# Kernel tuning notes

Measured on AMD Instinct MI355X. Metric: run time of the kernel, lower is better.

Reference implementation:

```python
"""Hybrid decoder trunk: DEPTH pre-norm residual layers. Each layer has one mixer sub-layer whose mixing width is split into two parallel head groups: an RG-LRU group (Griffin) and a native-sparse-attention group (NSA: compressed, selected top-k and sliding-window branches). A final RMSNorm follows the last layer.
Inputs: x (BATCH, SEQ, D_MODEL) float32 plus per-layer stacked weights. Output: (BATCH, SEQ, D_MODEL).
"""
import numpy as np
import jax, jax.numpy as jnp
from jax import lax

D_MODEL = 1024
BATCH = 4
SEQ = 4096
DEPTH = 4

D_MIX = D_MODEL
D_LRU = D_MIX // 2
H_LRU = 8
LRU_BLK = D_LRU // H_LRU
CONV_W = 4
LRU_C = 8.0
D_NSA = D_MIX - D_LRU
HEAD_DIM = 64
N_HEADS = D_NSA // HEAD_DIM
N_KV = 2
GROUP = N_HEADS // N_KV
KV_W = N_KV * HEAD_DIM
CMP_LEN = 32
CMP_STRIDE = 16
CMP_HID = 256
SLC_BLK = 64
SLC_TOPK = 16
WINDOW = 512
WIN_QBLK = 128
SLC_QBLK = 64
ROPE_THETA = 10000.0
EPS = 1e-6
NEG = -1e30
FORCE_BONUS = 1e4
SCALE = HEAD_DIM ** -0.5
D_IN = 2 * D_LRU + 2 * D_NSA + 6 * KV_W + 3 * N_HEADS


F32 = jnp.float32


def rmsnorm(x, g):
    xf = x.astype(F32)
    y = xf * lax.rsqrt(jnp.mean(xf * xf, axis=-1, keepdims=True) + EPS)
    return (y * g.astype(F32)).astype(x.dtype)


def rope_tables(seq):
    inv = 1.0 / (ROPE_THETA ** (jnp.arange(0, HEAD_DIM, 2, dtype=F32) / HEAD_DIM))
    ang = jnp.arange(seq, dtype=F32)[:, None] * inv[None, :]
    return jnp.cos(ang), jnp.sin(ang)


def apply_rope(t, cos, sin):
    x1, x2 = jnp.split(t.astype(F32), 2, axis=-1)
    c = cos[None, :, None, :]
    s = sin[None, :, None, :]
    return jnp.concatenate([x1 * c - x2 * s, x2 * c + x1 * s], axis=-1).astype(t.dtype)


def causal_depthwise_conv(u, w, b):
    out = lax.conv_general_dilated(u, w[:, None, :].astype(u.dtype), window_strides=(1,), padding=[(CONV_W - 1, 0)], dimension_numbers=('NWC', 'WIO', 'NWC'), feature_group_count=u.shape[-1])
    return out + b


def rg_lru(u, wa, ba, wi, bi, lam):
    B, S, _ = u.shape
    uf = u.astype(F32)
    uh = uf.reshape(B, S, H_LRU, LRU_BLK)
    r = jax.nn.sigmoid(jnp.einsum('bshi,hij->bshj', uh, wa.astype(F32)).reshape(B, S, D_LRU) + ba.astype(F32))
    i = jax.nn.sigmoid(jnp.einsum('bshi,hij->bshj', uh, wi.astype(F32)).reshape(B, S, D_LRU) + bi.astype(F32))
    log_a = -LRU_C * r * jax.nn.softplus(-lam.astype(F32))
    a = jnp.exp(log_a)
    drive = jnp.sqrt(-jnp.expm1(2.0 * log_a)) * (i * uf)

    def combine(lhs, rhs):
        a1, b1 = lhs
        a2, b2 = rhs
        return a1 * a2, a2 * b1 + b2

    _, h = lax.associative_scan(combine, (a, drive), axis=1)
    return h


def compress(kv, pos, w1, w2):
    B, S, Hk, dh = kv.shape
    n_sub = S // CMP_STRIDE
    ratio = CMP_LEN // CMP_STRIDE
    nc = n_sub - ratio + 1
    sub = kv.reshape(B, n_sub, CMP_STRIDE, Hk, dh)
    blocks = jnp.concatenate([sub[:, r:r + nc] for r in range(ratio)], axis=2)
    blocks = blocks + pos[None, None, :, None, :]
    flat = jnp.moveaxis(blocks, 3, 2).reshape(B, nc, Hk, CMP_LEN * dh)
    return jax.nn.silu(flat @ w1) @ w2


def cmp_attention(q, kc, vc):
    B, S, H, dh = q.shape
    nc = kc.shape[1]
    qg = q.reshape(B, S, N_KV, GROUP, dh)
    s = jnp.einsum('bskgd,bckd->bkgsc', qg, kc, preferred_element_type=F32) * SCALE
    t = jnp.arange(S)
    blk_end = jnp.arange(nc) * CMP_STRIDE + CMP_LEN - 1
    valid = blk_end[None, :] <= t[:, None]
    s = jnp.where(valid, s, NEG)
    p = jnp.where(valid, jax.nn.softmax(s, axis=-1), 0.0)
    o = jnp.einsum('bkgsc,bckd->bskgd', p, vc.astype(F32)).reshape(B, S, H, dh)
    return o, p


def selection_indices(p_cmp, seq):
    nc = p_cmp.shape[-1]
    n_slc = seq // SLC_BLK
    c0 = np.arange(nc)[:, None] * CMP_STRIDE
    j0 = np.arange(n_slc)[None, :] * SLC_BLK
    overlap = np.clip(np.minimum(c0 + CMP_LEN, j0 + SLC_BLK) - np.maximum(c0, j0), 0, None) / CMP_LEN
    m = jnp.asarray(overlap, dtype=F32)
    p_slc = jnp.einsum('bkgsc,cj->bksj', p_cmp, m)
    cur = (jnp.arange(seq) // SLC_BLK)[:, None]
    jj = jnp.arange(n_slc)[None, :]
    forced = (jj == 0) | (jj == cur) | (jj == cur - 1)
    score = jnp.where(forced, p_slc + FORCE_BONUS, p_slc)
    score = jnp.where(jj <= cur, score, NEG)
    k = min(SLC_TOPK, n_slc)
    top_s, idx = lax.top_k(score, k)
    return idx, top_s > NEG / 2


def slc_attention(q, k, v, idx, ok):
    B, S, H, dh = q.shape
    n_slc = S // SLC_BLK
    kk = idx.shape[-1]
    nq = S // SLC_QBLK
    kb = jnp.moveaxis(k.reshape(B, n_slc, SLC_BLK, N_KV, dh), 3, 1)
    vb = jnp.moveaxis(v.reshape(B, n_slc, SLC_BLK, N_KV, dh), 3, 1)
    qc = jnp.moveaxis(q.reshape(B, nq, SLC_QBLK, N_KV, GROUP, dh), 1, 0)
    ic = jnp.moveaxis(idx.reshape(B, N_KV, nq, SLC_QBLK, kk), 2, 0)
    okc = jnp.moveaxis(ok.reshape(B, N_KV, nq, SLC_QBLK, kk), 2, 0)
    tc = jnp.arange(S).reshape(nq, SLC_QBLK)
    gather = jax.vmap(jax.vmap(lambda blocks, ix: blocks[ix]))

    def one_block(args):
        qb, ib, okb, tb = args
        ks = gather(kb, ib)
        vs = gather(vb, ib)
        s = jnp.einsum('bqkgd,bkqnpd->bkgqnp', qb, ks, preferred_element_type=F32) * SCALE
        tok = ib[..., None] * SLC_BLK + jnp.arange(SLC_BLK)
        mask = okb[..., None] & (tok <= tb[None, None, :, None, None])
        s = jnp.where(mask[:, :, None], s, NEG)
        p = jax.nn.softmax(s.reshape(B, N_KV, GROUP, SLC_QBLK, kk * SLC_BLK), axis=-1).reshape(s.shape)
        return jnp.einsum('bkgqnp,bkqnpd->bqkgd', p, vs.astype(F32))

    out = lax.map(one_block, (qc, ic, okc, tc))
    return jnp.moveaxis(out, 0, 1).reshape(B, S, H, dh)


def win_attention(q, k, v):
    B, S, H, dh = q.shape
    nb = S // WIN_QBLK
    nback = WINDOW // WIN_QBLK
    pad = ((0, 0), (WINDOW, 0), (0, 0), (0, 0))
    kp = jnp.pad(k, pad).reshape(B, nb + nback, WIN_QBLK, N_KV, dh)
    vp = jnp.pad(v, pad).reshape(B, nb + nback, WIN_QBLK, N_KV, dh)
    kw = jnp.concatenate([kp[:, j:j + nb] for j in range(nback + 1)], axis=2)
    vw = jnp.concatenate([vp[:, j:j + nb] for j in range(nback + 1)], axis=2)
    qb = q.reshape(B, nb, WIN_QBLK, N_KV, GROUP, dh)
    s = jnp.einsum('bnqkgd,bnpkd->bnkgqp', qb, kw, preferred_element_type=F32) * SCALE
    n_idx = jnp.arange(nb)[:, None]
    tq = n_idx * WIN_QBLK + jnp.arange(WIN_QBLK)[None, :]
    tk = n_idx * WIN_QBLK - WINDOW + jnp.arange((nback + 1) * WIN_QBLK)[None, :]
    diff = tq[:, :, None] - tk[:, None, :]
    mask = (diff >= 0) & (diff < WINDOW) & (tk[:, None, :] >= 0)
    s = jnp.where(mask[None, :, None, None], s, NEG)
    p = jax.nn.softmax(s, axis=-1)
    return jnp.einsum('bnkgqp,bnpkd->bnqkgd', p, vw.astype(F32)).reshape(B, S, H, dh)


def hybrid_layer(x, g, w_in, conv_w, conv_b, wa, ba, wi, bi, lam, pos_k, pos_v, kw1, kw2, vw1, vw2, w_out, cos, sin):
    B, S, _ = x.shape
    h = rmsnorm(x, g)
    z = h @ w_in
    splits = [int(c) for c in np.cumsum([D_LRU, D_LRU, D_NSA, D_NSA, KV_W, KV_W, KV_W, KV_W, KV_W, KV_W])]
    u_lru, g_lru, q, g_nsa, kc, vc, ks, vs, kwn, vwn, gate_logits = jnp.split(z, splits, axis=-1)
    y_lru = rg_lru(causal_depthwise_conv(u_lru, conv_w, conv_b), wa, ba, wi, bi, lam)
    heads = lambda t: t.reshape(B, S, N_KV, HEAD_DIM)
    q = q.reshape(B, S, N_HEADS, HEAD_DIM)
    o_cmp, p_cmp = cmp_attention(q, compress(heads(kc), pos_k, kw1, kw2), compress(heads(vc), pos_v, vw1, vw2))
    idx, ok = selection_indices(p_cmp, S)
    q_rot = apply_rope(q, cos, sin)
    o_slc = slc_attention(q_rot, apply_rope(heads(ks), cos, sin), heads(vs), idx, ok)
    o_win = win_attention(q_rot, apply_rope(heads(kwn), cos, sin), heads(vwn))
    gates = jax.nn.sigmoid(gate_logits.astype(F32)).reshape(B, S, N_HEADS, 3)
    y_nsa = (gates[..., 0:1] * o_cmp + gates[..., 1:2] * o_slc + gates[..., 2:3] * o_win).reshape(B, S, D_NSA)
    y = jnp.concatenate([y_lru * jax.nn.silu(g_lru.astype(F32)), y_nsa * jax.nn.silu(g_nsa.astype(F32))], axis=-1).astype(x.dtype)
    return x + y @ w_out


def setup_inputs(seed: int = 0) -> dict:
    key = jax.random.key(seed)
    ks = jax.random.split(key, 20)
    nrm = lambda k, shape, scale: jax.random.normal(k, shape, dtype=F32) * scale
    u = jax.random.uniform(ks[7], (DEPTH, D_LRU), dtype=F32, minval=0.9, maxval=0.999)
    a0 = u ** (1.0 / LRU_C)
    return {
        'x': nrm(ks[0], (BATCH, SEQ, D_MODEL), 1.0),
        'norm_g': 1.0 + nrm(ks[1], (DEPTH, D_MODEL), 0.02),
        'w_in': nrm(ks[2], (DEPTH, D_MODEL, D_IN), D_MODEL ** -0.5),
        'conv_w': nrm(ks[3], (DEPTH, CONV_W, D_LRU), CONV_W ** -0.5),
        'conv_b': nrm(ks[4], (DEPTH, D_LRU), 0.02),
        'lru_wa': nrm(ks[5], (DEPTH, H_LRU, LRU_BLK, LRU_BLK), LRU_BLK ** -0.5),
        'lru_ba': nrm(ks[6], (DEPTH, D_LRU), 0.02),
        'lru_wi': nrm(ks[8], (DEPTH, H_LRU, LRU_BLK, LRU_BLK), LRU_BLK ** -0.5),
        'lru_bi': nrm(ks[9], (DEPTH, D_LRU), 0.02),
        'lru_lambda': jnp.log(a0) - jnp.log1p(-a0),
        'cmp_pos_k': nrm(ks[10], (DEPTH, CMP_LEN, HEAD_DIM), 0.1),
        'cmp_pos_v': nrm(ks[11], (DEPTH, CMP_LEN, HEAD_DIM), 0.1),
        'cmp_k_w1': nrm(ks[12], (DEPTH, CMP_LEN * HEAD_DIM, CMP_HID), (CMP_LEN * HEAD_DIM) ** -0.5),
        'cmp_k_w2': nrm(ks[13], (DEPTH, CMP_HID, HEAD_DIM), CMP_HID ** -0.5),
        'cmp_v_w1': nrm(ks[14], (DEPTH, CMP_LEN * HEAD_DIM, CMP_HID), (CMP_LEN * HEAD_DIM) ** -0.5),
        'cmp_v_w2': nrm(ks[15], (DEPTH, CMP_HID, HEAD_DIM), CMP_HID ** -0.5),
        'w_out': nrm(ks[16], (DEPTH, D_MIX, D_MODEL), D_MIX ** -0.5),
        'final_g': 1.0 + nrm(ks[17], (D_MODEL,), 0.02),
    }


def reference(x, norm_g, w_in, conv_w, conv_b, lru_wa, lru_ba, lru_wi, lru_bi, lru_lambda, cmp_pos_k, cmp_pos_v, cmp_k_w1, cmp_k_w2, cmp_v_w1, cmp_v_w2, w_out, final_g):
    cos, sin = rope_tables(x.shape[1])
    h = x
    for l in range(DEPTH):
        h = hybrid_layer(h, norm_g[l], w_in[l], conv_w[l], conv_b[l], lru_wa[l], lru_ba[l], lru_wi[l], lru_bi[l], lru_lambda[l], cmp_pos_k[l], cmp_pos_v[l], cmp_k_w1[l], cmp_k_w2[l], cmp_v_w1[l], cmp_v_w2[l], w_out[l], cos, sin)
    return rmsnorm(h, final_g)
```

## Files before the change

### kernel.hip

```cpp
#include <hip/hip_runtime.h>
#include <stdint.h>
#include <cstdio>

#ifndef NSA_MODE
#define NSA_MODE 1
#endif
#define NSA_PROBE (NSA_MODE == 2)
#ifndef REP_PH
#define REP_PH 0
#endif
#ifndef PHSEL
#define PHSEL 0xFF
#endif
#ifndef MK_N_LAUNCHES
#define MK_N_LAUNCHES 1
#endif

typedef unsigned short bf16_t;
typedef short bf16x8 __attribute__((ext_vector_type(8)));
typedef float f32x4 __attribute__((ext_vector_type(4)));
typedef unsigned u32x4 __attribute__((ext_vector_type(4)));
typedef unsigned u32x2 __attribute__((ext_vector_type(2)));
#define LAS __attribute__((address_space(3)))
#define GAS __attribute__((address_space(1)))
typedef GAS const float* gcf;
template <class Tp> __device__ __forceinline__ Tp* asg(Tp* p) { return (Tp*)(GAS Tp*)p; }

constexpr int NB = 4, S = 4096, T = NB * S, D = 1024, DEPTH = 4;
constexpr int DLRU = 512, HLRU = 8, DIN = 2840, NPAD = 3072, ZLD = 2848;
constexpr int ZU = 0, ZGL = 512, ZQ = 1024, ZGN = 1536, ZKC = 2048, ZVC = 2176, ZKS = 2304, ZVS = 2432, ZKW = 2560, ZVW = 2688, ZGATE = 2816;
constexpr int NC = 255, NCP = 256, CMPH = 256, CMPK = 2048;
constexpr float EPS = 1e-6f, NEGF = -1e30f, SCALE = 0.125f;
constexpr int NTHR = 512, NWAVE = 8;
constexpr int NPHASE = 2 + 4 * DEPTH;

constexpr size_t al256(size_t x) { return (x + 255) & ~(size_t)255; }
constexpr size_t WS_PANEL = 14400;
constexpr size_t WS_PROBE = 15360;
constexpr size_t WS_BAR   = 0;
constexpr size_t WS_WTIN  = 16384;
constexpr size_t WS_WTOUT = WS_WTIN  + al256((size_t)DEPTH * NPAD * D * 2);
constexpr size_t WS_W1T   = WS_WTOUT + al256((size_t)DEPTH * D * D * 2);
constexpr size_t WS_W2T   = WS_W1T   + al256((size_t)DEPTH * 2 * CMPH * CMPK * 2);
constexpr size_t WS_WAT   = WS_W2T   + al256((size_t)DEPTH * 2 * 64 * CMPH * 2);
constexpr size_t WS_BIAS1 = WS_WAT   + al256((size_t)DEPTH * 2 * HLRU * 64 * 64 * 2);
constexpr size_t WS_LRUC  = WS_BIAS1 + al256((size_t)DEPTH * 2 * CMPH * 4);
constexpr size_t WS_ROPEC = WS_LRUC  + al256((size_t)DEPTH * DLRU * 4);
constexpr size_t WS_ROPES = WS_ROPEC + al256((size_t)S * 32 * 4);
constexpr size_t WS_XB    = WS_ROPES + al256((size_t)S * 32 * 4);
constexpr size_t WS_SSQ   = WS_XB    + al256((size_t)T * D * 2);
constexpr size_t WS_Z     = WS_SSQ   + al256((size_t)T * 16 * 4);
constexpr size_t WS_KR    = WS_Z     + al256((size_t)T * ZLD * 2);
constexpr size_t WS_KCMP  = WS_KR    + al256((size_t)T * 256 * 2);
constexpr size_t WS_VCMP  = WS_KCMP  + al256((size_t)NB * 2 * NCP * 64 * 2);
constexpr size_t WS_DBUF  = WS_VCMP  + al256((size_t)NB * 2 * NCP * 64 * 2);
constexpr size_t WS_AGG   = WS_DBUF  + al256((size_t)T * DLRU * 4);
constexpr size_t WS_YBUF  = WS_AGG   + al256((size_t)NB * 128 * DLRU * 2 * 4);
constexpr size_t WS_END   = WS_YBUF  + al256((size_t)T * D * 2);
static_assert(WS_END <= (size_t)256 * 1024 * 1024, "workspace map exceeds 256 MiB");
#ifndef WT_MASK
#define WT_MASK 255
#endif
typedef unsigned wt_u32x4 __attribute__((ext_vector_type(4)));
__device__ __forceinline__ void st16wt(const unsigned char* ws, const void* ptr, wt_u32x4 v) {
    const __amdgpu_buffer_rsrc_t r = __builtin_amdgcn_make_buffer_rsrc((void*)ws, (short)0, (int)WS_END, 0x00020000);
    __builtin_amdgcn_raw_buffer_store_b128(v, r, (unsigned)((const unsigned char*)ptr - ws), 0,   16);
}
__device__ __forceinline__ void st16wt_out(const float* out, const void* ptr, wt_u32x4 v) {
    const __amdgpu_buffer_rsrc_t r = __builtin_amdgcn_make_buffer_rsrc((void*)out, (short)0, (int)((size_t)T * D * 4), 0x00020000);
    __builtin_amdgcn_raw_buffer_store_b128(v, r, (unsigned)((const unsigned char*)ptr - (const unsigned char*)out), 0,   16);
}

constexpr int LDS_BYTES = 156 * 1024;
constexpr int LDS_CTL = 0;
constexpr int LDS_INP = 16;
constexpr int LDS_WORK = 256;

struct Params {
    const float *x, *norm_g, *w_in, *conv_w, *conv_b, *lru_wa, *lru_ba, *lru_wi, *lru_bi, *lru_lambda, *pos_k, *pos_v, *k_w1, *k_w2, *v_w1, *v_w2, *w_out, *final_g;
    float* out; unsigned char* ws;
    int ph_lo, ph_hi;
};

__device__ __forceinline__ bf16_t f2bf(float f) { unsigned u = __float_as_uint(f); u += 0x7fffu + ((u >> 16) & 1u); return (bf16_t)(u >> 16); }
__device__ __forceinline__ float bf2f(bf16_t h) { return __uint_as_float(((unsigned)h) << 16); }
__device__ __forceinline__ unsigned pack2(float lo, float hi) { return (unsigned)f2bf(lo) | ((unsigned)f2bf(hi) << 16); }
__device__ __forceinline__ unsigned cvtpk_(float lo, float hi) { unsigned r; asm("v_cvt_pk_bf16_f32 %0, %1, %2" : "=v"(r) : "v"(lo), "v"(hi)); return r; }
__device__ __forceinline__ float bflo(unsigned w) { return __uint_as_float(w << 16); }
__device__ __forceinline__ float bfhi(unsigned w) { return __uint_as_float(w & 0xffff0000u); }
__device__ __forceinline__ float sigmoidf_(float x) { return 1.0f / (1.0f + __expf(-x)); }
__device__ __forceinline__ float siluf_(float x) { return x / (1.0f + __expf(-x)); }
__device__ __forceinline__ float wave_max(float v) {
#pragma unroll
    for (int o = 32; o > 0; o >>= 1) v = fmaxf(v, __shfl_xor(v, o));
    return v; }
__device__ __forceinline__ float wave_sum(float v) {
#pragma unroll
    for (int o = 32; o > 0; o >>= 1) v += __shfl_xor(v, o);
    return v; }

#define XB_TMO      128
#define XB_XCNT(j)  (256  + 64 * (j))
#define XB_XSUB(j)  (1280 + 64 * (j))
#define XB_XGEN(j)  (2304 + 64 * (j))
#define XB_TOP      3328
#define XB_TOPGEN   3392
#define XCD_BAR_WORDS 3456
#define XB_SPIN_CAP (1u << 22)
__device__ __forceinline__ unsigned xb_ld(unsigned* p)              { return __hip_atomic_load(p, __ATOMIC_RELAXED, __HIP_MEMORY_SCOPE_AGENT); }
__device__ __forceinline__ unsigned xb_add(unsigned* p, unsigned v) { return __hip_atomic_fetch_add(p, v, __ATOMIC_RELAXED, __HIP_MEMORY_SCOPE_AGENT); }
__device__ __forceinline__ unsigned xb_xcc_id() { return (unsigned)__builtin_amdgcn_s_getreg((3 << 11) | 20) & 0xFu; }
#define XB_SPIN(cond, bar) do { unsigned _sp = 0; while (cond) { __builtin_amdgcn_s_sleep(1); \
    if ((++_sp & 255u) == 0u) { if (xb_ld(&(bar)[XB_TMO])) break; if (_sp > XB_SPIN_CAP) { atomicAdd(&(bar)[XB_TMO], 1u); break; } } } } while (0)
struct XcdBarrier { unsigned* bar; unsigned x; volatile LAS unsigned* st; };
__device__ __forceinline__ XcdBarrier xcd_barrier_post(unsigned* bar, volatile LAS unsigned* st) {
    XcdBarrier b; b.bar = bar; b.x = xb_xcc_id(); b.st = st;
    if (threadIdx.x == 0) (void)xb_add(&bar[XB_XCNT(b.x)], 1u);
    return b;
}
__device__ __forceinline__ void xcd_barrier_complete(unsigned* bar, unsigned x, unsigned& nloc, unsigned& nx) {
    const unsigned G = gridDim.x * gridDim.y * gridDim.z;
    unsigned sum, cnt, mine, sp = 0u;
    for (;;) {
        sum = 0u; cnt = 0u; mine = 0u;
#pragma unroll
        for (unsigned j = 0; j < 16; ++j) { const unsigned c = xb_ld(&bar[XB_XCNT(j)]); sum += c; cnt += (c > 0u) ? 1u : 0u; mine = (j == x) ? c : mine; }
        if (sum == G) break;
        __builtin_amdgcn_s_sleep(1);
        if ((++sp & 255u) == 0u) { if (xb_ld(&bar[XB_TMO])) break; if (sp > XB_SPIN_CAP) { atomicAdd(&bar[XB_TMO], 1u); break; } }
    }
    nloc = mine > 0u ? mine : 1u; nx = cnt > 0u ? cnt : 1u;
}
__device__ __forceinline__ void xcd_barrier(const XcdBarrier& b) {
    asm volatile("s_waitcnt vmcnt(0)" ::: "memory");
    __syncthreads();
    if (threadIdx.x == 0) {
        unsigned* bar = b.bar;
        __builtin_amdgcn_s_waitcnt(0);
        unsigned nloc = b.st[0], nx = b.st[1];
        if (nloc == 0u) { xcd_barrier_complete(bar, b.x, nloc, nx); b.st[0] = nloc; b.st[1] = nx; }
        const unsigned old = xb_add(&bar[XB_XSUB(b.x)], 1u);
        const unsigned gen = old / nloc;
        if (old + 1u == (gen + 1u) * nloc) {
            __builtin_amdgcn_fence(__ATOMIC_RELEASE, "agent");
            asm volatile("s_waitcnt vmcnt(0)" ::: "memory");
            const unsigned og = xb_add(&bar[XB_TOP], 1u);
            const unsigned tg = og / nx;
            if (og + 1u == (tg + 1u) * nx) xb_add(&bar[XB_TOPGEN], 1u);
            else XB_SPIN(xb_ld(&bar[XB_TOPGEN]) == tg, bar);
            __builtin_amdgcn_fence(__ATOMIC_ACQUIRE, "agent");
            xb_add(&bar[XB_XGEN(b.x)], 1u);
            asm volatile("s_waitcnt vmcnt(0)" ::: "memory");
        } else {
            XB_SPIN(xb_ld(&bar[XB_XGEN(b.x)]) == gen, bar);
            __builtin_amdgcn_fence(__ATOMIC_ACQUIRE, "agent");
            asm volatile("s_waitcnt vmcnt(0)" ::: "memory");
        }
    }
    __syncthreads();
}

struct Frame {
    Params p;
    LAS unsigned char* lds;
    int tid, lane, wave, bid;
    __device__ __forceinline__ gcf in(int i) const { const unsigned long long v = *(const LAS unsigned long long*)(lds + LDS_INP + 8 * i);
        const unsigned lo = __builtin_amdgcn_readfirstlane((unsigned)v), hi = __builtin_amdgcn_readfirstlane((unsigned)(v >> 32)); return (gcf)(((unsigned long long)hi << 32) | lo); }
    __device__ __forceinline__ bf16_t* wt_in()  const { return (bf16_t*)(p.ws + WS_WTIN); }
    __device__ __forceinline__ bf16_t* wt_out() const { return (bf16_t*)(p.ws + WS_WTOUT); }
    __device__ __forceinline__ bf16_t* w1t()    const { return (bf16_t*)(p.ws + WS_W1T); }
    __device__ __forceinline__ bf16_t* w2t()    const { return (bf16_t*)(p.ws + WS_W2T); }
    __device__ __forceinline__ bf16_t* wat()    const { return (bf16_t*)(p.ws + WS_WAT); }
    __device__ __forceinline__ float*  bias1()  const { return (float*)(p.ws + WS_BIAS1); }
    __device__ __forceinline__ float*  lruc()   const { return (float*)(p.ws + WS_LRUC); }
    __device__ __forceinline__ float*  ropec()  const { return (float*)(p.ws + WS_ROPEC); }
    __device__ __forceinline__ float*  ropes()  const { return (float*)(p.ws + WS_ROPES); }
    __device__ __forceinline__ bf16_t* xb()     const { return (bf16_t*)(p.ws + WS_XB); }
    __device__ __forceinline__ unsigned* lrus()  const { return (unsigned*)(p.ws + WS_DBUF); }
    __device__ __forceinline__ float*  abuf()   const { return (float*)(p.ws + WS_XB); }
    __device__ __forceinline__ float*  ssq()    const { return (float*)(p.ws + WS_SSQ); }
    __device__ __forceinline__ bf16_t* z()      const { return (bf16_t*)(p.ws + WS_Z); }
    __device__ __forceinline__ bf16_t* kr()     const { return (bf16_t*)(p.ws + WS_KR); }
    __device__ __forceinline__ bf16_t* kcmp()   const { return (bf16_t*)(p.ws + WS_KCMP); }
    __device__ __forceinline__ bf16_t* vcmp()   const { return (bf16_t*)(p.ws + WS_VCMP); }
    __device__ __forceinline__ float*  dbuf()   const { return (float*)(p.ws + WS_DBUF); }
    __device__ __forceinline__ float*  agg()    const { return (float*)(p.ws + WS_AGG); }
    __device__ __forceinline__ bf16_t* ybuf()   const { return (bf16_t*)(p.ws + WS_YBUF); }
};

template <int BM, int BN, int WM, int WN, int PF, class APtr>
__device__ __forceinline__ void gemm_mainloop(const APtr& aptr, const bf16_t* __restrict__ Bt, int ldb, int K, int n0, LAS unsigned char* smem,
                                              f32x4 (&acc)[BM / WM / 16][BN / WN / 16], int tid) {
    constexpr int MT = BM / WM / 16, NT = BN / WN / 16;
    constexpr int ACH = BM * 8 / NTHR, BCH = BN * 8 / NTHR;
    static_assert(ACH >= 1 && BCH >= 1, "tile too small for 512 threads");
    constexpr int ABYTES = BM * 128, BBYTES = BN * 128;
    const int lane = tid & 63, wave = tid >> 6, wm = wave / WN, wn = wave % WN;
    const int fr = lane & 15, fq = lane >> 4;
#pragma unroll
    for (int i = 0; i < MT; ++i)
#pragma unroll
        for (int j = 0; j < NT; ++j) acc[i][j] = (f32x4){0.f, 0.f, 0.f, 0.f};
    u32x4 ra[PF][ACH], rb[PF][BCH];
    const int nk = K / 64;
#define GM_LOAD(slot, kt_) do { const int k1_ = (kt_) * 64; \
        _Pragma("unroll") for (int i = 0; i < ACH; ++i) { const int idx = tid + NTHR * i, r = idx >> 3, c = idx & 7; ra[slot][i] = *(const u32x4*)(aptr(r, k1_) + c * 8); } \
        _Pragma("unroll") for (int i = 0; i < BCH; ++i) { const int idx = tid + NTHR * i, r = idx >> 3, c = idx & 7; rb[slot][i] = *(const u32x4*)(Bt + (size_t)(n0 + r) * ldb + k1_ + c * 8); } } while (0)
#define GM_WRITE(slot, buf_) do { LAS unsigned char* An = smem + (buf_) * ABYTES; LAS unsigned char* Bn = smem + 2 * ABYTES + (buf_) * BBYTES; \
        _Pragma("unroll") for (int i = 0; i < ACH; ++i) { const int idx = tid + NTHR * i, r = idx >> 3, c = idx & 7; *(LAS u32x4*)(An + r * 128 + ((c ^ (r & 7)) << 4)) = ra[slot][i]; } \
        _Pragma("unroll") for (int i = 0; i < BCH; ++i) { const int idx = tid + NTHR * i, r = idx >> 3, c = idx & 7; *(LAS u32x4*)(Bn + r * 128 + ((c ^ (r & 7)) << 4)) = rb[slot][i]; } } while (0)
#pragma unroll
    for (int s = 0; s < PF; ++s) if (s < nk) GM_LOAD(s, s);
    GM_WRITE(0, 0);
    __syncthreads();
    for (int kt0 = 0; kt0 < nk; kt0 += PF) {
#pragma unroll
        for (int u = 0; u < PF; ++u) {
            const int kt = kt0 + u;
            if (kt < nk) {
                const int cur = kt & 1;
                if (kt + PF < nk) GM_LOAD(u, kt + PF);
                const LAS unsigned char* As = smem + cur * ABYTES;
                const LAS unsigned char* Bs = smem + 2 * ABYTES + cur * BBYTES;
#pragma unroll
                for (int kk = 0; kk < 2; ++kk) {
                    bf16x8 af[MT], bfr[NT];
#pragma unroll
                    for (int i = 0; i < MT; ++i) { const int r = wm * MT * 16 + i * 16 + fr, c = kk * 4 + fq; af[i] = *(const LAS bf16x8*)(As + r * 128 + ((c ^ (r & 7)) << 4)); }
#pragma unroll
                    for (int j = 0; j < NT; ++j) { const int r = wn * NT * 16 + j * 16 + fr, c = kk * 4 + fq; bfr[j] = *(const LAS bf16x8*)(Bs + r * 128 + ((c ^ (r & 7)) << 4)); }
#pragma unroll
                    for (int i = 0; i < MT; ++i)
#pragma unroll
                        for (int j = 0; j < NT; ++j) acc[i][j] = __builtin_amdgcn_mfma_f32_16x16x32_bf16(bfr[j], af[i], acc[i][j], 0, 0, 0);
                }
                if (kt + 1 < nk) GM_WRITE((u + 1) % PF, cur ^ 1);
                __syncthreads();
            }
        }
    }
#undef GM_LOAD
#undef GM_WRITE
}

struct APlain { const bf16_t* A; int lda; int m0; __device__ __forceinline__ const bf16_t* operator()(int r, int k0) const { return A + (size_t)(m0 + r) * lda + k0; } };

namespace pg8 {
#define PG8_LAS __attribute__((address_space(3)))
typedef unsigned short bf16_t;
typedef short bf16x8 __attribute__((ext_vector_type(8)));
typedef float f32x4 __attribute__((ext_vector_type(4)));
typedef unsigned u32x4 __attribute__((ext_vector_type(4)));
constexpr int BM = 256, BK = 64, HALF = 128, HTB = HALF * BK * 2  , STAGE_BYTES = 8 * HTB, NXCD = 8, WGM = 8;

__host__ __device__ __forceinline__ int lds_byte(int r, int c) { const int st = (r >> 4) * 2 + (c >> 5), rr = r & 15, cc = c & 31, ob = rr * 64 + cc * 2; return st * 1024 + (ob ^ (((ob >> 9) & 1) << 5)); }
__host__ __device__ __forceinline__ void stage_rc(int b, int& R, int& C) { const int st = b / 1024, sb = b % 1024, swz = sb ^ (((sb >> 9) & 1) << 5); R = (st >> 1) * 16 + swz / 64; C = (st & 1) * 32 + (swz % 64) / 2; }
__host__ __device__ __forceinline__ int perm32(int rho) { const int n = rho >> 4, i = rho & 15; return 8 * (i >> 2) + 4 * n + (i & 3); }

struct Unit { int pm, pn; };
struct Gemm { const bf16_t* A; const bf16_t* Bt; int M, N, K; };

struct StaticOrder {
    int nM, nN, nwg, G, c;
    __host__ __device__ void init(int M, int N, int G_, int c_) { nM = M / BM; nN = N / BM; nwg = nM * nN; G = G_; c = c_; }
    __host__ __device__ bool next(int i, Unit& u) const {
        const long L = (long)i * G + c; if (L >= nwg) return false;
        int wgid = (int)L; { const int q = nwg / NXCD, r = nwg % NXCD, xcd = wgid % NXCD, off = wgid / NXCD; wgid = (xcd < r ? xcd * (q + 1) : r * (q + 1) + (xcd - r) * q) + off; }
        const int nig = WGM * nN, gid = wgid / nig, fm = gid * WGM, gsz = (nM - fm) < WGM ? (nM - fm) : WGM;
        u.pm = fm + ((wgid % nig) % gsz); u.pn = (wgid % nig) / gsz; return true;
    }
    __device__ __forceinline__ void a_ready(const Unit&) const {}
    __device__ __forceinline__ void done(const Unit&) const {}
};

__device__ __forceinline__ unsigned cvt_pk_bf16(float lo, float hi) { unsigned r; asm volatile("v_cvt_pk_bf16_f32 %0, %1, %2" : "=v"(r) : "v"(lo), "v"(hi)); return r; }
struct EpiInProj {
    static constexpr bool PERM = true, AFTER_DRAIN = false;
    bf16_t* Z; const float* ssq; int ldz, ncol; const unsigned char* ws;
    __device__ __forceinline__ void operator()(const f32x4 (&acc)[2][2][4][2], const Unit& u, int wr, int wc, int fr, int fq) const {
        const int row0 = u.pm * BM + wr * 64 + fr, col0 = u.pn * BM + wc * 32 + 8 * fq;
#pragma unroll
        for (int ai = 0; ai < 2; ++ai)
#pragma unroll
            for (int m = 0; m < 4; ++m) {
                const int row = row0 + ai * HALF + m * 16;
                const f32x4* sp = (const f32x4*)(ssq + (size_t)row * 16);
                const f32x4 s4 = (sp[0] + sp[1]) + (sp[2] + sp[3]);
                const float rs = __builtin_amdgcn_rsqf(((s4[0] + s4[1]) + (s4[2] + s4[3])) * (1.0f / 1024.0f) + 1e-6f);
                bf16_t* rowp = Z + (size_t)row * ldz;
#pragma unroll
                for (int bj = 0; bj < 2; ++bj) {
                    const int col = col0 + bj * HALF;
                    if (col < ncol) { const f32x4 v0 = acc[ai][bj][m][0] * rs, v1 = acc[ai][bj][m][1] * rs;
                        u32x4 w; w.x = cvt_pk_bf16(v0[0], v0[1]); w.y = cvt_pk_bf16(v0[2], v0[3]); w.z = cvt_pk_bf16(v1[0], v1[1]); w.w = cvt_pk_bf16(v1[2], v1[3]);
                        if constexpr ((WT_MASK & 1) != 0) st16wt(ws, rowp + col, w); else *(u32x4*)(rowp + col) = w; }
                }
            }
    }
};
template <bool FIRST> struct EpiOutProj {
    static constexpr bool PERM = true, AFTER_DRAIN = false;
    GAS const float* xin; bf16_t* xb; float* ssq; const unsigned char* ws;
    __device__ __forceinline__ void operator()(const f32x4 (&acc)[2][2][4][2], const Unit& u, int wr, int wc, int fr, int fq) const {
        const int row0 = u.pm * BM + wr * 64 + fr, col0 = u.pn * BM + wc * 32 + 8 * fq;
#pragma unroll
        for (int ai = 0; ai < 2; ++ai)
#pragma unroll
            for (int m = 0; m < 4; ++m) {
                const int row = row0 + ai * HALF + m * 16;
                float ss = 0.f;
#pragma unroll
                for (int bj = 0; bj < 2; ++bj) {
                    const size_t o = (size_t)row * 1024 + col0 + bj * HALF;
                    f32x4 v0, v1;
                    if constexpr (FIRST) { v0 = __builtin_nontemporal_load((GAS const f32x4*)(xin + o)) + acc[ai][bj][m][0]; v1 = __builtin_nontemporal_load((GAS const f32x4*)(xin + o + 4)) + acc[ai][bj][m][1]; }
                    else { const u32x4 xw = *(const u32x4*)(xb + o);
                        v0 = (f32x4){__uint_as_float(xw.x << 16), __uint_as_float(xw.x & 0xffff0000u), __uint_as_float(xw.y << 16), __uint_as_float(xw.y & 0xffff0000u)} + acc[ai][bj][m][0];
                        v1 = (f32x4){__uint_as_float(xw.z << 16), __uint_as_float(xw.z & 0xffff0000u), __uint_as_float(xw.w << 16), __uint_as_float(xw.w & 0xffff0000u)} + acc[ai][bj][m][1]; }
                    u32x4 w; w.x = cvt_pk_bf16(v0[0], v0[1]); w.y = cvt_pk_bf16(v0[2], v0[3]); w.z = cvt_pk_bf16(v1[0], v1[1]); w.w = cvt_pk_bf16(v1[2], v1[3]);
                    if constexpr ((WT_MASK & 2) != 0) st16wt(ws, xb + o, w); else *(u32x4*)(xb + o) = w;
                    ss += ((v0[0] * v0[0] + v0[1] * v0[1]) + (v0[2] * v0[2] + v0[3] * v0[3])) + ((v1[0] * v1[0] + v1[1] * v1[1]) + (v1[2] * v1[2] + v1[3] * v1[3]));
                }
                ss += __shfl_xor(ss, 16); ss += __shfl_xor(ss, 32);
                if (fq == 0) ssq[(size_t)row * 16 + u.pn * 4 + wc] = ss;
            }
    }
};

struct EpiOutFinal {
    static constexpr bool PERM = true, AFTER_DRAIN = true;
    const bf16_t* xb; float* out; GAS const float* gain; unsigned* slot; unsigned* cnt; unsigned* tmo;
    __device__ __forceinline__ void operator()(const f32x4 (&)[2][2][4][2], const Unit&, int, int, int, int) const {}
    __device__ __forceinline__ void fused(f32x4 (&acc)[2][2][4][2], const Unit& u, int wr, int wc, int fr, int fq, PG8_LAS unsigned char* lds, int wid, int lane) const {
        PG8_LAS float* P = (PG8_LAS float*)lds;
        PG8_LAS float* Sr = (PG8_LAS float*)(lds + 4096);
        const int row0 = u.pm * BM + wr * 64 + fr, col0 = u.pn * BM + wc * 32 + 8 * fq;
#pragma unroll
        for (int ai = 0; ai < 2; ++ai)
#pragma unroll
            for (int m = 0; m < 4; ++m) {
                const int row = row0 + ai * HALF + m * 16;
                float ss = 0.f;
#pragma unroll
                for (int bj = 0; bj < 2; ++bj) {
                    const u32x4 xw = *(const u32x4*)(xb + (size_t)row * 1024 + col0 + bj * HALF);
                    const f32x4 v0 = (f32x4){__uint_as_float(xw.x << 16), __uint_as_float(xw.x & 0xffff0000u), __uint_as_float(xw.y << 16), __uint_as_float(xw.y & 0xffff0000u)} + acc[ai][bj][m][0];
                    const f32x4 v1 = (f32x4){__uint_as_float(xw.z << 16), __uint_as_float(xw.z & 0xffff0000u), __uint_as_float(xw.w << 16), __uint_as_float(xw.w & 0xffff0000u)} + acc[ai][bj][m][1];
                    acc[ai][bj][m][0] = v0; acc[ai][bj][m][1] = v1;
                    ss += ((v0[0] * v0[0] + v0[1] * v0[1]) + (v0[2] * v0[2] + v0[3] * v0[3])) + ((v1[0] * v1[0] + v1[1] * v1[1]) + (v1[2] * v1[2] + v1[3] * v1[3]));
                }
                ss += __shfl_xor(ss, 16); ss += __shfl_xor(ss, 32);
                if (fq == 0) P[(ai * HALF + wr * 64 + m * 16 + fr) * 4 + wc] = ss;
            }
        asm volatile("s_waitcnt lgkmcnt(0)" ::: "memory"); __builtin_amdgcn_s_barrier(); asm volatile("" ::: "memory");
        const int rowl = wid * 32 + (lane & 31);
        if (lane < 32) { const f32x4 p4 = *(const PG8_LAS f32x4*)(P + rowl * 4);
            __hip_atomic_store(slot + (size_t)(u.pm * BM + rowl) * 4 + u.pn, __float_as_uint((p4[0] + p4[1]) + (p4[2] + p4[3])), __ATOMIC_RELAXED, __HIP_MEMORY_SCOPE_AGENT); }
        asm volatile("s_waitcnt vmcnt(0)" ::: "memory");
        if (lane == 0) __hip_atomic_fetch_add(cnt + 2 * u.pm, 1u, __ATOMIC_RELAXED, __HIP_MEMORY_SCOPE_AGENT);
        if (wid == 0) {
            unsigned sp = 0u;
            for (;;) {
                if ((unsigned)__builtin_amdgcn_readfirstlane(__hip_atomic_load(cnt + 2 * u.pm, __ATOMIC_RELAXED, __HIP_MEMORY_SCOPE_AGENT)) >= 32u) break;
                __builtin_amdgcn_s_sleep(2);
                if ((++sp & 255u) == 0u) { if (__hip_atomic_load(tmo, __ATOMIC_RELAXED, __HIP_MEMORY_SCOPE_AGENT)) break; if (sp > (1u << 22)) { if (lane == 0) __hip_atomic_fetch_add(tmo, 1u, __ATOMIC_RELAXED, __HIP_MEMORY_SCOPE_AGENT); break; } }
            }
            __builtin_amdgcn_fence(__ATOMIC_ACQUIRE, "agent");
        }
        asm volatile("s_waitcnt vmcnt(0) lgkmcnt(0)" ::: "memory"); __builtin_amdgcn_s_barrier(); asm volatile("" ::: "memory");
        if (lane < 32) { const unsigned* sl = slot + (size_t)(u.pm * BM + rowl) * 4; float t = 0.f;
#pragma unroll
            for (int k = 0; k < 4; ++k) t += __uint_as_float(__hip_atomic_load(sl + k, __ATOMIC_RELAXED, __HIP_MEMORY_SCOPE_AGENT));
            Sr[rowl] = 1.0f / sqrtf(t * (1.0f / 1024.0f) + 1e-6f); }
        asm volatile("s_waitcnt lgkmcnt(0)" ::: "memory"); __builtin_amdgcn_s_barrier(); asm volatile("" ::: "memory");
        f32x4 g[2][2];
#pragma unroll
        for (int bj = 0; bj < 2; ++bj)
#pragma unroll
            for (int n = 0; n < 2; ++n) g[bj][n] = *(GAS const f32x4*)(gain + col0 + bj * HALF + 4 * n);
#pragma unroll
        for (int ai = 0; ai < 2; ++ai)
#pragma unroll
            for (int m = 0; m < 4; ++m) {
                const int row = row0 + ai * HALF + m * 16;
                const float rs = Sr[ai * HALF + wr * 64 + m * 16 + fr];
#pragma unroll
                for (int bj = 0; bj < 2; ++bj)
#pragma unroll
                    for (int n = 0; n < 2; ++n) *(f32x4*)(out + (size_t)row * 1024 + col0 + bj * HALF + 4 * n) = acc[ai][bj][m][n] * rs * g[bj][n];
            }
    }
};

template <class Epi, class Sched, bool ALIGN_EPI = false, bool SP2 = false>
__device__ __forceinline__ void gemm_phase(PG8_LAS unsigned char* lds, const Gemm g, const Sched& S, const Epi& E, const int tid_in) {
    const int tid = tid_in, wid = __builtin_amdgcn_readfirstlane(tid >> 6), lane = tid & 63, wr = wid >> 2, wc = wid & 3, fr = lane & 15, fq = lane >> 4;
    const int K = g.K, nt = K / BK;
    unsigned voffA[2], voffB[2];
#pragma unroll
    for (int i = 0; i < 2; ++i) { int R, C; stage_rc(tid * 16 + i * 8192, R, C); const int Rb = Epi::PERM ? ((R & ~31) + perm32(R & 31)) : R;
        voffA[i] = (unsigned)(R * K + C) * 2u; voffB[i] = (unsigned)(Rb * K + C) * 2u; }
    const size_t kstep = (size_t)(BK * 2);
    const size_t hstep = (size_t)HALF * K * 2;
    const size_t tstep = 2 * hstep;
    const unsigned ldsw = (unsigned)wid * 1024u;
    const int aoff = lds_byte(wr * 64 + fr, fq * 8), boff = lds_byte(wc * 32 + fr, fq * 8);
#define PG8_SA(b, h) (((b) * 2 + (h)) * HTB)
#define PG8_SB(b, h) ((4 + (b) * 2 + (h)) * HTB)
#define PG8_STAGE(bufoff, gbase, voff) do { _Pragma("unroll") for (int _i = 0; _i < 2; ++_i) \
        __builtin_amdgcn_global_load_lds((const unsigned*)((const char*)(gbase) + (voff)[_i]), (PG8_LAS unsigned*)(lds + (bufoff) + ldsw + _i * 8192), 16, 0, 0); } while (0)
#define PG8_LDA(dst, b, h) do { _Pragma("unroll") for (int m = 0; m < 4; ++m) _Pragma("unroll") for (int k = 0; k < 2; ++k) dst[m][k] = *(const PG8_LAS bf16x8*)(lds + PG8_SA(b, h) + aoff + m * 2048 + k * 1024); } while (0)
#define PG8_LDB(dst, b, h) do { _Pragma("unroll") for (int n = 0; n < 2; ++n) _Pragma("unroll") for (int k = 0; k < 2; ++k) dst[n][k] = *(const PG8_LAS bf16x8*)(lds + PG8_SB(b, h) + boff + n * 2048 + k * 1024); } while (0)
#define PG8_MMA(ai, bj, At, Bt) do { __builtin_amdgcn_s_setprio(1); _Pragma("unroll") for (int m = 0; m < 4; ++m) _Pragma("unroll") for (int n = 0; n < 2; ++n) _Pragma("unroll") for (int k = 0; k < 2; ++k) \
        acc[ai][bj][m][n] = __builtin_amdgcn_mfma_f32_16x16x32_bf16(Bt[n][k], At[m][k], acc[ai][bj][m][n], 0, 0, 0); __builtin_amdgcn_s_setprio(0); } while (0)
#define PG8_WAIT_V(n) asm volatile("s_waitcnt vmcnt(" #n ")" ::: "memory")
#define PG8_WAIT_L(n) asm volatile("s_waitcnt lgkmcnt(" #n ")" ::: "memory")
#define PG8_BAR __builtin_amdgcn_s_barrier()
#define PG8_SCHED __builtin_amdgcn_sched_barrier(0)
    Unit cur, nxt; int ui = 0;
    if (!S.next(0, cur)) return;
    f32x4 acc[2][2][4][2];
#pragma unroll
    for (int a = 0; a < 2; ++a)
#pragma unroll
        for (int b = 0; b < 2; ++b)
#pragma unroll
            for (int m = 0; m < 4; ++m)
#pragma unroll
                for (int n = 0; n < 2; ++n) acc[a][b][m][n] = (f32x4){0.f, 0.f, 0.f, 0.f};
    bf16x8 At[4][2], B0[2][2], B1[2][2];
    const char* cA = (const char*)g.A + (size_t)cur.pm * tstep; const char* cB = (const char*)g.Bt + (size_t)cur.pn * tstep;
    S.a_ready(cur);
    if constexpr (SP2) {
        PG8_STAGE(PG8_SB(0, 0), cB, voffB); PG8_STAGE(PG8_SB(0, 1), cB + hstep, voffB); PG8_STAGE(PG8_SA(0, 0), cA, voffA); PG8_STAGE(PG8_SA(0, 1), cA + hstep, voffA);
        if (wr == 1) PG8_BAR;
        PG8_WAIT_V(2); PG8_BAR;
        PG8_STAGE(PG8_SB(1, 0), cB + kstep, voffB); PG8_STAGE(PG8_SA(1, 0), cA + kstep, voffA); PG8_STAGE(PG8_SB(1, 1), cB + hstep + kstep, voffB);
        PG8_WAIT_V(6); PG8_BAR;
    } else {
        PG8_STAGE(PG8_SB(0, 0), cB, voffB); PG8_STAGE(PG8_SA(0, 0), cA, voffA); PG8_STAGE(PG8_SB(0, 1), cB + hstep, voffB); PG8_STAGE(PG8_SA(0, 1), cA + hstep, voffA);
        if (wr == 1) PG8_BAR;
        PG8_WAIT_V(4); PG8_BAR;
        PG8_STAGE(PG8_SB(1, 0), cB + kstep, voffB); PG8_STAGE(PG8_SA(1, 0), cA + kstep, voffA); PG8_STAGE(PG8_SB(1, 1), cB + hstep + kstep, voffB);
        PG8_WAIT_V(6); PG8_BAR;
    }
    for (;;) {
        const bool has_next = S.next(ui + 1, nxt);
        const char* nA = has_next ? (const char*)g.A + (size_t)nxt.pm * tstep : cA; const char* nB = has_next ? (const char*)g.Bt + (size_t)nxt.pn * tstep : cB;
        for (int t = 0; t < nt; t += 2) {
            const bool last = (t == nt - 2);
            const char* a1 = cA + (size_t)(t + 1) * kstep;
            const char* a2 = last ? nA : cA + (size_t)(t + 2) * kstep; const char* b2 = last ? nB : cB + (size_t)(t + 2) * kstep;
            const char* a3 = a2 + kstep; const char* b3 = b2 + kstep;
            if (last && has_next) S.a_ready(nxt);
            if constexpr (SP2) {
            PG8_LDB(B0, 0, 0); PG8_LDB(B1, 0, 1); PG8_SCHED; PG8_LDA(At, 0, 0); PG8_STAGE(PG8_SA(1, 1), a1 + hstep, voffA);
            PG8_WAIT_V(8); PG8_WAIT_L(0); PG8_BAR; PG8_MMA(0, 0, At, B0); PG8_MMA(0, 1, At, B1); PG8_BAR; PG8_SCHED;
            PG8_LDA(At, 0, 1); PG8_STAGE(PG8_SB(0, 0), b2, voffB); PG8_STAGE(PG8_SB(0, 1), b2 + hstep, voffB); PG8_STAGE(PG8_SA(0, 0), a2, voffA);
            PG8_WAIT_V(8); PG8_WAIT_L(0); PG8_BAR; PG8_MMA(1, 0, At, B0); PG8_MMA(1, 1, At, B1); PG8_BAR; PG8_SCHED;
            PG8_LDB(B0, 1, 0); PG8_LDB(B1, 1, 1); PG8_SCHED; PG8_LDA(At, 1, 0); PG8_STAGE(PG8_SA(0, 1), a2 + hstep, voffA);
            PG8_WAIT_V(8); PG8_WAIT_L(0); PG8_BAR; PG8_MMA(0, 0, At, B0); PG8_MMA(0, 1, At, B1); PG8_BAR; PG8_SCHED;
            PG8_LDA(At, 1, 1); PG8_STAGE(PG8_SB(1, 0), b3, voffB); PG8_STAGE(PG8_SB(1, 1), b3 + hstep, voffB); PG8_STAGE(PG8_SA(1, 0), a3, voffA);
            PG8_WAIT_V(8); PG8_WAIT_L(0); PG8_BAR; PG8_MMA(1, 0, At, B0); PG8_MMA(1, 1, At, B1); PG8_BAR; PG8_SCHED;
            } else {
            PG8_LDB(B0, 0, 0); PG8_SCHED; PG8_LDA(At, 0, 0); PG8_STAGE(PG8_SA(1, 1), a1 + hstep, voffA);
            PG8_WAIT_L(8); PG8_BAR; PG8_WAIT_L(0); PG8_MMA(0, 0, At, B0); PG8_BAR; PG8_SCHED;
            PG8_LDB(B1, 0, 1); PG8_STAGE(PG8_SB(0, 0), b2, voffB);
            PG8_BAR; PG8_WAIT_L(0); PG8_MMA(0, 1, At, B1); PG8_BAR;
            PG8_LDA(At, 0, 1); PG8_STAGE(PG8_SA(0, 0), a2, voffA);
            PG8_BAR; PG8_WAIT_L(0); PG8_MMA(1, 0, At, B0); PG8_BAR; PG8_SCHED;
            PG8_STAGE(PG8_SB(0, 1), b2 + hstep, voffB);
            PG8_WAIT_V(6); PG8_BAR; PG8_MMA(1, 1, At, B1); PG8_BAR;
            PG8_LDB(B0, 1, 0); PG8_SCHED; PG8_LDA(At, 1, 0); PG8_STAGE(PG8_SA(0, 1), a2 + hstep, voffA);
            PG8_WAIT_L(8); PG8_BAR; PG8_WAIT_L(0); PG8_MMA(0, 0, At, B0); PG8_BAR; PG8_SCHED;
            PG8_LDB(B1, 1, 1); PG8_STAGE(PG8_SB(1, 0), b3, voffB);
            PG8_BAR; PG8_WAIT_L(0); PG8_MMA(0, 1, At, B1); PG8_BAR;
            PG8_LDA(At, 1, 1); PG8_STAGE(PG8_SA(1, 0), a3, voffA);
            PG8_BAR; PG8_WAIT_L(0); PG8_MMA(1, 0, At, B0); PG8_BAR; PG8_SCHED;
            PG8_STAGE(PG8_SB(1, 1), b3 + hstep, voffB);
            PG8_WAIT_V(6); PG8_BAR; PG8_MMA(1, 1, At, B1); PG8_BAR;
            }
        }
        if constexpr (ALIGN_EPI) { if (wr == 0) PG8_BAR; }
        if constexpr (!Epi::AFTER_DRAIN) { E(acc, cur, wr, wc, fr, fq); S.done(cur); }
        if (!has_next) break;
#pragma unroll
        for (int a = 0; a < 2; ++a)
#pragma unroll
            for (int b = 0; b < 2; ++b)
#pragma unroll
                for (int m = 0; m < 4; ++m)
#pragma unroll
                    for (int n = 0; n < 2; ++n) acc[a][b][m][n] = (f32x4){0.f, 0.f, 0.f, 0.f};
        cur = nxt; cA = nA; cB = nB; ++ui;
        if constexpr (ALIGN_EPI) { if (wr == 1) PG8_BAR; }
    }
    PG8_WAIT_V(0);
    if constexpr (!ALIGN_EPI) { if (wr == 0) PG8_BAR; }
    PG8_BAR;
    if constexpr (Epi::AFTER_DRAIN) { E.fused(acc, cur, wr, wc, fr, fq, lds, wid, lane); S.done(cur); }
#undef PG8_SA
#undef PG8_SB
#undef PG8_STAGE
#undef PG8_LDA
#undef PG8_LDB
#undef PG8_MMA
#undef PG8_WAIT_V
#undef PG8_WAIT_L
#undef PG8_BAR
#undef PG8_SCHED
}
}

__device__ __forceinline__ void tr_tile(const Frame& F, gcf src, int R, int C, int ld_src, bf16_t* __restrict__ dst, int ld_dst, int Cpad, gcf rowscale, int r0, int c0) {
    LAS float* tile = (LAS float*)(F.lds + LDS_WORK);
#pragma unroll
    for (int i = 0; i < 2; ++i) {
        const int idx = F.tid + NTHR * i, rl = idx >> 4, c4 = (idx & 15) * 4;
        const int r = r0 + rl, c = c0 + c4;
        f32x4 v = (f32x4){0.f, 0.f, 0.f, 0.f};
        if (c < C) { v = __builtin_nontemporal_load((GAS const f32x4*)(src + (size_t)r * ld_src + c)); if (rowscale) v = v * rowscale[r]; }
        tile[rl * 65 + c4] = v[0]; tile[rl * 65 + c4 + 1] = v[1]; tile[rl * 65 + c4 + 2] = v[2]; tile[rl * 65 + c4 + 3] = v[3];
    }
    __syncthreads();
    {
        const int cl = F.tid >> 3, rg = (F.tid & 7) * 8;
        const int c = c0 + cl;
        if (c < Cpad) {
            u32x4 w;
            w.x = pack2(tile[(rg + 0) * 65 + cl], tile[(rg + 1) * 65 + cl]); w.y = pack2(tile[(rg + 2) * 65 + cl], tile[(rg + 3) * 65 + cl]);
            w.z = pack2(tile[(rg + 4) * 65 + cl], tile[(rg + 5) * 65 + cl]); w.w = pack2(tile[(rg + 6) * 65 + cl], tile[(rg + 7) * 65 + cl]);
            if constexpr ((WT_MASK & 4) != 0) st16wt(F.p.ws, dst + (size_t)c * ld_dst + r0 + rg, w); else *(u32x4*)(dst + (size_t)c * ld_dst + r0 + rg) = w;
        }
    }
    __syncthreads();
}

__device__ __forceinline__ void prep_layer(const Frame& F, int l) {
    const int G = gridDim.x, bid = F.bid;
    constexpr int T_IN = 16 * 48, T_OUT = 16 * 16, T_W1 = 32 * 4, T_W2 = 4, T_G = 8;
    constexpr int PER_L = T_IN + T_OUT + 2 * T_W1 + 2 * T_W2 + 2 * T_G;
    for (int it = bid; it < PER_L; it += G) {
        int j = it;
        if (j < T_IN) { tr_tile(F, F.in(2) + (size_t)l * D * DIN, D, DIN, DIN, F.wt_in() + (size_t)l * NPAD * D, D, NPAD, F.in(1) + l * D, (j % 16) * 64, (j / 16) * 64); continue; }
        j -= T_IN;
        if (j < T_OUT) { tr_tile(F, F.in(16) + (size_t)l * D * D, D, D, D, F.wt_out() + (size_t)l * D * D, D, D, nullptr, (j % 16) * 64, (j / 16) * 64); continue; }
        j -= T_OUT;
        if (j < 2 * T_W1) { const int kv = j / T_W1, jj = j % T_W1; gcf src = (kv ? F.in(14) : F.in(12)) + (size_t)l * CMPK * CMPH;
            tr_tile(F, src, CMPK, CMPH, CMPH, F.w1t() + (size_t)(l * 2 + kv) * CMPH * CMPK, CMPK, CMPH, nullptr, (jj % 32) * 64, (jj / 32) * 64); continue; }
        j -= 2 * T_W1;
        if (j < 2 * T_W2) { const int kv = j / T_W2, jj = j % T_W2; gcf src = (kv ? F.in(15) : F.in(13)) + (size_t)l * CMPH * 64;
            tr_tile(F, src, CMPH, 64, 64, F.w2t() + (size_t)(l * 2 + kv) * 64 * CMPH, CMPH, 64, nullptr, jj * 64, 0); continue; }
        j -= 2 * T_W2;
        { const int gsel = j / T_G, h = j % T_G; gcf src = (gsel ? F.in(7) : F.in(5)) + ((size_t)l * HLRU + h) * 64 * 64;
            tr_tile(F, src, 64, 64, 64, F.wat() + ((size_t)(l * 2 + gsel) * HLRU + h) * 64 * 64, 64, 64, nullptr, 0, 0); }
    }
    {
        LAS float* red = (LAS float*)(F.lds + LDS_WORK);
        for (int it = G - 1 - bid; it < 2 * 8; it += G) {
            const int kv = (it >> 3) & 1, jb = it & 7;
            gcf w1 = (kv ? F.in(14) : F.in(12)) + (size_t)l * CMPK * CMPH;
            gcf pos = (kv ? F.in(11) : F.in(10)) + (size_t)l * CMPK;
            const int j = jb * 32 + (F.tid & 31), ks = F.tid >> 5;
            float s = 0.f;
#pragma unroll 1
            for (int k0 = ks * 128; k0 < ks * 128 + 128; k0 += 16) {
                float wv[16], pv[16];
#pragma unroll
                for (int i = 0; i < 16; ++i) { wv[i] = w1[(size_t)(k0 + i) * CMPH + j]; pv[i] = pos[k0 + i]; }
#pragma unroll
                for (int i = 0; i < 16; ++i) s += pv[i] * wv[i];
            }
            red[ks * 32 + (F.tid & 31)] = s;
            __syncthreads();
            if (F.tid < 32) { float t = 0.f;
#pragma unroll
                for (int q = 0; q < 16; ++q) t += red[q * 32 + F.tid];
                F.bias1()[(l * 2 + kv) * CMPH + j] = t; }
            __syncthreads();
        }
    }
    for (int i = bid * NTHR + F.tid; i < DLRU; i += G * NTHR) {
        const float lm = F.in(9)[l * DLRU + i];
        const float sp = (lm > 20.f) ? expf(-lm) : log1pf(expf(-lm));
        F.lruc()[l * DLRU + i] = -8.0f * sp * 1.4426950408889634f;
    }
}

__device__ __forceinline__ void p0_prologue(const Frame& F) {
    const int G = gridDim.x, bid = F.bid;
    prep_layer(F, 0);
    for (int i = bid * NTHR + F.tid; i < S * 32; i += G * NTHR) {
        const int t = i >> 5, f = i & 31;
        const float inv = 1.0f / powf(10000.0f, (float)(2 * f) / 64.0f);
        const float ang = (float)t * inv;
        F.ropec()[i] = cosf(ang); F.ropes()[i] = sinf(ang);
    }
    for (int row = bid * NWAVE + F.wave; row < T; row += G * NWAVE) {
        gcf xr = F.in(0) + (size_t)row * D;
        float ss = 0.f;
#pragma unroll
        for (int i = 0; i < 2; ++i) {
            const f32x4 v = __builtin_nontemporal_load((GAS const f32x4*)(xr + (i * 64 + F.lane) * 8)), v2 = __builtin_nontemporal_load((GAS const f32x4*)(xr + (i * 64 + F.lane) * 8 + 4));
            ss += (v[0] * v[0] + v[1] * v[1] + v[2] * v[2] + v[3] * v[3]) + (v2[0] * v2[0] + v2[1] * v2[1] + v2[2] * v2[2] + v2[3] * v2[3]);
            u32x4 w; w.x = pack2(v[0], v[1]); w.y = pack2(v[2], v[3]); w.z = pack2(v2[0], v2[1]); w.w = pack2(v2[2], v2[3]);
            if constexpr ((WT_MASK & 64) != 0) st16wt(F.p.ws, F.xb() + (size_t)row * D + (i * 64 + F.lane) * 8, w); else *(u32x4*)(F.xb() + (size_t)row * D + (i * 64 + F.lane) * 8) = w;
        }
        ss = wave_sum(ss);
        if (F.lane < 16) F.ssq()[(size_t)row * 16 + F.lane] = (F.lane == 0) ? ss : 0.f;
    }
}

__device__ __forceinline__ void p1_inproj(const Frame& F, int l) {
    pg8::Gemm g{F.xb(), F.wt_in() + (size_t)l * NPAD * D, T, NPAD, D};
    pg8::StaticOrder So; So.init(T, NPAD, (int)gridDim.x, F.bid);
    pg8::EpiInProj E{F.z(), F.ssq(), ZLD, DIN, F.p.ws};
    pg8::gemm_phase<pg8::EpiInProj, pg8::StaticOrder, true, true>(F.lds + LDS_WORK, g, So, E, F.tid);
}

struct ACmp { const bf16_t* z; int zoff; int m0; __device__ __forceinline__ const bf16_t* operator()(int r, int k0) const {
    int m = m0 + r; if (m > NB * NC * 2 - 1) m = NB * NC * 2 - 1;
    const int h = m & 1, bc = m >> 1, b = bc / NC, c = bc % NC;
    return z + (size_t)(b * S + 16 * c + (k0 >> 6)) * ZLD + zoff + h * 64; } };

__device__ __forceinline__ void p2_compress_item(const Frame& F, int l, int item) {
    constexpr int BM = 64, BN = 256;
    const int kv = item & 1, mt0 = item >> 1;
    LAS unsigned char* smem = F.lds + LDS_WORK;
    LAS bf16_t* hid = (LAS bf16_t*)(smem + 2 * BM * 128 + 2 * BN * 128);
    constexpr int HLD = 264;
    f32x4 acc[4][2];
    ACmp ap{F.z(), kv ? ZVC : ZKC, mt0 * BM};
    gemm_mainloop<BM, BN, 1, 8, 3>(ap, F.w1t() + (size_t)(l * 2 + kv) * CMPH * CMPK, CMPK, CMPK, 0, smem, acc, F.tid);
    const int fr = F.lane & 15, fq = F.lane >> 4;
    const float* b1 = F.bias1() + (l * 2 + kv) * CMPH;
#pragma unroll
    for (int i = 0; i < 4; ++i)
#pragma unroll
        for (int j = 0; j < 2; ++j) {
            const int col = F.wave * 32 + j * 16 + 4 * fq, row = i * 16 + fr;
            const f32x4 bb = *(const f32x4*)(b1 + col);
            u32x2 w; w.x = pack2(siluf_(acc[i][j][0] + bb[0]), siluf_(acc[i][j][1] + bb[1])); w.y = pack2(siluf_(acc[i][j][2] + bb[2]), siluf_(acc[i][j][3] + bb[3]));
            *(LAS u32x2*)(hid + row * HLD + col) = w;
        }
    __syncthreads();
    const bf16_t* w2 = F.w2t() + (size_t)(l * 2 + kv) * 64 * CMPH;
    const int mt = F.wave >> 1;
    f32x4 o[2] = {(f32x4){0.f, 0.f, 0.f, 0.f}, (f32x4){0.f, 0.f, 0.f, 0.f}};
#pragma unroll
    for (int kk = 0; kk < 8; ++kk) {
        const bf16x8 a = *(const LAS bf16x8*)(hid + (mt * 16 + fr) * HLD + kk * 32 + fq * 8);
#pragma unroll
        for (int j = 0; j < 2; ++j) {
            const int n = ((F.wave & 1) * 2 + j) * 16 + fr;
            const bf16x8 b = *(const bf16x8*)(w2 + (size_t)n * CMPH + kk * 32 + fq * 8);
            o[j] = __builtin_amdgcn_mfma_f32_16x16x32_bf16(b, a, o[j], 0, 0, 0);
        }
    }
    const int m = mt0 * BM + mt * 16 + fr;
    if (m < NB * NC * 2) {
        const int h = m & 1, bc = m >> 1, b = bc / NC, c = bc % NC;
        bf16_t* dst = (kv ? F.vcmp() : F.kcmp()) + ((size_t)(b * 2 + h) * NCP + c) * 64;
#pragma unroll
        for (int j = 0; j < 2; ++j) { const int col = ((F.wave & 1) * 2 + j) * 16 + 4 * fq; u32x2 w; w.x = pack2(o[j][0], o[j][1]); w.y = pack2(o[j][2], o[j][3]); *(u32x2*)(dst + col) = w; }
    }
    __syncthreads();
}

__device__ __forceinline__ void p2_lru_item(const Frame& F, int l, int item) {
    const Params& p = F.p;
    const int b = item >> 7, ch = item & 127, t0 = ch * 32;
    const size_t tok0 = (size_t)b * S + t0;
    constexpr int ULD = 520;
    LAS bf16_t* U = (LAS bf16_t*)(F.lds + LDS_WORK);
    LAS bf16_t* UC = U + 35 * ULD + 8;
    constexpr int CLD = 72;
    float kw0[4], kw1[4], kw2[4], kw3[4], kbb[4], kbra[4], kbri[4], kc1[4];
    {
        gcf cw_ = F.in(3) + (size_t)l * 4 * DLRU; gcf cb_ = F.in(4) + (size_t)l * DLRU; gcf ba_ = F.in(6) + (size_t)l * DLRU; gcf bi2_ = F.in(8) + (size_t)l * DLRU; const float* lc_ = F.lruc() + (size_t)l * DLRU;
#pragma unroll
        for (int j = 0; j < 4; ++j) { const int chn = 64 * F.wave + 16 * j + (F.lane & 15);
            kw0[j] = cw_[chn]; kw1[j] = cw_[DLRU + chn]; kw2[j] = cw_[2 * DLRU + chn]; kw3[j] = cw_[3 * DLRU + chn]; kbb[j] = cb_[chn];
            kbra[j] = ba_[chn] * -1.4426950408889634f; kbri[j] = bi2_[chn] * -1.4426950408889634f; kc1[j] = lc_[chn]; }
    }
    for (int idx = F.tid; idx < 35 * 64; idx += NTHR) {
        const int r = idx >> 6, c = idx & 63; const int t = t0 - 3 + r;
        u32x4 v = (u32x4){0u, 0u, 0u, 0u};
        if (t >= 0) v = *(const u32x4*)(F.z() + ((size_t)b * S + t) * ZLD + ZU + c * 8);
        *(LAS u32x4*)(U + r * ULD + c * 8) = v;
    }
    __syncthreads();
    const int h = F.wave, fr = F.lane & 15, fq = F.lane >> 4;
    LAS bf16_t* uc = UC + F.wave * 32 * CLD;
#pragma unroll
    for (int nt = 0; nt < 4; ++nt) {
        const int chn = 64 * h + 16 * nt + fr;
        const float w0 = kw0[nt], w1 = kw1[nt], w2 = kw2[nt], w3 = kw3[nt], bb = kbb[nt];
#pragma unroll
        for (int mt = 0; mt < 2; ++mt) {
            float u[7];
#pragma unroll
            for (int q = 0; q < 7; ++q) u[q] = bf2f(U[(16 * mt + 4 * fq + q) * ULD + chn]);
#pragma unroll
            for (int r = 0; r < 4; ++r) uc[(16 * mt + 4 * fq + r) * CLD + 16 * nt + fr] = f2bf(w0 * u[r] + w1 * u[r + 1] + w2 * u[r + 2] + w3 * u[r + 3] + bb);
        }
    }
    __builtin_amdgcn_s_waitcnt(0xC07F);
    __builtin_amdgcn_wave_barrier();
    const bf16_t* wr_ = F.wat() + ((size_t)(l * 2 + 0) * HLRU + h) * 4096;
    const bf16_t* wi_ = F.wat() + ((size_t)(l * 2 + 1) * HLRU + h) * 4096;
    unsigned* lrs = F.lrus();
    LAS unsigned* ost = (LAS unsigned*)(UC + 8 * 32 * CLD) + F.wave * (32 * 68);
    bf16x8 brn[2], bin[2];
#pragma unroll
    for (int kk = 0; kk < 2; ++kk) { brn[kk] = *(const bf16x8*)(wr_ + fr * 64 + kk * 32 + fq * 8); bin[kk] = *(const bf16x8*)(wi_ + fr * 64 + kk * 32 + fq * 8); }
#pragma unroll
    for (int j = 0; j < 4; ++j) {
        const int chn = 64 * h + 16 * j + fr;
        bf16x8 br[2], bi[2];
#pragma unroll
        for (int kk = 0; kk < 2; ++kk) { br[kk] = brn[kk]; bi[kk] = bin[kk]; }
        { const int jn = j < 3 ? j + 1 : 3;
#pragma unroll
          for (int kk = 0; kk < 2; ++kk) { brn[kk] = *(const bf16x8*)(wr_ + (16 * jn + fr) * 64 + kk * 32 + fq * 8); bin[kk] = *(const bf16x8*)(wi_ + (16 * jn + fr) * 64 + kk * 32 + fq * 8); } }
        const float w0 = kw0[j], w1 = kw1[j], w2 = kw2[j], w3 = kw3[j], bb = kbb[j];
        const float bra = kbra[j], bri = kbri[j], c1 = kc1[j];
        float Arun = 1.f, Hrun = 0.f;
        LAS unsigned* ap_ = ost + (4 * fq) * 68 + 16 * j + fr;
#pragma unroll
        for (int mt = 0; mt < 2; ++mt) {
            f32x4 ar = (f32x4){0.f, 0.f, 0.f, 0.f}, ai = (f32x4){0.f, 0.f, 0.f, 0.f};
#pragma unroll
            for (int kk = 0; kk < 2; ++kk) {
                const bf16x8 af = *(const LAS bf16x8*)(uc + (16 * mt + fr) * CLD + kk * 32 + fq * 8);
                ar = __builtin_amdgcn_mfma_f32_16x16x32_bf16(af, br[kk], ar, 0, 0, 0); ai = __builtin_amdgcn_mfma_f32_16x16x32_bf16(af, bi[kk], ai, 0, 0, 0);
            }
            float u[7];
#pragma unroll
            for (int q = 0; q < 7; ++q) u[q] = bf2f(U[(16 * mt + 4 * fq + q) * ULD + chn]);
            float apf[4], hpf[4];
            float a4 = 1.f, h4 = 0.f;
#pragma unroll
            for (int r = 0; r < 4; ++r) {
                const float ucv = w0 * u[r] + w1 * u[r + 1] + w2 * u[r + 2] + w3 * u[r + 3] + bb;
                const float rg = __builtin_amdgcn_rcpf(1.0f + __builtin_amdgcn_exp2f(__builtin_fmaf(ar[r], -1.4426950408889634f, bra)));
                const float ig = __builtin_amdgcn_rcpf(1.0f + __builtin_amdgcn_exp2f(__builtin_fmaf(ai[r], -1.4426950408889634f, bri)));
                const float e2 = c1 * rg;
                const float av = __builtin_amdgcn_exp2f(e2);
                const float x = e2 * 1.3862943611198906f;
                float pl = __builtin_fmaf(x, 1.0f / 6.0f, 1.0f); pl = __builtin_fmaf(x * (1.0f / 5.0f), pl, 1.0f);
                pl = __builtin_fmaf(x * 0.25f, pl, 1.0f); pl = __builtin_fmaf(x * (1.0f / 3.0f), pl, 1.0f); pl = __builtin_fmaf(x * 0.5f, pl, 1.0f);
                const float dr = sqrtf(-x * pl) * (ig * ucv);
                h4 = av * h4 + dr; a4 *= av;
                apf[r] = a4; hpf[r] = h4;
            }
            float Ea, Eh, Ta, Th;
            { const float pa = __shfl_xor(a4, 16), ph = __shfl_xor(h4, 16);
              const float pairA = a4 * pa, pairH = (fq & 1) ? (a4 * ph + h4) : (pa * h4 + ph);
              const float qa = __shfl_xor(pairA, 32), qh = __shfl_xor(pairH, 32);
              Ta = pairA * qa; Th = (fq & 2) ? (pairA * qh + pairH) : (qa * pairH + qh);
              const float e1a = (fq & 1) ? pa : 1.f, e1h = (fq & 1) ? ph : 0.f;
              const float e2a = (fq & 2) ? qa : 1.f, e2h = (fq & 2) ? qh : 0.f;
              Ea = e2a * e1a; Eh = e1a * e2h + e1h; }
            const float Ca = Arun * Ea, Ch = Ea * Hrun + Eh;
#pragma unroll
            for (int r = 0; r < 4; ++r) ap_[(16 * mt + r) * 68] = cvtpk_(Ca * apf[r], apf[r] * Ch + hpf[r]);
            Hrun = Ta * Hrun + Th; Arun *= Ta;
        }
        if (fq == 0) { float* ag = F.agg() + ((size_t)(b * 128 + ch) * DLRU + chn) * 2; *(float2*)ag = make_float2(Arun, Hrun); }
    }
    __builtin_amdgcn_s_waitcnt(0xC07F);
    __builtin_amdgcn_wave_barrier();
#pragma unroll
    for (int i = 0; i < 8; ++i) {
        const int id = i * 64 + F.lane, tk = id >> 4, c4 = (id & 15) * 4;
        if constexpr ((WT_MASK & 32) != 0) st16wt(F.p.ws, lrs + (tok0 + tk) * DLRU + 64 * h + c4, *(const LAS u32x4*)(ost + tk * 68 + c4)); else *(u32x4*)(lrs + (tok0 + tk) * DLRU + 64 * h + c4) = *(const LAS u32x4*)(ost + tk * 68 + c4);
    }
    __syncthreads();
}

__device__ __forceinline__ void p2_ropek_item(const Frame& F, int item) {
    for (int e = F.tid; e < 256 * 16; e += NTHR) {
        const int fg = e & 3, hh = (e >> 2) & 3, tl = e >> 4;
        const int tok = item * 256 + tl, t = tok & (S - 1);
        const bf16_t* zr = F.z() + (size_t)tok * ZLD + ((hh < 2 ? ZKS : ZKW) + (hh & 1) * 64) + fg * 8;
        const u32x4 a = *(const u32x4*)zr, bq = *(const u32x4*)(zr + 32);
        const float* cp = F.ropec() + t * 32 + fg * 8; const float* sp = F.ropes() + t * 32 + fg * 8;
        const f32x4 c0 = *(const f32x4*)cp, c1 = *(const f32x4*)(cp + 4), s0 = *(const f32x4*)sp, s1 = *(const f32x4*)(sp + 4);
        const float x1[8] = {bflo(a.x), bfhi(a.x), bflo(a.y), bfhi(a.y), bflo(a.z), bfhi(a.z), bflo(a.w), bfhi(a.w)};
        const float x2[8] = {bflo(bq.x), bfhi(bq.x), bflo(bq.y), bfhi(bq.y), bflo(bq.z), bfhi(bq.z), bflo(bq.w), bfhi(bq.w)};
        float o1[8], o2[8];
#pragma unroll
        for (int j = 0; j < 8; ++j) { const float c = j < 4 ? c0[j & 3] : c1[j & 3], s = j < 4 ? s0[j & 3] : s1[j & 3]; o1[j] = x1[j] * c - x2[j] * s; o2[j] = x2[j] * c + x1[j] * s; }
        bf16_t* d = F.kr() + (size_t)tok * 256 + hh * 64 + fg * 8;
        u32x4 w1, w2; w1.x = pack2(o1[0], o1[1]); w1.y = pack2(o1[2], o1[3]); w1.z = pack2(o1[4], o1[5]); w1.w = pack2(o1[6], o1[7]);
        w2.x = pack2(o2[0], o2[1]); w2.y = pack2(o2[2], o2[3]); w2.z = pack2(o2[4], o2[5]); w2.w = pack2(o2[6], o2[7]);
        if constexpr ((WT_MASK & 8) != 0) { st16wt(F.p.ws, d, w1); st16wt(F.p.ws, d + 32, w2); } else { *(u32x4*)d = w1; *(u32x4*)(d + 32) = w2; }
    }
}

__device__ __forceinline__ void dot4(const bf16_t* krow, const LAS float* qs, float& d0, float& d1, float& d2, float& d3) {
    d0 = 0.f; d1 = 0.f; d2 = 0.f; d3 = 0.f;
#pragma unroll
    for (int c = 0; c < 8; ++c) {
        const u32x4 kw = *(const u32x4*)(krow + c * 8);
        const float kf[8] = {bflo(kw.x), bfhi(kw.x), bflo(kw.y), bfhi(kw.y), bflo(kw.z), bfhi(kw.z), bflo(kw.w), bfhi(kw.w)};
#pragma unroll
        for (int e4 = 0; e4 < 2; ++e4) {
            const f32x4 q0 = *(const LAS f32x4*)(qs + c * 8 + e4 * 4), q1 = *(const LAS f32x4*)(qs + 64 + c * 8 + e4 * 4), q2 = *(const LAS f32x4*)(qs + 128 + c * 8 + e4 * 4), q3 = *(const LAS f32x4*)(qs + 192 + c * 8 + e4 * 4);
#pragma unroll
            for (int e = 0; e < 4; ++e) { const float kk = kf[e4 * 4 + e]; d0 += q0[e] * kk; d1 += q1[e] * kk; d2 += q2[e] * kk; d3 += q3[e] * kk; }
        }
    }
}

struct OS { float m[4], l[4], o[4]; };
__device__ __forceinline__ void os_init(OS& s) {
#pragma unroll
    for (int g = 0; g < 4; ++g) { s.m[g] = NEGF; s.l[g] = 0.f; s.o[g] = 0.f; } }
__device__ __forceinline__ void os_segment(OS& s, int st, const LAS float* qs_, LAS float* pb, const bf16_t* kbase, const bf16_t* vbase, int t, int lane) {
    const LAS float* qs = qs_; asm volatile("" : "+v"(qs));
    const int key = st + lane;
    const bool valid = key >= 0 && key <= t;
    float d[4] = {0.f, 0.f, 0.f, 0.f};
    if (valid) dot4(kbase + (size_t)key * 256, qs, d[0], d[1], d[2], d[3]);
    float pv[4];
#pragma unroll
    for (int g = 0; g < 4; ++g) {
        const float sc = valid ? d[g] * SCALE : NEGF;
        const float mn = fmaxf(s.m[g], wave_max(sc));
        const float alpha = __expf(s.m[g] - mn);
        pv[g] = valid ? __expf(sc - mn) : 0.f;
        s.l[g] = s.l[g] * alpha + wave_sum(pv[g]); s.o[g] *= alpha; s.m[g] = mn;
    }
    *(LAS f32x4*)(pb + lane * 4) = (f32x4){pv[0], pv[1], pv[2], pv[3]};
    __builtin_amdgcn_s_waitcnt(0xC07F);
    __builtin_amdgcn_wave_barrier();
    const int k0 = st < 0 ? -st : 0;
    const int k1 = (t - st + 1) < 64 ? (t - st + 1) : 64;
    for (int kx = k0; kx < k1; ++kx) {
        const f32x4 pq = *(const LAS f32x4*)(pb + kx * 4);
        const float vv = bf2f(vbase[(size_t)(st + kx) * ZLD + lane]);
        s.o[0] += pq[0] * vv; s.o[1] += pq[1] * vv; s.o[2] += pq[2] * vv; s.o[3] += pq[3] * vv;
    }
    __builtin_amdgcn_wave_barrier();
}

__device__ __forceinline__ void p3_nsa_task(const Frame& F, int l, int tok, int kvh, LAS float* wl  ) {
    const int lane = F.lane;
    const int b = tok >> 12, t = tok & (S - 1);
    LAS float* qs = wl; LAS float* qr = wl + 256; LAS float* pc = wl + 512; LAS float* pb = wl + 1536;
    const bf16_t* zr = F.z() + (size_t)tok * ZLD;
    if (lane < 32) {
        const bf16_t* qp = zr + ZQ + kvh * 256;
        const float c = F.ropec()[t * 32 + lane], s = F.ropes()[t * 32 + lane];
#pragma unroll
        for (int g = 0; g < 4; ++g) {
            const float x1 = bf2f(qp[g * 64 + lane]), x2 = bf2f(qp[g * 64 + lane + 32]);
            qs[g * 64 + lane] = x1; qs[g * 64 + lane + 32] = x2;
            qr[g * 64 + lane] = x1 * c - x2 * s; qr[g * 64 + lane + 32] = x2 * c + x1 * s;
        }
    }
    __builtin_amdgcn_s_waitcnt(0xC07F);
    __builtin_amdgcn_wave_barrier();
    const int nv = (t >= 31) ? (((t - 31) >> 4) + 1) : 0;
    const bf16_t* kc = F.kcmp() + (size_t)(b * 2 + kvh) * NCP * 64;
    const bf16_t* vc = F.vcmp() + (size_t)(b * 2 + kvh) * NCP * 64;
    float ocmp[4] = {0.f, 0.f, 0.f, 0.f};
#pragma unroll 1
    for (int ps = 0; ps < 4; ++ps) {
        const LAS float* qq = qs; asm volatile("" : "+v"(qq));
        const int c = lane + 64 * ps; const bool valid = c < nv;
        float d0 = 0.f, d1 = 0.f, d2 = 0.f, d3 = 0.f;
        if (valid) dot4(kc + (size_t)c * 64, qq, d0, d1, d2, d3);
        pc[c] = valid ? d0 * SCALE : NEGF; pc[256 + c] = valid ? d1 * SCALE : NEGF; pc[512 + c] = valid ? d2 * SCALE : NEGF; pc[768 + c] = valid ? d3 * SCALE : NEGF;
    }
    __builtin_amdgcn_s_waitcnt(0xC07F);
    __builtin_amdgcn_wave_barrier();
#pragma unroll
    for (int g = 0; g < 4; ++g) {
        float sc[4];
#pragma unroll
        for (int ps = 0; ps < 4; ++ps) sc[ps] = pc[g * 256 + lane + 64 * ps];
        const float mm = wave_max(fmaxf(fmaxf(sc[0], sc[1]), fmaxf(sc[2], sc[3])));
        float e[4], su = 0.f;
#pragma unroll
        for (int ps = 0; ps < 4; ++ps) { e[ps] = (sc[ps] > -1e29f) ? __expf(sc[ps] - mm) : 0.f; su += e[ps]; }
        su = wave_sum(su);
        const float inv = (nv > 0) ? 1.0f / su : 0.f;
#pragma unroll
        for (int ps = 0; ps < 4; ++ps) pc[g * 256 + lane + 64 * ps] = e[ps] * inv;
    }
    __builtin_amdgcn_s_waitcnt(0xC07F);
    __builtin_amdgcn_wave_barrier();
    for (int c = 0; c < nv; ++c) {
        const float vv = bf2f(vc[(size_t)c * 64 + lane]);
        ocmp[0] += pc[c] * vv; ocmp[1] += pc[256 + c] * vv; ocmp[2] += pc[512 + c] * vv; ocmp[3] += pc[768 + c] * vv;
    }
    unsigned long long selmask;
    {
        const int j = lane, cur = t >> 6;
        float pslc = 0.f;
#pragma unroll
        for (int q = -1; q <= 3; ++q) {
            const int c = 4 * j + q;
            if (c >= 0 && c < NC) { const float ps = (pc[c] + pc[256 + c]) + (pc[512 + c] + pc[768 + c]); pslc += (q == -1 || q == 3) ? 0.5f * ps : ps; }
        }
        const bool cand = j <= cur;
        const bool forced = (j == 0) || (j == cur) || (j == cur - 1);
        const float score = cand ? (forced ? pslc + 1e4f : pslc) : NEGF;
        int rank = 0;
        for (int i = 0; i < 64; ++i) { const float si = __shfl(score, i); rank += (si > score || (si == score && i < j)) ? 1 : 0; }
        selmask = __ballot(cand && rank < 16);
    }
    __builtin_amdgcn_wave_barrier();
    OS ss; os_init(ss);
    {
        const bf16_t* kb = F.kr() + (size_t)b * S * 256 + kvh * 64;
        const bf16_t* vb = F.z() + (size_t)b * S * ZLD + ZVS + kvh * 64;
        unsigned long long m = selmask;
        while (m) { const int j = (int)__builtin_ctzll(m); m &= (m - 1); os_segment(ss, j * 64, qr, pb, kb, vb, t, lane); }
    }
    OS sw; os_init(sw);
    {
        const bf16_t* kb = F.kr() + (size_t)b * S * 256 + 128 + kvh * 64;
        const bf16_t* vb = F.z() + (size_t)b * S * ZLD + ZVW + kvh * 64;
#pragma unroll 1
        for (int i = 0; i < 8; ++i) { const int st = t - 511 + 64 * i; if (st + 63 >= 0) os_segment(sw, st, qr, pb, kb, vb, t, lane); }
    }
    bf16_t* yb = F.ybuf();
#pragma unroll
    for (int g = 0; g < 4; ++g) {
        const int head = kvh * 4 + g;
        const float g0 = sigmoidf_(bf2f(zr[ZGATE + head * 3 + 0])), g1 = sigmoidf_(bf2f(zr[ZGATE + head * 3 + 1])), g2 = sigmoidf_(bf2f(zr[ZGATE + head * 3 + 2]));
        const float y = g0 * ocmp[g] + g1 * (ss.o[g] / ss.l[g]) + g2 * (sw.o[g] / sw.l[g]);
        const float gn = bf2f(zr[ZGN + head * 64 + lane]);
        yb[(size_t)tok * D + DLRU + head * 64 + lane] = f2bf(y * siluf_(gn));
    }
    __builtin_amdgcn_wave_barrier();
}

typedef float f32x16 __attribute__((ext_vector_type(16)));
typedef short v4i16_t __attribute__((ext_vector_type(4)));
#define MFMA32(a, b, c) __builtin_amdgcn_mfma_f32_32x32x16_bf16(a, b, c, 0, 0, 0)
constexpr float C2LOG = 0.125f * 1.4426950408889634f;
constexpr int SLP = 65;
constexpr int AT_KV = 0, AT_SLAB = 65536, AT_TOT = AT_SLAB + 8 * 32 * 68 * 4, AT_SEL = AT_TOT + 64 * SLP * 4;
__device__ __forceinline__ int crow(int r, int hi) { return (r & 3) + 8 * (r >> 2) + 4 * hi; }
__device__ __forceinline__ unsigned cvtpk(float lo, float hi) { unsigned r; asm("v_cvt_pk_bf16_f32 %0, %1, %2" : "=v"(r) : "v"(lo), "v"(hi)); return r; }
__device__ __forceinline__ float fexp2(float x) { return __builtin_amdgcn_exp2f(x); }
__device__ __forceinline__ u32x4 ldk(const bf16_t* kbase, int pitch, int row0, int wave, int lane) { return *(const u32x4*)(kbase + (size_t)(row0 + lane) * pitch + wave * 8); }
__device__ __forceinline__ u32x4 ldv(const bf16_t* vbase, int pitch, int row0, int wave, int lane) { return *(const u32x4*)(vbase + (size_t)(row0 + 16 * (wave & 3) + (lane >> 2)) * pitch + (wave >> 2) * 32 + (lane & 3) * 8); }
__device__ __forceinline__ void st_tile(LAS unsigned char* buf, int wave, int lane, u32x4 v) { *(LAS u32x4*)(buf + wave * 1024 + lane * 16) = v; }
__device__ __forceinline__ void kfrags(bf16x8 (&kf)[8], const LAS unsigned char* kbuf, int r32, int hi) {
#pragma unroll
    for (int d0 = 0; d0 < 4; ++d0) { kf[2 * d0] = *(const LAS bf16x8*)(kbuf + (2 * d0 + hi) * 1024 + r32 * 16); kf[2 * d0 + 1] = *(const LAS bf16x8*)(kbuf + (2 * d0 + hi) * 1024 + (32 + r32) * 16); }
}
__device__ __forceinline__ bf16x8 vfrag(const LAS unsigned char* vbuf, int ks, int dh, int lane) {
    const int hi = lane >> 5;
    const LAS unsigned char* p = vbuf + dh * 4096 + (16 * ks + 4 * hi + ((lane & 15) >> 2)) * 64 + ((lane >> 4) & 1) * 32 + (lane & 3) * 8;
    const v4i16_t lo = __builtin_amdgcn_ds_read_tr16_b64_v4i16((LAS v4i16_t*)p);
    const v4i16_t hh = __builtin_amdgcn_ds_read_tr16_b64_v4i16((LAS v4i16_t*)(p + 512));
    return (bf16x8){lo[0], lo[1], lo[2], lo[3], hh[0], hh[1], hh[2], hh[3]};
}
__device__ __forceinline__ void scores(f32x16& p0, f32x16& p1, const bf16x8 (&kf)[8], const bf16x8 (&qf)[4]) {
    p0 = (f32x16){0.f}; p1 = (f32x16){0.f};
#pragma unroll
    for (int d0 = 0; d0 < 4; ++d0) { p0 = MFMA32(kf[2 * d0], qf[d0], p0); p1 = MFMA32(kf[2 * d0 + 1], qf[d0], p1); }
}
__device__ __forceinline__ void band_mask(f32x16& p0, f32x16& p1, int mode, int tl, int hi) {
#pragma unroll
    for (int r = 0; r < 16; ++r) {
        const int k0 = crow(r, hi), k1 = k0 + 32;
        bool keep0, keep1;
        if (mode == 1) { keep0 = k0 <= tl; keep1 = k1 <= tl; } else if (mode == 2) { keep0 = k0 > tl; keep1 = k1 > tl; } else { keep0 = k0 < tl; keep1 = k1 < tl; }
        if (!keep0) p0[r] = -INFINITY; if (!keep1) p1[r] = -INFINITY;
    }
}
__device__ __forceinline__ float rowmax32(const f32x16& p0, const f32x16& p1) {
    float a = fmaxf(p0[0], p1[0]);
#pragma unroll
    for (int r = 1; r < 16; ++r) a = fmaxf(a, fmaxf(p0[r], p1[r]));
    return fmaxf(a, __shfl_xor(a, 32));
}
struct FlashState { f32x16 o0, o1; float m, l; };
__device__ __forceinline__ void fs_init(FlashState& s) { s.o0 = (f32x16){0.f}; s.o1 = (f32x16){0.f}; s.m = -1e30f; s.l = 0.f; }
__device__ __forceinline__ void pv_acc(f32x16& o0, f32x16& o1, const f32x16& p0, const f32x16& p1, const LAS unsigned char* vbuf, int lane) {
    bf16x8 pw[4];
#pragma unroll
    for (int s = 0; s < 2; ++s) {
        u32x4 a, b;
        a.x = cvtpk(p0[8 * s + 0], p0[8 * s + 1]); a.y = cvtpk(p0[8 * s + 2], p0[8 * s + 3]); a.z = cvtpk(p0[8 * s + 4], p0[8 * s + 5]); a.w = cvtpk(p0[8 * s + 6], p0[8 * s + 7]);
        b.x = cvtpk(p1[8 * s + 0], p1[8 * s + 1]); b.y = cvtpk(p1[8 * s + 2], p1[8 * s + 3]); b.z = cvtpk(p1[8 * s + 4], p1[8 * s + 5]); b.w = cvtpk(p1[8 * s + 6], p1[8 * s + 7]);
        pw[s] = __builtin_bit_cast(bf16x8, a); pw[2 + s] = __builtin_bit_cast(bf16x8, b);
    }
#pragma unroll
    for (int ks = 0; ks < 4; ++ks) { o0 = MFMA32(vfrag(vbuf, ks, 0, lane), pw[ks], o0); o1 = MFMA32(vfrag(vbuf, ks, 1, lane), pw[ks], o1); }
}
__device__ __forceinline__ void flash_tile(FlashState& st, const bf16x8 (&qf)[4], const LAS unsigned char* kbuf, const LAS unsigned char* vbuf, int lane, bool row_on, int mode, int tl) {
    const int r32 = lane & 31, hi = lane >> 5;
    bf16x8 kf[8]; kfrags(kf, kbuf, r32, hi);
    f32x16 p0, p1; scores(p0, p1, kf, qf);
    if (mode) band_mask(p0, p1, mode, tl, hi);
    float rm = rowmax32(p0, p1);
    if (!row_on) rm = -INFINITY;
    const float mn = fmaxf(st.m, rm);
    const float alpha = fexp2(st.m - mn);
    const float ms = row_on ? mn : INFINITY;
    float sum = 0.f;
#pragma unroll
    for (int r = 0; r < 16; ++r) { p0[r] = fexp2(p0[r] - ms); p1[r] = fexp2(p1[r] - ms); sum += p0[r] + p1[r]; }
    st.l = st.l * alpha + sum; st.m = mn;
    st.o0 *= alpha; st.o1 *= alpha;
    pv_acc(st.o0, st.o1, p0, p1, vbuf, lane);
}

namespace at64 {
typedef short s16x4 __attribute__((ext_vector_type(4)));
typedef LAS const char* lds_cptr;
constexpr int SLOTB = 8192, LDS_K = 0, LDS_V = 3 * SLOTB, STG = 68;
constexpr float C2 = 0.125f * 1.4426950408889634f;
#define A64_THR 8
#define SBAR() __builtin_amdgcn_sched_barrier(0)
#define PIN(x) asm volatile("" : "+v"(x))
#define WAIT_BAR(N) asm volatile("s_waitcnt vmcnt(" #N ") lgkmcnt(0)\n\ts_barrier" ::: "memory")
__device__ __forceinline__ void glds16(const void* g, unsigned lds_base) {
    unsigned sv; asm volatile("s_mov_b32 %0, m0\n\ts_mov_b32 m0, %2\n\ts_nop 0\n\tglobal_load_lds_dwordx4 %1, off\n\ts_mov_b32 m0, %0" : "=&s"(sv) : "v"(g), "s"(lds_base) : "memory"); }
__device__ __forceinline__ void kload2(bf16x8* kf, lds_cptr kp, int d0) { kf[2 * d0] = *(const LAS bf16x8*)(kp + d0 * 2048); kf[2 * d0 + 1] = *(const LAS bf16x8*)(kp + d0 * 2048 + 512); }
__device__ __forceinline__ s16x4 vtr(lds_cptr p) { return __builtin_bit_cast(s16x4, __builtin_amdgcn_ds_read_tr16_b64_v4i16((LAS v4i16_t*)p)); }
#define MX3(a, b, c) __builtin_fmaxf(__builtin_fmaxf((a), (b)), (c))
__device__ __forceinline__ float rowmax(const f32x16& p0, const f32x16& p1) {
    float a = MX3(p0[0], p0[1], p1[0]), b = MX3(p0[2], p0[3], p1[1]); a = MX3(a, p1[2], p1[3]);
#pragma unroll
    for (int r = 4; r < 16; r += 4) { a = MX3(a, p0[r], p0[r + 1]); b = MX3(b, p0[r + 2], p0[r + 3]); a = MX3(a, p1[r], p1[r + 1]); b = MX3(b, p1[r + 2], p1[r + 3]); }
    float m = __builtin_fmaxf(a, b); auto rr = __builtin_amdgcn_permlane32_swap(__float_as_uint(m), __float_as_uint(m), false, false);
    return __builtin_fmaxf(__uint_as_float(rr[0]), __uint_as_float(rr[1])); }
__device__ __forceinline__ void cmask_c(f32x16& p0, f32x16& p1, int qrel, int hi) {
#pragma unroll
    for (int r = 0; r < 16; ++r) { const int kv = 4 * hi + (r & 3) + 8 * (r >> 2); if (kv > qrel) p0[r] = -INFINITY; if (kv + 32 > qrel) p1[r] = -INFINITY; } }
__device__ __forceinline__ void cmask_f(f32x16& p0, f32x16& p1, int qrel, int hi) {
#pragma unroll
    for (int r = 0; r < 16; ++r) { const int kv = 4 * hi + (r & 3) + 8 * (r >> 2); if (kv <= qrel) p0[r] = -INFINITY; if (kv + 32 <= qrel) p1[r] = -INFINITY; } }

__device__ __forceinline__ void stream(LAS unsigned char* ring, LAS float* wsf  , LAS float* stage  , const bf16x8 (&qr)[4],
                                       const bf16_t* __restrict__ K, int KP, const bf16_t* __restrict__ V, int VP, int NT, bool far0, unsigned long long selw, int qrel, int tid) {
    const int lane = tid & 63, r32 = lane & 31, hi = lane >> 5; const int wid = __builtin_amdgcn_readfirstlane(tid >> 6);
    const unsigned lds0 = (unsigned)(uintptr_t)ring;
    const bf16_t* ksrc = K + (long)lane * KP + wid * 8;
    const bf16_t* vsrc = V + (long)(16 * (wid & 3) + (lane >> 2)) * VP + (wid >> 2) * 32 + (lane & 3) * 8;
    const unsigned kdst = lds0 + LDS_K + wid * 1024, vdst = lds0 + LDS_V + wid * 1024;
#define MFMA(a, b, c) __builtin_amdgcn_mfma_f32_32x32x16_bf16(a, b, c, 0, 0, 0)
#define DMA_K(t, slot) glds16(ksrc + (long)(t) * 64 * KP, (unsigned)__builtin_amdgcn_readfirstlane(kdst + (slot)))
#define DMA_V(t, slot) glds16(vsrc + (long)(t) * 64 * VP, (unsigned)__builtin_amdgcn_readfirstlane(vdst + (slot)))
    const lds_cptr vp0 = (lds_cptr)ring + LDS_V + ((lane >> 4) & 1) * 32 + (lane & 3) * 8 + (4 * hi + ((lane & 15) >> 2)) * 64;
    const lds_cptr kp0 = (lds_cptr)ring + LDS_K + hi * 1024 + r32 * 16;
    DMA_K(0, 0); DMA_V(0, 0); DMA_K(1, SLOTB);
    float mhat = 0.f, l_reg = 0.f; f32x16 o[2]; o[0] = f32x16{}; o[1] = f32x16{};
    const f32x16 zero16 = f32x16{};
    bool resc = false;
    f32x16 pA0, pA1, pB0, pB1; bf16x8 kf[8]; s16x4 vlo[8], vhi[8]; u32x4 pw0, pw1, pw2, pw3;
    int sl_prev = 0, sl_cur = 0, sl_next = SLOTB;
#define ROT() do { sl_prev = sl_cur; sl_cur = sl_next; sl_next = (sl_next == 2 * SLOTB) ? 0 : sl_next + SLOTB; } while (0)
#define EX(v) __builtin_amdgcn_exp2f(__builtin_fmaf((v), C2, nmh))
#define RESC() do { if (resc) { _Pragma("unroll") for (int d_ = 0; d_ < 2; ++d_) _Pragma("unroll") for (int r = 0; r < 16; ++r) o[d_][r] *= wsf[crow(r, hi)]; } } while (0)
    DMA_K(2, 2 * SLOTB);
    WAIT_BAR(3);
    _Pragma("unroll") for (int d0 = 0; d0 < 4; ++d0) kload2(kf, kp0, d0);
    pA0 = MFMA(kf[0], qr[0], zero16); pA1 = MFMA(kf[1], qr[0], zero16); pA0 = MFMA(kf[2], qr[1], pA0); pA1 = MFMA(kf[3], qr[1], pA1);
    pA0 = MFMA(kf[4], qr[2], pA0); pA1 = MFMA(kf[5], qr[2], pA1); pA0 = MFMA(kf[6], qr[3], pA0); pA1 = MFMA(kf[7], qr[3], pA1);
    if (NT == 1) cmask_c(pA0, pA1, qrel, hi);
    if (far0) cmask_f(pA0, pA1, qrel, hi);
    { const float rm = rowmax(pA0, pA1); mhat = __builtin_fmaxf(rm * C2, -1.0e4f); const float nmh = -mhat;
#pragma unroll
      for (int r = 0; r < 16; ++r) { pA0[r] = EX(pA0[r]); pA1[r] = EX(pA1[r]); } }
    WAIT_BAR(0);
    DMA_K(3, 0); DMA_V(1, SLOTB); ROT();
    _Pragma("unroll") for (int d0 = 0; d0 < 4; ++d0) kload2(kf, kp0 + sl_cur, d0);
    WAIT_BAR(2);
#define PKW(P, i) cvtpk(P[i], P[i + 1])
#define PAF(k) __builtin_bit_cast(bf16x8, pw##k)
#define VFR(i) (bf16x8){vlo[i][0], vlo[i][1], vlo[i][2], vlo[i][3], vhi[i][0], vhi[i][1], vhi[i][2], vhi[i][3]}
#define VRD(i) do { vlo[i] = vtr(vp_ + (((i) >> 2) * 4096 + ((i) & 3) * 1024)); vhi[i] = vtr(vp_ + (((i) >> 2) * 4096 + ((i) & 3) * 1024 + 512)); } while (0)
#define KRD(G, d0) do { if (G) { kload2(kf, kp0 + sl_next, d0); SBAR(); } } while (0)
#define GAPA(MF, a0, a1, a2, a3, W0, W1, PW) do { MF; sacc += a0; sacc += a1; sacc += a2; sacc += a3; W0; W1; PIN(PW); PIN(sacc); SBAR(); } while (0)
#define GAPB(MF, X, i) do { MF; X[i] = EX(X[i]); X[i + 1] = EX(X[i + 1]); X[i + 2] = EX(X[i + 2]); X[i + 3] = EX(X[i + 3]); PIN(X); SBAR(); } while (0)
#define STEP(C0, C1, P0, P1, t, MASK, GK, GV, GL) do { SBAR(); \
    const lds_cptr vp_ = vp0 + sl_prev; \
    VRD(0); SBAR(); float sacc = P0[0] + P0[1]; \
                    GAPA(C0 = MFMA(kf[0], qr[0], zero16), P0[2], P0[3], P0[4], P0[5],     pw0[0] = PKW(P0, 0),  pw0[1] = PKW(P0, 2),  pw0); \
    VRD(4); SBAR(); GAPA(C1 = MFMA(kf[1], qr[0], zero16), P0[6], P0[7], P0[8], P0[9],     pw0[2] = PKW(P0, 4),  pw0[3] = PKW(P0, 6),  pw0); \
    VRD(1); SBAR(); GAPA(C0 = MFMA(kf[2], qr[1], C0),    P0[10], P0[11], P0[12], P0[13], pw1[0] = PKW(P0, 8),  pw1[1] = PKW(P0, 10), pw1); \
    VRD(5); SBAR(); GAPA(C1 = MFMA(kf[3], qr[1], C1),    P0[14], P0[15], P1[0], P1[1],   pw1[2] = PKW(P0, 12), pw1[3] = PKW(P0, 14), pw1); \
    VRD(2); SBAR(); GAPA(C0 = MFMA(kf[4], qr[2], C0),    P1[2], P1[3], P1[4], P1[5],     pw2[0] = PKW(P1, 0),  pw2[1] = PKW(P1, 2),  pw2); \
    VRD(6); SBAR(); GAPA(C1 = MFMA(kf[5], qr[2], C1),    P1[6], P1[7], P1[8], P1[9],     pw2[2] = PKW(P1, 4),  pw2[3] = PKW(P1, 6),  pw2); \
    VRD(3); SBAR(); GAPA(C0 = MFMA(kf[6], qr[3], C0),    P1[10], P1[11], P1[12], P1[13], pw3[0] = PKW(P1, 8),  pw3[1] = PKW(P1, 10), pw3); \
    VRD(7); SBAR(); GAPA(C1 = MFMA(kf[7], qr[3], C1),    P1[14], P1[15], 0.f, 0.f,       pw3[2] = PKW(P1, 12), pw3[3] = PKW(P1, 14), pw3); \
    l_reg += sacc; \
    if (GK) DMA_K((t) + 3, sl_cur); if (GV) DMA_V((t) + 1, sl_next); \
    if (MASK) { if ((t) == NT - 1) cmask_c(C0, C1, qrel, hi); } \
    const bool ron_ = ((selw >> (t)) & 1ull) != 0ull; \
    { float rm = __builtin_fmaf(rowmax(C0, C1), C2, -mhat); if (!ron_) rm = -INFINITY; resc = false; \
      if (__builtin_expect(__any(rm > (float)A64_THR), 0)) { const float dl = __builtin_fmaxf(rm, 0.f); mhat += dl; \
          const float f = __builtin_amdgcn_exp2f(-dl); l_reg *= f; if (hi == 0) wsf[r32] = f; resc = true; } } \
    const float nmh = ron_ ? -mhat : -INFINITY; SBAR(); \
    GAPB(o[0] = MFMA(PAF(0), VFR(0), o[0]), C0, 0);              GAPB(o[1] = MFMA(PAF(0), VFR(4), o[1]), C0, 4); \
    KRD(GL, 0); GAPB(o[0] = MFMA(PAF(1), VFR(1), o[0]), C0, 8);  KRD(GL, 1); GAPB(o[1] = MFMA(PAF(1), VFR(5), o[1]), C0, 12); \
    KRD(GL, 2); GAPB(o[0] = MFMA(PAF(2), VFR(2), o[0]), C1, 0);  KRD(GL, 3); GAPB(o[1] = MFMA(PAF(2), VFR(6), o[1]), C1, 4); \
    GAPB(o[0] = MFMA(PAF(3), VFR(3), o[0]), C1, 8);              GAPB(o[1] = MFMA(PAF(3), VFR(7), o[1]), C1, 12); \
    } while (0)
    int t = 1;
    for (; t + 5 < NT; t += 2) {
        STEP(pB0, pB1, pA0, pA1, t, false, true, true, true);     WAIT_BAR(2); RESC(); ROT();
        STEP(pA0, pA1, pB0, pB1, t + 1, false, true, true, true); WAIT_BAR(2); RESC(); ROT();
    }
#define ENDW(tt) do { if ((tt) + 3 < NT) { WAIT_BAR(2); } else if ((tt) + 2 < NT) { WAIT_BAR(1); } else { WAIT_BAR(0); } } while (0)
    for (; t + 1 < NT; t += 2) {
        STEP(pB0, pB1, pA0, pA1, t, true, (t + 3 < NT), (t + 1 < NT), (t + 1 < NT));         ENDW(t);     RESC(); ROT();
        STEP(pA0, pA1, pB0, pB1, t + 1, true, (t + 4 < NT), (t + 2 < NT), (t + 2 < NT));     ENDW(t + 1); RESC(); ROT();
    }
    int sl_last;
    if (t < NT) { STEP(pB0, pB1, pA0, pA1, t, true, false, false, false); RESC(); sl_last = sl_cur; }
    else { pB0 = pA0; pB1 = pA1; sl_last = sl_prev; }
    { float sacc = pB0[0] + pB0[1];
#pragma unroll
      for (int r = 2; r < 16; ++r) sacc += pB0[r];
#pragma unroll
      for (int r = 0; r < 16; ++r) sacc += pB1[r];
      l_reg += sacc;
      pw0 = (u32x4){PKW(pB0, 0), PKW(pB0, 2), PKW(pB0, 4), PKW(pB0, 6)}; pw1 = (u32x4){PKW(pB0, 8), PKW(pB0, 10), PKW(pB0, 12), PKW(pB0, 14)};
      pw2 = (u32x4){PKW(pB1, 0), PKW(pB1, 2), PKW(pB1, 4), PKW(pB1, 6)}; pw3 = (u32x4){PKW(pB1, 8), PKW(pB1, 10), PKW(pB1, 12), PKW(pB1, 14)};
      const lds_cptr vp_ = vp0 + sl_last; _Pragma("unroll") for (int i = 0; i < 8; ++i) VRD(i);
      o[0] = MFMA(PAF(0), VFR(0), o[0]); o[1] = MFMA(PAF(0), VFR(4), o[1]); o[0] = MFMA(PAF(1), VFR(1), o[0]); o[1] = MFMA(PAF(1), VFR(5), o[1]);
      o[0] = MFMA(PAF(2), VFR(2), o[0]); o[1] = MFMA(PAF(2), VFR(6), o[1]); o[0] = MFMA(PAF(3), VFR(3), o[0]); o[1] = MFMA(PAF(3), VFR(7), o[1]); }
    { auto rr = __builtin_amdgcn_permlane32_swap(__float_as_uint(l_reg), __float_as_uint(l_reg), false, false); l_reg = __uint_as_float(rr[0]) + __uint_as_float(rr[1]); }
    if (hi == 0) wsf[32 + r32] *= __builtin_amdgcn_rcpf(l_reg);
    asm volatile("s_waitcnt lgkmcnt(0)" ::: "memory");
#pragma unroll
    for (int r = 0; r < 16; ++r) { const int orow = crow(r, hi); const float sc = wsf[32 + orow];
#pragma unroll
        for (int d0 = 0; d0 < 2; ++d0) stage[orow * STG + d0 * 32 + r32] += o[d0][r] * sc; }
    asm volatile("s_waitcnt vmcnt(0) lgkmcnt(0)\n\ts_barrier" ::: "memory");
#undef MFMA
#undef DMA_K
#undef DMA_V
#undef ROT
#undef EX
#undef RESC
#undef PKW
#undef PAF
#undef VFR
#undef VRD
#undef KRD
#undef ENDW
#undef GAPA
#undef GAPB
#undef STEP
}
#undef SBAR
#undef PIN
#undef WAIT_BAR
#undef MX3
}

__device__ __forceinline__ void p3_nsa_unit(const Frame& F, int l, int b, int kvh, int qb) {
    const int tid = F.tid, lane = F.lane, wave = F.wave, r32 = lane & 31, hi = lane >> 5;
    LAS unsigned char* base = F.lds + LDS_WORK;
    LAS unsigned char* kvr = base + AT_KV;
    LAS float* slab = (LAS float*)(base + AT_SLAB);
    LAS float* tot = (LAS float*)(base + AT_TOT);
    LAS unsigned long long* sel = (LAS unsigned long long*)(base + AT_SEL);
    LAS float* sinv = (LAS float*)(base + AT_SEL + 512);
    LAS float* stash = slab;
    const int g = wave >> 1, tl = 32 * (wave & 1) + r32, head = 4 * kvh + g;
    const int t0 = qb * 64, t = t0 + tl; const size_t tok = (size_t)b * S + t;
    const bf16_t* zr = F.z() + tok * ZLD;
    bf16x8 qc[4], qr[4]; float g0v, g1v, g2v; unsigned long long selw = 0ull; LAS float* stage = nullptr; LAS float* wsf = nullptr;
#pragma unroll 1
    for (int rpu_ = 0; rpu_ < (((REP_PH >> 12) & 1) ? 2 : 1); ++rpu_) {
    if (rpu_) __syncthreads();
    {
        const bf16_t* kc = F.kcmp() + (size_t)(b * 2 + kvh) * NCP * 64;
        const bf16_t* vc = F.vcmp() + (size_t)(b * 2 + kvh) * NCP * 64;
        const int ntc0 = (4 * qb + 3 + 63) >> 6;
#pragma unroll
        for (int tt = 0; tt < 4; ++tt) if (tt < ntc0) { st_tile(kvr + tt * 8192, wave, lane, ldk(kc, 64, tt * 64, wave, lane)); st_tile(kvr + 32768 + tt * 8192, wave, lane, ldv(vc, 64, tt * 64, wave, lane)); }
    }
    {
        float qv[4][8];
#pragma unroll
        for (int d0 = 0; d0 < 4; ++d0) {
            const u32x4 w = *(const u32x4*)(zr + ZQ + head * 64 + d0 * 16 + hi * 8);
            qv[d0][0] = bflo(w.x); qv[d0][1] = bfhi(w.x); qv[d0][2] = bflo(w.y); qv[d0][3] = bfhi(w.y); qv[d0][4] = bflo(w.z); qv[d0][5] = bfhi(w.z); qv[d0][6] = bflo(w.w); qv[d0][7] = bfhi(w.w);
            u32x4 o; o.x = cvtpk(qv[d0][0] * C2LOG, qv[d0][1] * C2LOG); o.y = cvtpk(qv[d0][2] * C2LOG, qv[d0][3] * C2LOG); o.z = cvtpk(qv[d0][4] * C2LOG, qv[d0][5] * C2LOG); o.w = cvtpk(qv[d0][6] * C2LOG, qv[d0][7] * C2LOG);
            qc[d0] = __builtin_bit_cast(bf16x8, o);
        }
#pragma unroll
        for (int d0 = 0; d0 < 2; ++d0) {
            const float* cp = F.ropec() + t * 32 + d0 * 16 + hi * 8; const float* sp = F.ropes() + t * 32 + d0 * 16 + hi * 8;
            const f32x4 c0 = *(const f32x4*)cp, c1 = *(const f32x4*)(cp + 4), s0 = *(const f32x4*)sp, s1 = *(const f32x4*)(sp + 4);
            float a[8], bb[8];
#pragma unroll
            for (int j = 0; j < 8; ++j) { const float c = j < 4 ? c0[j & 3] : c1[j & 3], s = j < 4 ? s0[j & 3] : s1[j & 3]; const float x1 = qv[d0][j], x2 = qv[d0 + 2][j];
                a[j] = x1 * c - x2 * s; bb[j] = x2 * c + x1 * s; }
            u32x4 o1, o2; o1.x = cvtpk(a[0], a[1]); o1.y = cvtpk(a[2], a[3]); o1.z = cvtpk(a[4], a[5]); o1.w = cvtpk(a[6], a[7]);
            o2.x = cvtpk(bb[0], bb[1]); o2.y = cvtpk(bb[2], bb[3]); o2.z = cvtpk(bb[4], bb[5]); o2.w = cvtpk(bb[6], bb[7]);
            qr[d0] = __builtin_bit_cast(bf16x8, o1); qr[d0 + 2] = __builtin_bit_cast(bf16x8, o2);
        }
        g0v = sigmoidf_(bf2f(zr[ZGATE + head * 3 + 0])); g1v = sigmoidf_(bf2f(zr[ZGATE + head * 3 + 1])); g2v = sigmoidf_(bf2f(zr[ZGATE + head * 3 + 2]));
    }
    __syncthreads();
    const int nv = (t >= 31) ? (((t - 31) >> 4) + 1) : 0;
    const int ntc = (4 * qb + 3 + 63) >> 6;
    float mrow = -1e30f;
#pragma unroll 1
    for (int tt = 0; tt < ntc; ++tt) {
        bf16x8 kf[8]; kfrags(kf, kvr + tt * 8192, r32, hi);
        f32x16 p0, p1; scores(p0, p1, kf, qc);
        band_mask(p0, p1, 3, nv - 64 * tt, hi);
        mrow = fmaxf(mrow, rowmax32(p0, p1));
    }
    f32x16 yacc0, yacc1;
    {
        f32x16 oc0 = (f32x16){0.f}, oc1 = (f32x16){0.f};
        float lsum = 0.f, carry = 0.f;
        LAS float* myslab = slab + (g * 64 + tl) * SLP;
#pragma unroll 1
        for (int tt = 0; tt < ntc; ++tt) {
            bf16x8 kf[8]; kfrags(kf, kvr + tt * 8192, r32, hi);
            f32x16 p0, p1; scores(p0, p1, kf, qc);
            band_mask(p0, p1, 3, nv - 64 * tt, hi);
#pragma unroll
            for (int r = 0; r < 16; ++r) { p0[r] = fexp2(p0[r] - mrow); p1[r] = fexp2(p1[r] - mrow); lsum += p0[r] + p1[r]; }
#pragma unroll
            for (int n = 0; n < 2; ++n)
#pragma unroll
                for (int q = 0; q < 4; ++q) {
                    const f32x16& pp = n ? p1 : p0;
                    const float tl_ = 0.5f * pp[4 * q + 3];
                    const float inner = (pp[4 * q] + pp[4 * q + 1]) + (pp[4 * q + 2] + tl_);
                    const float rcv = __shfl_xor(tl_, 32);
                    myslab[16 * tt + 8 * n + 2 * q + hi] = inner + (hi ? rcv : carry);
                    carry = rcv;
                }
            pv_acc(oc0, oc1, p0, p1, kvr + 32768 + tt * 8192, lane);
        }
        lsum += __shfl_xor(lsum, 32);
        const float inv = lsum > 0.f ? 1.0f / lsum : 0.f;
        if (hi == 0) sinv[g * 64 + tl] = inv;
        const float g0 = g0v * inv;
        yacc0 = oc0 * g0; yacc1 = oc1 * g0;
    }
    __syncthreads();
    {
        LAS unsigned* tkey = (LAS unsigned*)tot;
        const int tk = tid >> 3, part = tid & 7, cur = qb;
        unsigned my[8]; int rank[8];
#pragma unroll
        for (int jj = 0; jj < 8; ++jj) { const int j = part * 8 + jj;
            const float v = (j >= 16 * ntc) ? 0.f : (slab[(0 * 64 + tk) * SLP + j] * sinv[tk] + slab[(1 * 64 + tk) * SLP + j] * sinv[64 + tk]) + (slab[(2 * 64 + tk) * SLP + j] * sinv[128 + tk] + slab[(3 * 64 + tk) * SLP + j] * sinv[192 + tk]);
            const bool forced = (j == 0) || (j == cur) || (j == cur - 1);
            my[jj] = (forced ? 0x80000000u : 0u) | ((__float_as_uint(v) >> 6) << 6) | (unsigned)(63 - j); rank[jj] = 0;
            tkey[tk * SLP + j] = my[jj]; }
        __syncthreads();
        if (cur >= 16)
        for (int i = 0; i <= cur; ++i) {
            const unsigned ki = tkey[tk * SLP + i];
#pragma unroll
            for (int jj = 0; jj < 8; ++jj) rank[jj] += (ki > my[jj]) ? 1 : 0;
        }
        unsigned bits = 0;
#pragma unroll
        for (int jj = 0; jj < 8; ++jj) { const int j = part * 8 + jj; if (j <= cur && rank[jj] < 16) bits |= 1u << jj; }
        unsigned lo = (part < 4) ? (bits << (8 * part)) : 0u, hh = (part >= 4) ? (bits << (8 * (part - 4))) : 0u;
#pragma unroll
        for (int o = 1; o < 8; o <<= 1) { lo |= __shfl_xor(lo, o); hh |= __shfl_xor(hh, o); }
        if (part == 0) sel[tk] = ((unsigned long long)hh << 32) | lo;
        __syncthreads();
    }
    selw = sel[tl];
    stage = (LAS float*)(base + AT_SLAB) + wave * (32 * at64::STG);
    wsf = (LAS float*)(base + AT_SEL + 1536) + wave * 64;
#pragma unroll
    for (int dh = 0; dh < 2; ++dh)
#pragma unroll
        for (int q = 0; q < 4; ++q) { const f32x16& ya = dh ? yacc1 : yacc0; *(LAS f32x4*)(stage + r32 * at64::STG + 32 * dh + 8 * q + 4 * hi) = (f32x4){ya[4 * q], ya[4 * q + 1], ya[4 * q + 2], ya[4 * q + 3]}; }
    }
#pragma unroll 1
    for (int rp_ = 0; rp_ < (((REP_PH >> 10) & 1) ? 2 : 1); ++rp_) {
    if (hi == 0) wsf[32 + r32] = rp_ ? 0.f : g1v;
    at64::stream(kvr, wsf, stage, qr, F.kr() + (size_t)b * S * 256 + kvh * 64, 256, F.z() + (size_t)b * S * ZLD + ZVS + kvh * 64, ZLD, qb + 1, false, selw, tl, tid);
    }
    {
        const int tb = qb >= 8 ? qb - 8 : 0;
#pragma unroll 1
        for (int rp_ = 0; rp_ < (((REP_PH >> 11) & 1) ? 2 : 1); ++rp_) {
        if (hi == 0) wsf[32 + r32] = rp_ ? 0.f : g2v;
        at64::stream(kvr, wsf, stage, qr, F.kr() + ((size_t)b * S + tb * 64) * 256 + 128 + kvh * 64, 256, F.z() + ((size_t)b * S + tb * 64) * ZLD + ZVW + kvh * 64, ZLD, qb - tb + 1, qb >= 8, ~0ull, tl, tid);
        }
    }
    {
#pragma unroll
        for (int i = 0; i < 4; ++i) {
            const int row = i * 8 + (lane >> 3), ch = lane & 7;
            const size_t tk2 = (size_t)b * S + t0 + 32 * (wave & 1) + row;
            const f32x4 y0 = *(const LAS f32x4*)(stage + row * at64::STG + ch * 8), y1 = *(const LAS f32x4*)(stage + row * at64::STG + ch * 8 + 4);
            const u32x4 gw = *(const u32x4*)(F.z() + tk2 * ZLD + ZGN + head * 64 + ch * 8);
            u32x4 w;
            w.x = cvtpk(y0[0] * siluf_(bflo(gw.x)), y0[1] * siluf_(bfhi(gw.x))); w.y = cvtpk(y0[2] * siluf_(bflo(gw.y)), y0[3] * siluf_(bfhi(gw.y)));
            w.z = cvtpk(y1[0] * siluf_(bflo(gw.z)), y1[1] * siluf_(bfhi(gw.z))); w.w = cvtpk(y1[2] * siluf_(bflo(gw.w)), y1[3] * siluf_(bfhi(gw.w)));
            bf16_t* yo = F.ybuf() + tk2 * D + DLRU + head * 64 + ch * 8;
#if NSA_PROBE
            { const u32x4 ref = *(const u32x4*)yo;
              const unsigned rw[4] = {ref.x, ref.y, ref.z, ref.w}, nw[4] = {w.x, w.y, w.z, w.w};
              float dd = 0.f, rr = 0.f;
#pragma unroll
              for (int e = 0; e < 4; ++e) { const float r0 = bflo(rw[e]), r1 = bfhi(rw[e]), n0 = bflo(nw[e]), n1 = bfhi(nw[e]); dd += (n0 - r0) * (n0 - r0) + (n1 - r1) * (n1 - r1); rr += r0 * r0 + r1 * r1; }
              dd = wave_sum(dd); rr = wave_sum(rr);
              if (lane == 0) { atomicAdd((float*)(F.p.ws + WS_PROBE), dd); atomicAdd((float*)(F.p.ws + WS_PROBE) + 1, rr); } }
#else
            if constexpr ((WT_MASK & 16) != 0) st16wt(F.p.ws, yo, w); else *(u32x4*)yo = w;
#endif
        }
    }
    __syncthreads();
}

__device__ __forceinline__ void p3_lru_item(const Frame& F, int item) {
    const int b = item >> 6, ch = item & 63;
    LAS float* cs = (LAS float*)(F.lds + LDS_WORK);
    {
        const int chn = F.tid;
        float hh = 0.f;
        const float* agb = F.agg() + ((size_t)(b * 128) * DLRU + chn) * 2;
        for (int c0 = 0; c0 < 2 * ch; c0 += 32) {
            float2 ag[32];
#pragma unroll
            for (int i = 0; i < 32; ++i) ag[i] = (c0 + i < 2 * ch) ? *(const float2*)(agb + (size_t)(c0 + i) * DLRU * 2) : make_float2(1.f, 0.f);
#pragma unroll
            for (int i = 0; i < 32; ++i) hh = ag[i].x * hh + ag[i].y;
        }
        cs[chn] = hh;
        const float2 am = *(const float2*)(agb + (size_t)(2 * ch) * DLRU * 2);
        cs[512 + chn] = am.x * hh + am.y;
    }
    __syncthreads();
    const size_t tok0 = (size_t)b * S + ch * 64;
#pragma unroll 2
    for (int e = F.tid; e < 64 * 64; e += NTHR) {
        const int tl = e >> 6, cg = (e & 63) * 8;
        const u32x4 sw = __builtin_nontemporal_load((const u32x4*)(F.lrus() + (tok0 + tl) * DLRU + cg));
        const u32x4 sx = __builtin_nontemporal_load((const u32x4*)(F.lrus() + (tok0 + tl) * DLRU + cg + 4));
        const u32x4 gw = *(const u32x4*)(F.z() + (tok0 + tl) * ZLD + ZGL + cg);
        const f32x4 c0 = *(const LAS f32x4*)(cs + (tl >> 5) * 512 + cg), c1 = *(const LAS f32x4*)(cs + (tl >> 5) * 512 + cg + 4);
        const float h0 = bflo(sw.x) * c0[0] + bfhi(sw.x), h1 = bflo(sw.y) * c0[1] + bfhi(sw.y), h2 = bflo(sw.z) * c0[2] + bfhi(sw.z), h3 = bflo(sw.w) * c0[3] + bfhi(sw.w);
        const float h4 = bflo(sx.x) * c1[0] + bfhi(sx.x), h5 = bflo(sx.y) * c1[1] + bfhi(sx.y), h6 = bflo(sx.z) * c1[2] + bfhi(sx.z), h7 = bflo(sx.w) * c1[3] + bfhi(sx.w);
        u32x4 ow; ow.x = cvtpk_(h0 * siluf_(bflo(gw.x)), h1 * siluf_(bfhi(gw.x))); ow.y = cvtpk_(h2 * siluf_(bflo(gw.y)), h3 * siluf_(bfhi(gw.y)));
        ow.z = cvtpk_(h4 * siluf_(bflo(gw.z)), h5 * siluf_(bfhi(gw.z))); ow.w = cvtpk_(h6 * siluf_(bflo(gw.w)), h7 * siluf_(bfhi(gw.w)));
        if constexpr ((WT_MASK & 128) != 0) st16wt(F.p.ws, F.ybuf() + (tok0 + tl) * D + cg, ow); else *(u32x4*)(F.ybuf() + (tok0 + tl) * D + cg) = ow;
    }
    __syncthreads();
}

__device__ __forceinline__ void p4_outproj(const Frame& F, int l) {
    pg8::Gemm g{F.ybuf(), F.wt_out() + (size_t)l * D * D, T, D, D};
    pg8::StaticOrder So; So.init(T, D, (int)gridDim.x, F.bid);
    if (l == DEPTH - 1 && gridDim.x == 256) { pg8::EpiOutFinal E{F.xb(), F.p.out, F.in(17), (unsigned*)(F.p.ws + WS_SSQ), (unsigned*)(F.p.ws + WS_PANEL), (unsigned*)(F.p.ws + WS_BAR) + XB_TMO};
        pg8::gemm_phase<pg8::EpiOutFinal, pg8::StaticOrder, true, true>(F.lds + LDS_WORK, g, So, E, F.tid); }
    else if (l == 0) { pg8::EpiOutProj<true> E{F.in(0), F.xb(), F.ssq(), F.p.ws}; pg8::gemm_phase<pg8::EpiOutProj<true>, pg8::StaticOrder, true, true>(F.lds + LDS_WORK, g, So, E, F.tid); }
    else { pg8::EpiOutProj<false> E{nullptr, F.xb(), F.ssq(), F.p.ws}; pg8::gemm_phase<pg8::EpiOutProj<false>, pg8::StaticOrder, true, true>(F.lds + LDS_WORK, g, So, E, F.tid); }
}

__device__ __forceinline__ void p5_final(const Frame& F) {
    for (int row = F.bid * NWAVE + F.wave; row < T; row += gridDim.x * NWAVE) {
        const bf16_t* xr = F.xb() + (size_t)row * D;
        float* orow = F.p.out + (size_t)row * D;
        const f32x4* sp = (const f32x4*)(F.ssq() + (size_t)row * 16);
        const f32x4 s4 = (sp[0] + sp[1]) + (sp[2] + sp[3]);
        float rs = rsqrtf(((s4[0] + s4[1]) + (s4[2] + s4[3])) * (1.0f / D) + EPS);
#if NSA_PROBE
        { const float* pr = (const float*)(F.p.ws + WS_PROBE); rs *= 1.0f + sqrtf(pr[0] / fmaxf(pr[1], 1e-30f)); }
#endif
#pragma unroll
        for (int i = 0; i < 2; ++i) {
            const int c = (i * 64 + F.lane) * 8;
            const u32x4 xw = __builtin_nontemporal_load((const u32x4*)(xr + c));
            const f32x4 g0 = *(GAS const f32x4*)(F.in(17) + c), g1 = *(GAS const f32x4*)(F.in(17) + c + 4);
            const f32x4 o0 = (f32x4){bflo(xw.x), bfhi(xw.x), bflo(xw.y), bfhi(xw.y)} * rs * g0, o1 = (f32x4){bflo(xw.z), bfhi(xw.z), bflo(xw.w), bfhi(xw.w)} * rs * g1;
            if constexpr ((WT_MASK & 256) != 0) { st16wt_out(F.p.out, orow + c, __builtin_bit_cast(u32x4, o0)); st16wt_out(F.p.out, orow + c + 4, __builtin_bit_cast(u32x4, o1)); }
            else { *(f32x4*)(orow + c) = o0; *(f32x4*)(orow + c + 4) = o1; }
        }
    }
}

__global__ void __launch_bounds__(NTHR, 2) mk_fwd(Params p) {
    extern __shared__ __attribute__((aligned(16))) unsigned char lds[];
    Frame F0;
    F0.p = Params{}; F0.p.ws = p.ws; F0.p.out = p.out; F0.lds = (LAS unsigned char*)lds; F0.tid = threadIdx.x; F0.lane = F0.tid & 63; F0.wave = __builtin_amdgcn_readfirstlane(F0.tid >> 6); F0.bid = (int)blockIdx.x;
    unsigned char* ws = p.ws;
    volatile LAS unsigned* ctl = (volatile LAS unsigned*)F0.lds;
    if (F0.tid < 4) ctl[F0.tid] = 0u;
    if (F0.tid == 0) { LAS unsigned long long* it_ = (LAS unsigned long long*)(F0.lds + LDS_INP);
        it_[0] = (unsigned long long)p.x;
        it_[1] = (unsigned long long)p.norm_g;
        it_[2] = (unsigned long long)p.w_in;
        it_[3] = (unsigned long long)p.conv_w;
        it_[4] = (unsigned long long)p.conv_b;
        it_[5] = (unsigned long long)p.lru_wa;
        it_[6] = (unsigned long long)p.lru_ba;
        it_[7] = (unsigned long long)p.lru_wi;
        it_[8] = (unsigned long long)p.lru_bi;
        it_[9] = (unsigned long long)p.lru_lambda;
        it_[10] = (unsigned long long)p.pos_k;
        it_[11] = (unsigned long long)p.pos_v;
        it_[12] = (unsigned long long)p.k_w1;
        it_[13] = (unsigned long long)p.k_w2;
        it_[14] = (unsigned long long)p.v_w1;
        it_[15] = (unsigned long long)p.v_w2;
        it_[16] = (unsigned long long)p.w_out;
        it_[17] = (unsigned long long)p.final_g;
    }
    __syncthreads();
    const int lo = p.ph_lo, hi = p.ph_hi;
    XcdBarrier bar; bar.bar = (unsigned*)(ws + WS_BAR); bar.x = 0; bar.st = ctl;
    if (hi - lo > 1) bar = xcd_barrier_post((unsigned*)(ws + WS_BAR), ctl);

#if (REP_PH >> 13) & 1
    if (hi - lo > 1) for (int xb_ = 0; xb_ < 20; ++xb_) xcd_barrier(bar);
#endif
    for (int ph = lo; ph < hi; ++ph) {
      const int phs_ = (ph == 0) ? 4 : ((ph == NPHASE - 1) ? 5 : ((ph - 1) & 3));
      const int nrep_ = (phs_ < 5 && phs_ != 3 && ((REP_PH >> phs_) & 1)) ? 2 : 1;
      for (int rep_ = 0; rep_ < nrep_; ++rep_) {
        Frame G = F0;
        asm volatile("" : "+s"(G.lds), "+s"(G.bid));
        G.tid = (G.wave << 6) | (int)__builtin_amdgcn_mbcnt_hi(~0u, __builtin_amdgcn_mbcnt_lo(~0u, 0u));
        asm volatile("" : "+v"(G.tid));
        G.lane = G.tid & 63; G.wave = __builtin_amdgcn_readfirstlane(G.tid >> 6);
        const Frame& F = G;
        if (ph == 0) { if (PHSEL & 1) p0_prologue(F); }
        else if (ph == NPHASE - 1) { if ((PHSEL & 2) && gridDim.x != 256) p5_final(F); }
        else {
            const int l = (ph - 1) >> 2, s = (ph - 1) & 3;
            if (s == 0) { if (PHSEL & 4) p1_inproj(F, l); }
            else if (s == 1) {
                if (l + 1 < DEPTH) prep_layer(F, l + 1);
                const bool g256 = (gridDim.x == 256);
                for (int r3 = 0; r3 < (g256 ? 3 : (640 + (int)gridDim.x - 1) / (int)gridDim.x); ++r3) {
                    int kind, idx;
                    if (g256) { if (F.bid < 64) { if (r3) break; kind = 0; idx = F.bid; } else { const int k = (F.bid - 64) + 192 * r3; kind = k < 512 ? 1 : 2; idx = k < 512 ? k : k - 512; } }
                    else { const int k = F.bid + (int)gridDim.x * r3; if (k >= 640) break; kind = k < 64 ? 0 : (k < 576 ? 1 : 2); idx = k < 64 ? k : (k < 576 ? k - 64 : k - 576); }
                    asm volatile("" : "+s"(G.lds));
                    asm volatile("" : "+v"(G.tid));
                    G.lane = G.tid & 63; G.wave = __builtin_amdgcn_readfirstlane(G.tid >> 6);
                    if (kind == 0) { if (PHSEL & 8) p2_compress_item(F, l, idx);
#if (REP_PH >> 5) & 1
                        p2_compress_item(F, l, idx);
#endif
                    }
                    else if (kind == 1) { if (PHSEL & 16) p2_lru_item(F, l, idx);
#if (REP_PH >> 6) & 1
                        p2_lru_item(F, l, idx);
#endif
                    }
                    else { if (PHSEL & 1) p2_ropek_item(F, idx);
#if (REP_PH >> 7) & 1
                        p2_ropek_item(F, idx);
#endif
                    }
                }
            } else if (s == 2) {
                for (int it = F.bid; it < 256; it += gridDim.x) { if (PHSEL & 1) p3_lru_item(F, it);
#if (REP_PH >> 8) & 1
                    p3_lru_item(F, it);
#endif
                }
#if NSA_MODE == 0
                LAS float* wl = (LAS float*)(F.lds + LDS_WORK) + F.wave * 2048;
                for (int it = F.bid; it < 4096; it += gridDim.x) { const int task = it * NWAVE + F.wave; p3_nsa_task(F, l, task >> 1, task & 1, wl); }
#else
                for (int it = F.bid; it < 256; it += gridDim.x) {
                    const int bk = it & 7, qq = it >> 3;
#pragma unroll 1
                    for (int hf = 0; hf < (((REP_PH >> 9) & 1) ? 4 : 2); ++hf) {
                        const int qb = (hf & 1) ? 63 - qq : qq;
#if NSA_MODE == 2
                        { LAS float* wl = (LAS float*)(F.lds + LDS_WORK) + F.wave * 2048;
                          for (int k = 0; k < 8; ++k) { const int task = k * NWAVE + F.wave; p3_nsa_task(F, l, (bk >> 1) * S + qb * 64 + task, bk & 1, wl); }
                          __threadfence_block(); __syncthreads(); }
#endif
                        asm volatile("" : "+v"(G.tid)); G.lane = G.tid & 63; G.wave = __builtin_amdgcn_readfirstlane(G.tid >> 6);
                        if (PHSEL & 32) p3_nsa_unit(F, l, bk >> 1, bk & 1, qb);
                    }
                }
#endif
            } else { if (PHSEL & 64) p4_outproj(F, l); }
        }
        if (rep_ + 1 < nrep_) xcd_barrier(bar);
      }
        if (ph + 1 < hi && !(ph + 2 == NPHASE && gridDim.x == 256)) xcd_barrier(bar);
    }
}

extern "C" void kernel_launch(void* const* d_in, const int* in_sizes, int n_in, void* d_out, int out_size, void* d_ws, size_t ws_size, hipStream_t stream) {
    static int grid = 0;
    if (grid == 0) {
        if (n_in != 18 || out_size != T * D || ws_size < WS_END) { fprintf(stderr, "kernel_launch: unexpected shapes (n_in %d out %d ws %zu need %zu)\n", n_in, out_size, ws_size, (size_t)WS_END); grid = -1; return; }
        int dev = 0, cus = 0;
        if (hipGetDevice(&dev) != hipSuccess || hipDeviceGetAttribute(&cus, hipDeviceAttributeMultiprocessorCount, dev) != hipSuccess) { grid = -1; return; }
        if (hipFuncSetAttribute((const void*)mk_fwd, hipFuncAttributeMaxDynamicSharedMemorySize, LDS_BYTES) != hipSuccess) { fprintf(stderr, "kernel_launch: hipFuncSetAttribute failed\n"); grid = -1; return; }
        grid = cus;
    }
    if (grid < 0) return;
    (void)hipMemsetAsync((char*)d_ws + WS_BAR, 0, 16384, stream);
    Params p{};
    const float** pp = (const float**)&p;
    for (int i = 0; i < 18; ++i) pp[i] = (const float*)d_in[i];
    p.out = (float*)d_out; p.ws = (unsigned char*)d_ws;
#if MK_N_LAUNCHES == 1
    p.ph_lo = 0; p.ph_hi = NPHASE;
    hipLaunchKernelGGL(mk_fwd, dim3(grid), dim3(NTHR), LDS_BYTES, stream, p);
#else
    for (int ph = 0; ph < NPHASE; ++ph) { p.ph_lo = ph; p.ph_hi = ph + 1; hipLaunchKernelGGL(mk_fwd, dim3(grid), dim3(NTHR), LDS_BYTES, stream, p); }
#endif
}
```

Measured before the change: 1.452 ms.

## Restructure phase scheduling, pipeline weight prep, precompute rmsnorm scales, drop fused final epilogue

Bundles many changes. It software-pipelines the weight transpose prep (prefetching the next tile while finishing the current one) and skews it across block groups. It hoists the RMSNorm rsqrt computation for the in-projection into a per-tile LDS table, switches sigmoid/silu and bf16 packing to hardware intrinsics, and prefetches LRU inputs and gate loads. It also reorders LRU scan items, changes top-k selection bit packing to byte LDS stores, and removes the fused final-norm out-projection epilogue, going back to a separate final phase with an extra barrier. This trades fusion of the final norm for simpler code, and it carries some precision risk from the approximate intrinsics.

```diff
diff --git a/kernel.hip b/kernel.hip
--- a/kernel.hip
+++ b/kernel.hip
@@ -33,9 +33,11 @@
 constexpr float EPS = 1e-6f, NEGF = -1e30f, SCALE = 0.125f;
 constexpr int NTHR = 512, NWAVE = 8;
 constexpr int NPHASE = 2 + 4 * DEPTH;
+#ifndef PREP_C
+#define PREP_C 0
+#endif
 
 constexpr size_t al256(size_t x) { return (x + 255) & ~(size_t)255; }
-constexpr size_t WS_PANEL = 14400;
 constexpr size_t WS_PROBE = 15360;
 constexpr size_t WS_BAR   = 0;
 constexpr size_t WS_WTIN  = 16384;
@@ -82,14 +84,16 @@
     int ph_lo, ph_hi;
 };
 
-__device__ __forceinline__ bf16_t f2bf(float f) { unsigned u = __float_as_uint(f); u += 0x7fffu + ((u >> 16) & 1u); return (bf16_t)(u >> 16); }
+
 __device__ __forceinline__ float bf2f(bf16_t h) { return __uint_as_float(((unsigned)h) << 16); }
-__device__ __forceinline__ unsigned pack2(float lo, float hi) { return (unsigned)f2bf(lo) | ((unsigned)f2bf(hi) << 16); }
+
 __device__ __forceinline__ unsigned cvtpk_(float lo, float hi) { unsigned r; asm("v_cvt_pk_bf16_f32 %0, %1, %2" : "=v"(r) : "v"(lo), "v"(hi)); return r; }
+__device__ __forceinline__ bf16_t f2bf(float f) { return (bf16_t)cvtpk_(f, f); }
+__device__ __forceinline__ unsigned pack2(float lo, float hi) { return cvtpk_(lo, hi); }
 __device__ __forceinline__ float bflo(unsigned w) { return __uint_as_float(w << 16); }
 __device__ __forceinline__ float bfhi(unsigned w) { return __uint_as_float(w & 0xffff0000u); }
-__device__ __forceinline__ float sigmoidf_(float x) { return 1.0f / (1.0f + __expf(-x)); }
-__device__ __forceinline__ float siluf_(float x) { return x / (1.0f + __expf(-x)); }
+__device__ __forceinline__ float sigmoidf_(float x) { return __builtin_amdgcn_rcpf(1.0f + __builtin_amdgcn_exp2f(x * -1.4426950408889634f)); }
+__device__ __forceinline__ float siluf_(float x) { return x * __builtin_amdgcn_rcpf(1.0f + __builtin_amdgcn_exp2f(x * -1.4426950408889634f)); }
 __device__ __forceinline__ float wave_max(float v) {
 #pragma unroll
     for (int o = 32; o > 0; o >>= 1) v = fmaxf(v, __shfl_xor(v, o));
@@ -257,7 +261,7 @@
 __host__ __device__ __forceinline__ void stage_rc(int b, int& R, int& C) { const int st = b / 1024, sb = b % 1024, swz = sb ^ (((sb >> 9) & 1) << 5); R = (st >> 1) * 16 + swz / 64; C = (st & 1) * 32 + (swz % 64) / 2; }
 __host__ __device__ __forceinline__ int perm32(int rho) { const int n = rho >> 4, i = rho & 15; return 8 * (i >> 2) + 4 * n + (i & 3); }
 
-struct Unit { int pm, pn; };
+struct Unit { int pm, pn, ord; };
 struct Gemm { const bf16_t* A; const bf16_t* Bt; int M, N, K; };
 
 struct StaticOrder {
@@ -267,16 +271,27 @@
         const long L = (long)i * G + c; if (L >= nwg) return false;
         int wgid = (int)L; { const int q = nwg / NXCD, r = nwg % NXCD, xcd = wgid % NXCD, off = wgid / NXCD; wgid = (xcd < r ? xcd * (q + 1) : r * (q + 1) + (xcd - r) * q) + off; }
         const int nig = WGM * nN, gid = wgid / nig, fm = gid * WGM, gsz = (nM - fm) < WGM ? (nM - fm) : WGM;
-        u.pm = fm + ((wgid % nig) % gsz); u.pn = (wgid % nig) / gsz; return true;
+        u.pm = fm + ((wgid % nig) % gsz); u.pn = (wgid % nig) / gsz; u.ord = i; return true;
     }
     __device__ __forceinline__ void a_ready(const Unit&) const {}
     __device__ __forceinline__ void done(const Unit&) const {}
 };
 
 __device__ __forceinline__ unsigned cvt_pk_bf16(float lo, float hi) { unsigned r; asm volatile("v_cvt_pk_bf16_f32 %0, %1, %2" : "=v"(r) : "v"(lo), "v"(hi)); return r; }
-struct EpiInProj {
+struct EpiInProj { static constexpr bool HAS_PRE = true;
     static constexpr bool PERM = true, AFTER_DRAIN = false;
-    bf16_t* Z; const float* ssq; int ldz, ncol; const unsigned char* ws;
+    bf16_t* Z; const float* ssq; int ldz, ncol; const unsigned char* ws; PG8_LAS float* rst;
+    template <class Sched> __device__ __forceinline__ void pre(const Sched& S, int tid) const {
+#pragma unroll
+        for (int k = 0; k < 3; ++k) {
+            const int task = tid + 512 * k; Unit u;
+            if (S.next(task >> 8, u)) {
+                const f32x4* sp = (const f32x4*)(ssq + (size_t)(u.pm * BM + (task & 255)) * 16);
+                const f32x4 s4 = (sp[0] + sp[1]) + (sp[2] + sp[3]);
+                rst[task] = __builtin_amdgcn_rsqf(((s4[0] + s4[1]) + (s4[2] + s4[3])) * (1.0f / 1024.0f) + 1e-6f);
+            }
+        }
+    }
     __device__ __forceinline__ void operator()(const f32x4 (&acc)[2][2][4][2], const Unit& u, int wr, int wc, int fr, int fq) const {
         const int row0 = u.pm * BM + wr * 64 + fr, col0 = u.pn * BM + wc * 32 + 8 * fq;
 #pragma unroll
@@ -284,9 +299,7 @@
 #pragma unroll
             for (int m = 0; m < 4; ++m) {
                 const int row = row0 + ai * HALF + m * 16;
-                const f32x4* sp = (const f32x4*)(ssq + (size_t)row * 16);
-                const f32x4 s4 = (sp[0] + sp[1]) + (sp[2] + sp[3]);
-                const float rs = __builtin_amdgcn_rsqf(((s4[0] + s4[1]) + (s4[2] + s4[3])) * (1.0f / 1024.0f) + 1e-6f);
+                const float rs = rst[u.ord * 256 + (row - u.pm * BM)];
                 bf16_t* rowp = Z + (size_t)row * ldz;
 #pragma unroll
                 for (int bj = 0; bj < 2; ++bj) {
@@ -298,7 +311,7 @@
             }
     }
 };
-template <bool FIRST> struct EpiOutProj {
+template <bool FIRST> struct EpiOutProj { static constexpr bool HAS_PRE = false;
     static constexpr bool PERM = true, AFTER_DRAIN = false;
     GAS const float* xin; bf16_t* xb; float* ssq; const unsigned char* ws;
     __device__ __forceinline__ void operator()(const f32x4 (&acc)[2][2][4][2], const Unit& u, int wr, int wc, int fr, int fq) const {
@@ -327,70 +340,6 @@
     }
 };
 
-struct EpiOutFinal {
-    static constexpr bool PERM = true, AFTER_DRAIN = true;
-    const bf16_t* xb; float* out; GAS const float* gain; unsigned* slot; unsigned* cnt; unsigned* tmo;
-    __device__ __forceinline__ void operator()(const f32x4 (&)[2][2][4][2], const Unit&, int, int, int, int) const {}
-    __device__ __forceinline__ void fused(f32x4 (&acc)[2][2][4][2], const Unit& u, int wr, int wc, int fr, int fq, PG8_LAS unsigned char* lds, int wid, int lane) const {
-        PG8_LAS float* P = (PG8_LAS float*)lds;
-        PG8_LAS float* Sr = (PG8_LAS float*)(lds + 4096);
-        const int row0 = u.pm * BM + wr * 64 + fr, col0 = u.pn * BM + wc * 32 + 8 * fq;
-#pragma unroll
-        for (int ai = 0; ai < 2; ++ai)
-#pragma unroll
-            for (int m = 0; m < 4; ++m) {
-                const int row = row0 + ai * HALF + m * 16;
-                float ss = 0.f;
-#pragma unroll
-                for (int bj = 0; bj < 2; ++bj) {
-                    const u32x4 xw = *(const u32x4*)(xb + (size_t)row * 1024 + col0 + bj * HALF);
-                    const f32x4 v0 = (f32x4){__uint_as_float(xw.x << 16), __uint_as_float(xw.x & 0xffff0000u), __uint_as_float(xw.y << 16), __uint_as_float(xw.y & 0xffff0000u)} + acc[ai][bj][m][0];
-                    const f32x4 v1 = (f32x4){__uint_as_float(xw.z << 16), __uint_as_float(xw.z & 0xffff0000u), __uint_as_float(xw.w << 16), __uint_as_float(xw.w & 0xffff0000u)} + acc[ai][bj][m][1];
-                    acc[ai][bj][m][0] = v0; acc[ai][bj][m][1] = v1;
-                    ss += ((v0[0] * v0[0] + v0[1] * v0[1]) + (v0[2] * v0[2] + v0[3] * v0[3])) + ((v1[0] * v1[0] + v1[1] * v1[1]) + (v1[2] * v1[2] + v1[3] * v1[3]));
-                }
-                ss += __shfl_xor(ss, 16); ss += __shfl_xor(ss, 32);
-                if (fq == 0) P[(ai * HALF + wr * 64 + m * 16 + fr) * 4 + wc] = ss;
-            }
-        asm volatile("s_waitcnt lgkmcnt(0)" ::: "memory"); __builtin_amdgcn_s_barrier(); asm volatile("" ::: "memory");
-        const int rowl = wid * 32 + (lane & 31);
-        if (lane < 32) { const f32x4 p4 = *(const PG8_LAS f32x4*)(P + rowl * 4);
-            __hip_atomic_store(slot + (size_t)(u.pm * BM + rowl) * 4 + u.pn, __float_as_uint((p4[0] + p4[1]) + (p4[2] + p4[3])), __ATOMIC_RELAXED, __HIP_MEMORY_SCOPE_AGENT); }
-        asm volatile("s_waitcnt vmcnt(0)" ::: "memory");
-        if (lane == 0) __hip_atomic_fetch_add(cnt + 2 * u.pm, 1u, __ATOMIC_RELAXED, __HIP_MEMORY_SCOPE_AGENT);
-        if (wid == 0) {
-            unsigned sp = 0u;
-            for (;;) {
-                if ((unsigned)__builtin_amdgcn_readfirstlane(__hip_atomic_load(cnt + 2 * u.pm, __ATOMIC_RELAXED, __HIP_MEMORY_SCOPE_AGENT)) >= 32u) break;
-                __builtin_amdgcn_s_sleep(2);
-                if ((++sp & 255u) == 0u) { if (__hip_atomic_load(tmo, __ATOMIC_RELAXED, __HIP_MEMORY_SCOPE_AGENT)) break; if (sp > (1u << 22)) { if (lane == 0) __hip_atomic_fetch_add(tmo, 1u, __ATOMIC_RELAXED, __HIP_MEMORY_SCOPE_AGENT); break; } }
-            }
-            __builtin_amdgcn_fence(__ATOMIC_ACQUIRE, "agent");
-        }
-        asm volatile("s_waitcnt vmcnt(0) lgkmcnt(0)" ::: "memory"); __builtin_amdgcn_s_barrier(); asm volatile("" ::: "memory");
-        if (lane < 32) { const unsigned* sl = slot + (size_t)(u.pm * BM + rowl) * 4; float t = 0.f;
-#pragma unroll
-            for (int k = 0; k < 4; ++k) t += __uint_as_float(__hip_atomic_load(sl + k, __ATOMIC_RELAXED, __HIP_MEMORY_SCOPE_AGENT));
-            Sr[rowl] = 1.0f / sqrtf(t * (1.0f / 1024.0f) + 1e-6f); }
-        asm volatile("s_waitcnt lgkmcnt(0)" ::: "memory"); __builtin_amdgcn_s_barrier(); asm volatile("" ::: "memory");
-        f32x4 g[2][2];
-#pragma unroll
-        for (int bj = 0; bj < 2; ++bj)
-#pragma unroll
-            for (int n = 0; n < 2; ++n) g[bj][n] = *(GAS const f32x4*)(gain + col0 + bj * HALF + 4 * n);
-#pragma unroll
-        for (int ai = 0; ai < 2; ++ai)
-#pragma unroll
-            for (int m = 0; m < 4; ++m) {
-                const int row = row0 + ai * HALF + m * 16;
-                const float rs = Sr[ai * HALF + wr * 64 + m * 16 + fr];
-#pragma unroll
-                for (int bj = 0; bj < 2; ++bj)
-#pragma unroll
-                    for (int n = 0; n < 2; ++n) *(f32x4*)(out + (size_t)row * 1024 + col0 + bj * HALF + 4 * n) = acc[ai][bj][m][n] * rs * g[bj][n];
-            }
-    }
-};
 
 template <class Epi, class Sched, bool ALIGN_EPI = false, bool SP2 = false>
 __device__ __forceinline__ void gemm_phase(PG8_LAS unsigned char* lds, const Gemm g, const Sched& S, const Epi& E, const int tid_in) {
@@ -433,12 +382,14 @@
     S.a_ready(cur);
     if constexpr (SP2) {
         PG8_STAGE(PG8_SB(0, 0), cB, voffB); PG8_STAGE(PG8_SB(0, 1), cB + hstep, voffB); PG8_STAGE(PG8_SA(0, 0), cA, voffA); PG8_STAGE(PG8_SA(0, 1), cA + hstep, voffA);
+        if constexpr (Epi::HAS_PRE) E.pre(S, tid);
         if (wr == 1) PG8_BAR;
         PG8_WAIT_V(2); PG8_BAR;
         PG8_STAGE(PG8_SB(1, 0), cB + kstep, voffB); PG8_STAGE(PG8_SA(1, 0), cA + kstep, voffA); PG8_STAGE(PG8_SB(1, 1), cB + hstep + kstep, voffB);
         PG8_WAIT_V(6); PG8_BAR;
     } else {
         PG8_STAGE(PG8_SB(0, 0), cB, voffB); PG8_STAGE(PG8_SA(0, 0), cA, voffA); PG8_STAGE(PG8_SB(0, 1), cB + hstep, voffB); PG8_STAGE(PG8_SA(0, 1), cA + hstep, voffA);
+        if constexpr (Epi::HAS_PRE) E.pre(S, tid);
         if (wr == 1) PG8_BAR;
         PG8_WAIT_V(4); PG8_BAR;
         PG8_STAGE(PG8_SB(1, 0), cB + kstep, voffB); PG8_STAGE(PG8_SA(1, 0), cA + kstep, voffA); PG8_STAGE(PG8_SB(1, 1), cB + hstep + kstep, voffB);
@@ -536,46 +487,91 @@
     __syncthreads();
 }
 
-__device__ __forceinline__ void prep_layer(const Frame& F, int l) {
+struct TrDesc { gcf src; gcf rowscale; bf16_t* dst; int C, ld_src, ld_dst, Cpad, r0, c0; };
+__device__ __forceinline__ void tr_load(const Frame& F, const TrDesc& d, f32x4 (&v)[2], float (&rs)[2]) {
+#pragma unroll
+    for (int i = 0; i < 2; ++i) {
+        const int idx = F.tid + NTHR * i, rl = idx >> 4, c4 = (idx & 15) * 4;
+        const int r = d.r0 + rl, c = d.c0 + c4;
+        v[i] = (f32x4){0.f, 0.f, 0.f, 0.f}; rs[i] = 1.0f;
+        if (c < d.C) { v[i] = __builtin_nontemporal_load((GAS const f32x4*)(d.src + (size_t)r * d.ld_src + c)); if (d.rowscale) rs[i] = d.rowscale[r]; }
+    }
+}
+__device__ __forceinline__ void tr_finish(const Frame& F, const TrDesc& d, const f32x4 (&v)[2], const float (&rs)[2], int buf) {
+    LAS float* tile = (LAS float*)(F.lds + LDS_WORK) + buf * (64 * 65);
+#pragma unroll
+    for (int i = 0; i < 2; ++i) {
+        const int idx = F.tid + NTHR * i, rl = idx >> 4, c4 = (idx & 15) * 4;
+        const f32x4 w = v[i] * rs[i];
+        tile[rl * 65 + c4] = w[0]; tile[rl * 65 + c4 + 1] = w[1]; tile[rl * 65 + c4 + 2] = w[2]; tile[rl * 65 + c4 + 3] = w[3];
+    }
+    __syncthreads();
+    {
+        const int cl = F.tid >> 3, rg = (F.tid & 7) * 8;
+        const int c = d.c0 + cl;
+        if (c < d.Cpad) {
+            u32x4 w;
+            w.x = pack2(tile[(rg + 0) * 65 + cl], tile[(rg + 1) * 65 + cl]); w.y = pack2(tile[(rg + 2) * 65 + cl], tile[(rg + 3) * 65 + cl]);
+            w.z = pack2(tile[(rg + 4) * 65 + cl], tile[(rg + 5) * 65 + cl]); w.w = pack2(tile[(rg + 6) * 65 + cl], tile[(rg + 7) * 65 + cl]);
+            if constexpr ((WT_MASK & 4) != 0) st16wt(F.p.ws, d.dst + (size_t)c * d.ld_dst + d.r0 + rg, w); else *(u32x4*)(d.dst + (size_t)c * d.ld_dst + d.r0 + rg) = w;
+        }
+    }
+}
+__device__ __forceinline__ TrDesc prep_desc(const Frame& F, int l, int it) {
+    constexpr int T_IN = 16 * 48, T_OUT = 16 * 16, T_W1 = 32 * 4, T_W2 = 4, T_G = 8;
+    int j = it;
+    if (j < T_IN) return TrDesc{F.in(2) + (size_t)l * D * DIN, F.in(1) + l * D, F.wt_in() + (size_t)l * NPAD * D, DIN, DIN, D, NPAD, (j % 16) * 64, (j / 16) * 64};
+    j -= T_IN;
+    if (j < T_OUT) return TrDesc{F.in(16) + (size_t)l * D * D, nullptr, F.wt_out() + (size_t)l * D * D, D, D, D, D, (j % 16) * 64, (j / 16) * 64};
+    j -= T_OUT;
+    if (j < 2 * T_W1) { const int kv = j / T_W1, jj = j % T_W1; return TrDesc{(kv ? F.in(14) : F.in(12)) + (size_t)l * CMPK * CMPH, nullptr, F.w1t() + (size_t)(l * 2 + kv) * CMPH * CMPK, CMPH, CMPH, CMPK, CMPH, (jj % 32) * 64, (jj / 32) * 64}; }
+    j -= 2 * T_W1;
+    if (j < 2 * T_W2) { const int kv = j / T_W2, jj = j % T_W2; return TrDesc{(kv ? F.in(15) : F.in(13)) + (size_t)l * CMPH * 64, nullptr, F.w2t() + (size_t)(l * 2 + kv) * 64 * CMPH, 64, 64, CMPH, 64, jj * 64, 0}; }
+    j -= 2 * T_W2;
+    { const int gsel = j / T_G, h = j % T_G; return TrDesc{(gsel ? F.in(7) : F.in(5)) + ((size_t)l * HLRU + h) * 64 * 64, nullptr, F.wat() + ((size_t)(l * 2 + gsel) * HLRU + h) * 64 * 64, 64, 64, 64, 64, 0, 0}; }
+}
+template <bool SKEW> __device__ __forceinline__ void prep_layer(const Frame& F, int l) {
     const int G = gridDim.x, bid = F.bid;
     constexpr int T_IN = 16 * 48, T_OUT = 16 * 16, T_W1 = 32 * 4, T_W2 = 4, T_G = 8;
     constexpr int PER_L = T_IN + T_OUT + 2 * T_W1 + 2 * T_W2 + 2 * T_G;
-    for (int it = bid; it < PER_L; it += G) {
-        int j = it;
-        if (j < T_IN) { tr_tile(F, F.in(2) + (size_t)l * D * DIN, D, DIN, DIN, F.wt_in() + (size_t)l * NPAD * D, D, NPAD, F.in(1) + l * D, (j % 16) * 64, (j / 16) * 64); continue; }
-        j -= T_IN;
-        if (j < T_OUT) { tr_tile(F, F.in(16) + (size_t)l * D * D, D, D, D, F.wt_out() + (size_t)l * D * D, D, D, nullptr, (j % 16) * 64, (j / 16) * 64); continue; }
-        j -= T_OUT;
-        if (j < 2 * T_W1) { const int kv = j / T_W1, jj = j % T_W1; gcf src = (kv ? F.in(14) : F.in(12)) + (size_t)l * CMPK * CMPH;
-            tr_tile(F, src, CMPK, CMPH, CMPH, F.w1t() + (size_t)(l * 2 + kv) * CMPH * CMPK, CMPK, CMPH, nullptr, (jj % 32) * 64, (jj / 32) * 64); continue; }
-        j -= 2 * T_W1;
-        if (j < 2 * T_W2) { const int kv = j / T_W2, jj = j % T_W2; gcf src = (kv ? F.in(15) : F.in(13)) + (size_t)l * CMPH * 64;
-            tr_tile(F, src, CMPH, 64, 64, F.w2t() + (size_t)(l * 2 + kv) * 64 * CMPH, CMPH, 64, nullptr, jj * 64, 0); continue; }
-        j -= 2 * T_W2;
-        { const int gsel = j / T_G, h = j % T_G; gcf src = (gsel ? F.in(7) : F.in(5)) + ((size_t)l * HLRU + h) * 64 * 64;
-            tr_tile(F, src, 64, 64, 64, F.wat() + ((size_t)(l * 2 + gsel) * HLRU + h) * 64 * 64, 64, 64, nullptr, 0, 0); }
+    const bool sk = SKEW && G == 256;
+    const int it0 = !sk ? bid : (bid < 64 ? bid : 64 * PREP_C + (bid - 64)), its = !sk ? G : (bid < 64 ? 64 : 192), itn = (sk && bid < 64) ? 64 * PREP_C : PER_L;
+    if (it0 < itn) {
+        f32x4 pv[2]; float prs[2];
+        TrDesc dn = prep_desc(F, l, it0);
+        tr_load(F, dn, pv, prs);
+#pragma unroll 1
+        for (int it = it0; it < itn; it += its) {
+            const TrDesc dc = dn;
+            f32x4 cv[2]; float crs[2];
+#pragma unroll
+            for (int i = 0; i < 2; ++i) { cv[i] = pv[i]; crs[i] = prs[i]; }
+            if (it + its < itn) { dn = prep_desc(F, l, it + its); tr_load(F, dn, pv, prs); }
+            tr_finish(F, dc, cv, crs, ((it - it0) / its) & 1);
+        }
+        __syncthreads();
     }
     {
         LAS float* red = (LAS float*)(F.lds + LDS_WORK);
-        for (int it = G - 1 - bid; it < 2 * 8; it += G) {
-            const int kv = (it >> 3) & 1, jb = it & 7;
+        for (int it = sk ? (bid < 64 ? bid : 64) : G - 1 - bid; it < 64; it += G) {
+            const int kv = (it >> 5) & 1, jb = it & 31;
             gcf w1 = (kv ? F.in(14) : F.in(12)) + (size_t)l * CMPK * CMPH;
             gcf pos = (kv ? F.in(11) : F.in(10)) + (size_t)l * CMPK;
-            const int j = jb * 32 + (F.tid & 31), ks = F.tid >> 5;
+            const int j = jb * 8 + (F.tid & 7), ks = F.tid >> 3;
             float s = 0.f;
 #pragma unroll 1
-            for (int k0 = ks * 128; k0 < ks * 128 + 128; k0 += 16) {
+            for (int k0 = ks * 32; k0 < ks * 32 + 32; k0 += 16) {
                 float wv[16], pv[16];
 #pragma unroll
                 for (int i = 0; i < 16; ++i) { wv[i] = w1[(size_t)(k0 + i) * CMPH + j]; pv[i] = pos[k0 + i]; }
 #pragma unroll
                 for (int i = 0; i < 16; ++i) s += pv[i] * wv[i];
             }
-            red[ks * 32 + (F.tid & 31)] = s;
+            red[ks * 8 + (F.tid & 7)] = s;
             __syncthreads();
-            if (F.tid < 32) { float t = 0.f;
-#pragma unroll
-                for (int q = 0; q < 16; ++q) t += red[q * 32 + F.tid];
+            if (F.tid < 8) { float t = 0.f;
+#pragma unroll
+                for (int q = 0; q < 64; ++q) t += red[q * 8 + F.tid];
                 F.bias1()[(l * 2 + kv) * CMPH + j] = t; }
             __syncthreads();
         }
@@ -589,7 +585,7 @@
 
 __device__ __forceinline__ void p0_prologue(const Frame& F) {
     const int G = gridDim.x, bid = F.bid;
-    prep_layer(F, 0);
+    prep_layer<false>(F, 0);
     for (int i = bid * NTHR + F.tid; i < S * 32; i += G * NTHR) {
         const int t = i >> 5, f = i & 31;
         const float inv = 1.0f / powf(10000.0f, (float)(2 * f) / 64.0f);
@@ -614,7 +610,8 @@
 __device__ __forceinline__ void p1_inproj(const Frame& F, int l) {
     pg8::Gemm g{F.xb(), F.wt_in() + (size_t)l * NPAD * D, T, NPAD, D};
     pg8::StaticOrder So; So.init(T, NPAD, (int)gridDim.x, F.bid);
-    pg8::EpiInProj E{F.z(), F.ssq(), ZLD, DIN, F.p.ws};
+    LAS float* rst = (LAS float*)(F.lds + LDS_WORK + pg8::STAGE_BYTES);
+    pg8::EpiInProj E{F.z(), F.ssq(), ZLD, DIN, F.p.ws, rst};
     pg8::gemm_phase<pg8::EpiInProj, pg8::StaticOrder, true, true>(F.lds + LDS_WORK, g, So, E, F.tid);
 }
 
@@ -631,7 +628,7 @@
     constexpr int HLD = 264;
     f32x4 acc[4][2];
     ACmp ap{F.z(), kv ? ZVC : ZKC, mt0 * BM};
-    gemm_mainloop<BM, BN, 1, 8, 3>(ap, F.w1t() + (size_t)(l * 2 + kv) * CMPH * CMPK, CMPK, CMPK, 0, smem, acc, F.tid);
+    gemm_mainloop<BM, BN, 1, 8, 6>(ap, F.w1t() + (size_t)(l * 2 + kv) * CMPH * CMPK, CMPK, CMPK, 0, smem, acc, F.tid);
     const int fr = F.lane & 15, fq = F.lane >> 4;
     const float* b1 = F.bias1() + (l * 2 + kv) * CMPH;
 #pragma unroll
@@ -667,7 +664,26 @@
     __syncthreads();
 }
 
-__device__ __forceinline__ void p2_lru_item(const Frame& F, int l, int item) {
+struct LruPref { u32x4 v[5]; };
+__device__ __forceinline__ void lru_prefetch(const Frame& F, LruPref& P, int item) {
+    const int b = item >> 7, t0 = (item & 127) * 32;
+#pragma unroll
+    for (int i = 0; i < 5; ++i) {
+        const int idx = F.tid + NTHR * i, r = idx >> 6, c = idx & 63, t = t0 - 3 + r;
+        u32x4 v = (u32x4){0u, 0u, 0u, 0u};
+        if (idx < 35 * 64 && t >= 0) v = *(const u32x4*)(F.z() + ((size_t)b * S + t) * ZLD + ZU + c * 8);
+        P.v[i] = v;
+    }
+}
+struct LruConst { float kw0[4], kw1[4], kw2[4], kw3[4], kbb[4], kbra[4], kbri[4], kc1[4]; };
+__device__ __forceinline__ void lru_consts(const Frame& F, int l, LruConst& KC) {
+    gcf cw_ = F.in(3) + (size_t)l * 4 * DLRU; gcf cb_ = F.in(4) + (size_t)l * DLRU; gcf ba_ = F.in(6) + (size_t)l * DLRU; gcf bi2_ = F.in(8) + (size_t)l * DLRU; const float* lc_ = F.lruc() + (size_t)l * DLRU;
+#pragma unroll
+    for (int j = 0; j < 4; ++j) { const int chn = 64 * F.wave + 16 * j + (F.lane & 15);
+        KC.kw0[j] = cw_[chn]; KC.kw1[j] = cw_[DLRU + chn]; KC.kw2[j] = cw_[2 * DLRU + chn]; KC.kw3[j] = cw_[3 * DLRU + chn]; KC.kbb[j] = cb_[chn];
+        KC.kbra[j] = ba_[chn] * -1.4426950408889634f; KC.kbri[j] = bi2_[chn] * -1.4426950408889634f; KC.kc1[j] = lc_[chn]; }
+}
+__device__ __forceinline__ void p2_lru_item(const Frame& F, int l, int item, LruPref& P, int next, const LruConst& KC) {
     const Params& p = F.p;
     const int b = item >> 7, ch = item & 127, t0 = ch * 32;
     const size_t tok0 = (size_t)b * S + t0;
@@ -675,23 +691,14 @@
     LAS bf16_t* U = (LAS bf16_t*)(F.lds + LDS_WORK);
     LAS bf16_t* UC = U + 35 * ULD + 8;
     constexpr int CLD = 72;
-    float kw0[4], kw1[4], kw2[4], kw3[4], kbb[4], kbra[4], kbri[4], kc1[4];
-    {
-        gcf cw_ = F.in(3) + (size_t)l * 4 * DLRU; gcf cb_ = F.in(4) + (size_t)l * DLRU; gcf ba_ = F.in(6) + (size_t)l * DLRU; gcf bi2_ = F.in(8) + (size_t)l * DLRU; const float* lc_ = F.lruc() + (size_t)l * DLRU;
-#pragma unroll
-        for (int j = 0; j < 4; ++j) { const int chn = 64 * F.wave + 16 * j + (F.lane & 15);
-            kw0[j] = cw_[chn]; kw1[j] = cw_[DLRU + chn]; kw2[j] = cw_[2 * DLRU + chn]; kw3[j] = cw_[3 * DLRU + chn]; kbb[j] = cb_[chn];
-            kbra[j] = ba_[chn] * -1.4426950408889634f; kbri[j] = bi2_[chn] * -1.4426950408889634f; kc1[j] = lc_[chn]; }
-    }
-    for (int idx = F.tid; idx < 35 * 64; idx += NTHR) {
-        const int r = idx >> 6, c = idx & 63; const int t = t0 - 3 + r;
-        u32x4 v = (u32x4){0u, 0u, 0u, 0u};
-        if (t >= 0) v = *(const u32x4*)(F.z() + ((size_t)b * S + t) * ZLD + ZU + c * 8);
-        *(LAS u32x4*)(U + r * ULD + c * 8) = v;
-    }
+    const float (&kw0)[4] = KC.kw0, (&kw1)[4] = KC.kw1, (&kw2)[4] = KC.kw2, (&kw3)[4] = KC.kw3, (&kbb)[4] = KC.kbb, (&kbra)[4] = KC.kbra, (&kbri)[4] = KC.kbri, (&kc1)[4] = KC.kc1;
+#pragma unroll
+    for (int i = 0; i < 5; ++i) { const int idx = F.tid + NTHR * i, r = idx >> 6, c = idx & 63; if (idx < 35 * 64) *(LAS u32x4*)(U + r * ULD + c * 8) = P.v[i]; }
+    lru_prefetch(F, P, next);
     __syncthreads();
     const int h = F.wave, fr = F.lane & 15, fq = F.lane >> 4;
     LAS bf16_t* uc = UC + F.wave * 32 * CLD;
+    float cvk[4][2][4];
 #pragma unroll
     for (int nt = 0; nt < 4; ++nt) {
         const int chn = 64 * h + 16 * nt + fr;
@@ -702,7 +709,7 @@
 #pragma unroll
             for (int q = 0; q < 7; ++q) u[q] = bf2f(U[(16 * mt + 4 * fq + q) * ULD + chn]);
 #pragma unroll
-            for (int r = 0; r < 4; ++r) uc[(16 * mt + 4 * fq + r) * CLD + 16 * nt + fr] = f2bf(w0 * u[r] + w1 * u[r + 1] + w2 * u[r + 2] + w3 * u[r + 3] + bb);
+            for (int r = 0; r < 4; ++r) { const float cv = w0 * u[r] + w1 * u[r + 1] + w2 * u[r + 2] + w3 * u[r + 3] + bb; cvk[nt][mt][r] = cv; uc[(16 * mt + 4 * fq + r) * CLD + 16 * nt + fr] = f2bf(cv); }
         }
     }
     __builtin_amdgcn_s_waitcnt(0xC07F);
@@ -735,22 +742,17 @@
                 const bf16x8 af = *(const LAS bf16x8*)(uc + (16 * mt + fr) * CLD + kk * 32 + fq * 8);
                 ar = __builtin_amdgcn_mfma_f32_16x16x32_bf16(af, br[kk], ar, 0, 0, 0); ai = __builtin_amdgcn_mfma_f32_16x16x32_bf16(af, bi[kk], ai, 0, 0, 0);
             }
-            float u[7];
-#pragma unroll
-            for (int q = 0; q < 7; ++q) u[q] = bf2f(U[(16 * mt + 4 * fq + q) * ULD + chn]);
             float apf[4], hpf[4];
             float a4 = 1.f, h4 = 0.f;
 #pragma unroll
             for (int r = 0; r < 4; ++r) {
-                const float ucv = w0 * u[r] + w1 * u[r + 1] + w2 * u[r + 2] + w3 * u[r + 3] + bb;
+                const float ucv = cvk[j][mt][r];
                 const float rg = __builtin_amdgcn_rcpf(1.0f + __builtin_amdgcn_exp2f(__builtin_fmaf(ar[r], -1.4426950408889634f, bra)));
                 const float ig = __builtin_amdgcn_rcpf(1.0f + __builtin_amdgcn_exp2f(__builtin_fmaf(ai[r], -1.4426950408889634f, bri)));
                 const float e2 = c1 * rg;
                 const float av = __builtin_amdgcn_exp2f(e2);
-                const float x = e2 * 1.3862943611198906f;
-                float pl = __builtin_fmaf(x, 1.0f / 6.0f, 1.0f); pl = __builtin_fmaf(x * (1.0f / 5.0f), pl, 1.0f);
-                pl = __builtin_fmaf(x * 0.25f, pl, 1.0f); pl = __builtin_fmaf(x * (1.0f / 3.0f), pl, 1.0f); pl = __builtin_fmaf(x * 0.5f, pl, 1.0f);
-                const float dr = sqrtf(-x * pl) * (ig * ucv);
+                const float y1 = fmaxf(__builtin_fmaf(-av, av, 1.0f), 1e-20f);
+                const float dr = (y1 * __builtin_amdgcn_rsqf(y1)) * (ig * ucv);
                 h4 = av * h4 + dr; a4 *= av;
                 apf[r] = a4; hpf[r] = h4;
             }
@@ -1042,8 +1044,27 @@
 #pragma unroll
     for (int r = 0; r < 16; ++r) { const int kv = 4 * hi + (r & 3) + 8 * (r >> 2); if (kv <= qrel) p0[r] = -INFINITY; if (kv + 32 <= qrel) p1[r] = -INFINITY; } }
 
+__device__ __forceinline__ void stream_head(LAS unsigned char* ring, const bf16_t* __restrict__ K, int KP, const bf16_t* __restrict__ V, int VP, int tid) {
+    const int lane = tid & 63; const int wid = __builtin_amdgcn_readfirstlane(tid >> 6);
+    const unsigned lds0 = (unsigned)(uintptr_t)ring;
+    const bf16_t* ksrc = K + (long)lane * KP + wid * 8;
+    const bf16_t* vsrc = V + (long)(16 * (wid & 3) + (lane >> 2)) * VP + (wid >> 2) * 32 + (lane & 3) * 8;
+    const unsigned kdst = lds0 + LDS_K + wid * 1024, vdst = lds0 + LDS_V + wid * 1024;
+    glds16(ksrc, (unsigned)__builtin_amdgcn_readfirstlane(kdst));
+    glds16(vsrc, (unsigned)__builtin_amdgcn_readfirstlane(vdst));
+    glds16(ksrc + (long)64 * KP, (unsigned)__builtin_amdgcn_readfirstlane(kdst + SLOTB));
+}
+constexpr int PARK_K = 7 * SLOTB, PARK_V = 3 * SLOTB;
+__device__ __forceinline__ void stream_park(LAS unsigned char* ring, const bf16_t* __restrict__ K, int KP, const bf16_t* __restrict__ V, int VP, int tid) {
+    const int lane = tid & 63; const int wid = __builtin_amdgcn_readfirstlane(tid >> 6);
+    const unsigned lds0 = (unsigned)(uintptr_t)ring;
+    const bf16_t* ksrc = K + (long)lane * KP + wid * 8;
+    const bf16_t* vsrc = V + (long)(16 * (wid & 3) + (lane >> 2)) * VP + (wid >> 2) * 32 + (lane & 3) * 8;
+    glds16(ksrc, (unsigned)__builtin_amdgcn_readfirstlane(lds0 + LDS_K + PARK_K + wid * 1024));
+    glds16(vsrc, (unsigned)__builtin_amdgcn_readfirstlane(lds0 + LDS_V + PARK_V + wid * 1024));
+}
 __device__ __forceinline__ void stream(LAS unsigned char* ring, LAS float* wsf  , LAS float* stage  , const bf16x8 (&qr)[4],
-                                       const bf16_t* __restrict__ K, int KP, const bf16_t* __restrict__ V, int VP, int NT, bool far0, unsigned long long selw, int qrel, int tid) {
+                                       const bf16_t* __restrict__ K, int KP, const bf16_t* __restrict__ V, int VP, int NT, bool far0, unsigned long long selw, int qrel, int tid, int pre_issued = 0) {
     const int lane = tid & 63, r32 = lane & 31, hi = lane >> 5; const int wid = __builtin_amdgcn_readfirstlane(tid >> 6);
     const unsigned lds0 = (unsigned)(uintptr_t)ring;
     const bf16_t* ksrc = K + (long)lane * KP + wid * 8;
@@ -1054,25 +1075,31 @@
 #define DMA_V(t, slot) glds16(vsrc + (long)(t) * 64 * VP, (unsigned)__builtin_amdgcn_readfirstlane(vdst + (slot)))
     const lds_cptr vp0 = (lds_cptr)ring + LDS_V + ((lane >> 4) & 1) * 32 + (lane & 3) * 8 + (4 * hi + ((lane & 15) >> 2)) * 64;
     const lds_cptr kp0 = (lds_cptr)ring + LDS_K + hi * 1024 + r32 * 16;
-    DMA_K(0, 0); DMA_V(0, 0); DMA_K(1, SLOTB);
+    if (pre_issued == 0) { DMA_K(0, 0); DMA_V(0, 0); DMA_K(1, SLOTB); }
+    else if (pre_issued == 2) { DMA_K(1, SLOTB); }
     float mhat = 0.f, l_reg = 0.f; f32x16 o[2]; o[0] = f32x16{}; o[1] = f32x16{};
     const f32x16 zero16 = f32x16{};
     bool resc = false;
     f32x16 pA0, pA1, pB0, pB1; bf16x8 kf[8]; s16x4 vlo[8], vhi[8]; u32x4 pw0, pw1, pw2, pw3;
-    int sl_prev = 0, sl_cur = 0, sl_next = SLOTB;
+    const int park = (pre_issued == 2);
+    int sl_prev = park ? PARK_V : 0, sl_cur = sl_prev, sl_next = SLOTB;
 #define ROT() do { sl_prev = sl_cur; sl_cur = sl_next; sl_next = (sl_next == 2 * SLOTB) ? 0 : sl_next + SLOTB; } while (0)
-#define EX(v) __builtin_amdgcn_exp2f(__builtin_fmaf((v), C2, nmh))
+#define EX(v) __builtin_amdgcn_exp2f(v)
+    unsigned mpk = 0u;
+    const bf16x8 kone = __builtin_bit_cast(bf16x8, (u32x4){hi == 0 ? 0x3F803F80u : 0u, 0u, 0u, 0u});
+#define MPK() do { const float nm_ = -mhat; const unsigned hb_ = __float_as_uint(nm_) & 0xffff0000u; const float lo_ = nm_ - __uint_as_float(hb_); mpk = (hb_ >> 16) | (cvtpk(lo_, lo_) << 16); } while (0)
 #define RESC() do { if (resc) { _Pragma("unroll") for (int d_ = 0; d_ < 2; ++d_) _Pragma("unroll") for (int r = 0; r < 16; ++r) o[d_][r] *= wsf[crow(r, hi)]; } } while (0)
     DMA_K(2, 2 * SLOTB);
     WAIT_BAR(3);
-    _Pragma("unroll") for (int d0 = 0; d0 < 4; ++d0) kload2(kf, kp0, d0);
+    _Pragma("unroll") for (int d0 = 0; d0 < 4; ++d0) kload2(kf, kp0 + (park ? PARK_K : 0), d0);
     pA0 = MFMA(kf[0], qr[0], zero16); pA1 = MFMA(kf[1], qr[0], zero16); pA0 = MFMA(kf[2], qr[1], pA0); pA1 = MFMA(kf[3], qr[1], pA1);
     pA0 = MFMA(kf[4], qr[2], pA0); pA1 = MFMA(kf[5], qr[2], pA1); pA0 = MFMA(kf[6], qr[3], pA0); pA1 = MFMA(kf[7], qr[3], pA1);
     if (NT == 1) cmask_c(pA0, pA1, qrel, hi);
     if (far0) cmask_f(pA0, pA1, qrel, hi);
-    { const float rm = rowmax(pA0, pA1); mhat = __builtin_fmaxf(rm * C2, -1.0e4f); const float nmh = -mhat;
-#pragma unroll
-      for (int r = 0; r < 16; ++r) { pA0[r] = EX(pA0[r]); pA1[r] = EX(pA1[r]); } }
+    { const float rm = rowmax(pA0, pA1); mhat = __builtin_fmaxf(rm, -1.0e4f);
+#pragma unroll
+      for (int r = 0; r < 16; ++r) { pA0[r] = __builtin_amdgcn_exp2f(pA0[r] - mhat); pA1[r] = __builtin_amdgcn_exp2f(pA1[r] - mhat); } }
+    MPK();
     WAIT_BAR(0);
     DMA_K(3, 0); DMA_V(1, SLOTB); ROT();
     _Pragma("unroll") for (int d0 = 0; d0 < 4; ++d0) kload2(kf, kp0 + sl_cur, d0);
@@ -1086,9 +1113,12 @@
 #define GAPB(MF, X, i) do { MF; X[i] = EX(X[i]); X[i + 1] = EX(X[i + 1]); X[i + 2] = EX(X[i + 2]); X[i + 3] = EX(X[i + 3]); PIN(X); SBAR(); } while (0)
 #define STEP(C0, C1, P0, P1, t, MASK, GK, GV, GL) do { SBAR(); \
     const lds_cptr vp_ = vp0 + sl_prev; \
+    const bool ron_ = ((selw >> (t)) & 1ull) != 0ull; \
+    const bf16x8 qex_ = __builtin_bit_cast(bf16x8, (u32x4){hi == 0 ? (ron_ ? mpk : 0x0000C6EAu) : 0u, 0u, 0u, 0u});     \
+    C0 = MFMA(kone, qex_, zero16); C1 = MFMA(kone, qex_, zero16); SBAR(); \
     VRD(0); SBAR(); float sacc = P0[0] + P0[1]; \
-                    GAPA(C0 = MFMA(kf[0], qr[0], zero16), P0[2], P0[3], P0[4], P0[5],     pw0[0] = PKW(P0, 0),  pw0[1] = PKW(P0, 2),  pw0); \
-    VRD(4); SBAR(); GAPA(C1 = MFMA(kf[1], qr[0], zero16), P0[6], P0[7], P0[8], P0[9],     pw0[2] = PKW(P0, 4),  pw0[3] = PKW(P0, 6),  pw0); \
+                    GAPA(C0 = MFMA(kf[0], qr[0], C0), P0[2], P0[3], P0[4], P0[5],     pw0[0] = PKW(P0, 0),  pw0[1] = PKW(P0, 2),  pw0); \
+    VRD(4); SBAR(); GAPA(C1 = MFMA(kf[1], qr[0], C1), P0[6], P0[7], P0[8], P0[9],     pw0[2] = PKW(P0, 4),  pw0[3] = PKW(P0, 6),  pw0); \
     VRD(1); SBAR(); GAPA(C0 = MFMA(kf[2], qr[1], C0),    P0[10], P0[11], P0[12], P0[13], pw1[0] = PKW(P0, 8),  pw1[1] = PKW(P0, 10), pw1); \
     VRD(5); SBAR(); GAPA(C1 = MFMA(kf[3], qr[1], C1),    P0[14], P0[15], P1[0], P1[1],   pw1[2] = PKW(P0, 12), pw1[3] = PKW(P0, 14), pw1); \
     VRD(2); SBAR(); GAPA(C0 = MFMA(kf[4], qr[2], C0),    P1[2], P1[3], P1[4], P1[5],     pw2[0] = PKW(P1, 0),  pw2[1] = PKW(P1, 2),  pw2); \
@@ -1098,11 +1128,11 @@
     l_reg += sacc; \
     if (GK) DMA_K((t) + 3, sl_cur); if (GV) DMA_V((t) + 1, sl_next); \
     if (MASK) { if ((t) == NT - 1) cmask_c(C0, C1, qrel, hi); } \
-    const bool ron_ = ((selw >> (t)) & 1ull) != 0ull; \
-    { float rm = __builtin_fmaf(rowmax(C0, C1), C2, -mhat); if (!ron_) rm = -INFINITY; resc = false; \
+    { float rm = rowmax(C0, C1); if (!ron_) rm = -INFINITY; resc = false; \
       if (__builtin_expect(__any(rm > (float)A64_THR), 0)) { const float dl = __builtin_fmaxf(rm, 0.f); mhat += dl; \
-          const float f = __builtin_amdgcn_exp2f(-dl); l_reg *= f; if (hi == 0) wsf[r32] = f; resc = true; } } \
-    const float nmh = ron_ ? -mhat : -INFINITY; SBAR(); \
+          const float f = __builtin_amdgcn_exp2f(-dl); l_reg *= f; if (hi == 0) wsf[r32] = f; resc = true; \
+          _Pragma("unroll") for (int r_ = 0; r_ < 16; ++r_) { C0[r_] -= dl; C1[r_] -= dl; } MPK(); } } \
+    SBAR(); \
     GAPB(o[0] = MFMA(PAF(0), VFR(0), o[0]), C0, 0);              GAPB(o[1] = MFMA(PAF(0), VFR(4), o[1]), C0, 4); \
     KRD(GL, 0); GAPB(o[0] = MFMA(PAF(1), VFR(1), o[0]), C0, 8);  KRD(GL, 1); GAPB(o[1] = MFMA(PAF(1), VFR(5), o[1]), C0, 12); \
     KRD(GL, 2); GAPB(o[0] = MFMA(PAF(2), VFR(2), o[0]), C1, 0);  KRD(GL, 3); GAPB(o[1] = MFMA(PAF(2), VFR(6), o[1]), C1, 4); \
@@ -1162,6 +1192,16 @@
 #undef MX3
 }
 
+__device__ __forceinline__ void rank8(unsigned ki, const unsigned (&my)[8], int (&rank)[8]) {
+    asm volatile(
+        "v_cmp_gt_u32_e64 s[36:37], %8, %9\n\t"  "v_cmp_gt_u32_e64 s[38:39], %8, %10\n\t" "v_cmp_gt_u32_e64 s[40:41], %8, %11\n\t" "v_cmp_gt_u32_e64 s[42:43], %8, %12\n\t"
+        "v_cmp_gt_u32_e64 s[44:45], %8, %13\n\t" "v_cmp_gt_u32_e64 s[46:47], %8, %14\n\t" "v_cmp_gt_u32_e64 s[48:49], %8, %15\n\t" "v_cmp_gt_u32_e64 s[50:51], %8, %16\n\t"
+        "v_addc_co_u32_e64 %0, s[36:37], 0, %0, s[36:37]\n\t" "v_addc_co_u32_e64 %1, s[38:39], 0, %1, s[38:39]\n\t" "v_addc_co_u32_e64 %2, s[40:41], 0, %2, s[40:41]\n\t" "v_addc_co_u32_e64 %3, s[42:43], 0, %3, s[42:43]\n\t"
+        "v_addc_co_u32_e64 %4, s[44:45], 0, %4, s[44:45]\n\t" "v_addc_co_u32_e64 %5, s[46:47], 0, %5, s[46:47]\n\t" "v_addc_co_u32_e64 %6, s[48:49], 0, %6, s[48:49]\n\t" "v_addc_co_u32_e64 %7, s[50:51], 0, %7, s[50:51]"
+        : "+v"(rank[0]), "+v"(rank[1]), "+v"(rank[2]), "+v"(rank[3]), "+v"(rank[4]), "+v"(rank[5]), "+v"(rank[6]), "+v"(rank[7])
+        : "v"(ki), "v"(my[0]), "v"(my[1]), "v"(my[2]), "v"(my[3]), "v"(my[4]), "v"(my[5]), "v"(my[6]), "v"(my[7])
+        : "s36", "s37", "s38", "s39", "s40", "s41", "s42", "s43", "s44", "s45", "s46", "s47", "s48", "s49", "s50", "s51");
+}
 __device__ __forceinline__ void p3_nsa_unit(const Frame& F, int l, int b, int kvh, int qb) {
     const int tid = F.tid, lane = F.lane, wave = F.wave, r32 = lane & 31, hi = lane >> 5;
     LAS unsigned char* base = F.lds + LDS_WORK;
@@ -1201,7 +1241,7 @@
             float a[8], bb[8];
 #pragma unroll
             for (int j = 0; j < 8; ++j) { const float c = j < 4 ? c0[j & 3] : c1[j & 3], s = j < 4 ? s0[j & 3] : s1[j & 3]; const float x1 = qv[d0][j], x2 = qv[d0 + 2][j];
-                a[j] = x1 * c - x2 * s; bb[j] = x2 * c + x1 * s; }
+                a[j] = (x1 * c - x2 * s) * C2LOG; bb[j] = (x2 * c + x1 * s) * C2LOG; }
             u32x4 o1, o2; o1.x = cvtpk(a[0], a[1]); o1.y = cvtpk(a[2], a[3]); o1.z = cvtpk(a[4], a[5]); o1.w = cvtpk(a[6], a[7]);
             o2.x = cvtpk(bb[0], bb[1]); o2.y = cvtpk(bb[2], bb[3]); o2.z = cvtpk(bb[4], bb[5]); o2.w = cvtpk(bb[6], bb[7]);
             qr[d0] = __builtin_bit_cast(bf16x8, o1); qr[d0 + 2] = __builtin_bit_cast(bf16x8, o2);
@@ -1211,14 +1251,10 @@
     __syncthreads();
     const int nv = (t >= 31) ? (((t - 31) >> 4) + 1) : 0;
     const int ntc = (4 * qb + 3 + 63) >> 6;
+#ifndef CMP_THR
+#define CMP_THR 8
+#endif
     float mrow = -1e30f;
-#pragma unroll 1
-    for (int tt = 0; tt < ntc; ++tt) {
-        bf16x8 kf[8]; kfrags(kf, kvr + tt * 8192, r32, hi);
-        f32x16 p0, p1; scores(p0, p1, kf, qc);
-        band_mask(p0, p1, 3, nv - 64 * tt, hi);
-        mrow = fmaxf(mrow, rowmax32(p0, p1));
-    }
     f32x16 yacc0, yacc1;
     {
         f32x16 oc0 = (f32x16){0.f}, oc1 = (f32x16){0.f};
@@ -1228,7 +1264,14 @@
         for (int tt = 0; tt < ntc; ++tt) {
             bf16x8 kf[8]; kfrags(kf, kvr + tt * 8192, r32, hi);
             f32x16 p0, p1; scores(p0, p1, kf, qc);
-            band_mask(p0, p1, 3, nv - 64 * tt, hi);
+            if (!__all(nv - 64 * tt >= 64)) band_mask(p0, p1, 3, nv - 64 * tt, hi);
+            { const float rm = rowmax32(p0, p1);
+              if (tt == 0) mrow = fmaxf(rm, -1e30f);
+              else if (__any(rm > mrow + (float)CMP_THR)) {
+                  const float dl = fmaxf(rm - mrow, 0.f), f = fexp2(-dl);
+                  mrow += dl; lsum *= f; carry *= f; oc0 = oc0 * f; oc1 = oc1 * f;
+                  for (int j = hi; j < 16 * tt; j += 2) myslab[j] *= f;
+              } }
 #pragma unroll
             for (int r = 0; r < 16; ++r) { p0[r] = fexp2(p0[r] - mrow); p1[r] = fexp2(p1[r] - mrow); lsum += p0[r] + p1[r]; }
 #pragma unroll
@@ -1251,9 +1294,12 @@
         yacc0 = oc0 * g0; yacc1 = oc1 * g0;
     }
     __syncthreads();
+    { const int tbw_ = qb >= 8 ? qb - 8 : 0;
+      at64::stream_park(kvr, F.kr() + ((size_t)b * S + tbw_ * 64) * 256 + 128 + kvh * 64, 256, F.z() + ((size_t)b * S + tbw_ * 64) * ZLD + ZVW + kvh * 64, ZLD, tid); }
+    at64::stream_head(kvr, F.kr() + (size_t)b * S * 256 + kvh * 64, 256, F.z() + (size_t)b * S * ZLD + ZVS + kvh * 64, ZLD, tid);
     {
         LAS unsigned* tkey = (LAS unsigned*)tot;
-        const int tk = tid >> 3, part = tid & 7, cur = qb;
+        const int tk = tid & 63, part = wave, cur = qb;
         unsigned my[8]; int rank[8];
 #pragma unroll
         for (int jj = 0; jj < 8; ++jj) { const int j = part * 8 + jj;
@@ -1262,19 +1308,18 @@
             my[jj] = (forced ? 0x80000000u : 0u) | ((__float_as_uint(v) >> 6) << 6) | (unsigned)(63 - j); rank[jj] = 0;
             tkey[tk * SLP + j] = my[jj]; }
         __syncthreads();
-        if (cur >= 16)
-        for (int i = 0; i <= cur; ++i) {
-            const unsigned ki = tkey[tk * SLP + i];
-#pragma unroll
-            for (int jj = 0; jj < 8; ++jj) rank[jj] += (ki > my[jj]) ? 1 : 0;
+        if (cur >= 16 && part * 8 <= cur)
+        for (int i0 = 0; i0 <= cur; i0 += 4) {
+            unsigned kq[4];
+#pragma unroll
+            for (int q = 0; q < 4; ++q) kq[q] = tkey[tk * SLP + i0 + q];
+#pragma unroll
+            for (int q = 0; q < 4; ++q) rank8(i0 + q <= cur ? kq[q] : 0u, my, rank);
         }
         unsigned bits = 0;
 #pragma unroll
         for (int jj = 0; jj < 8; ++jj) { const int j = part * 8 + jj; if (j <= cur && rank[jj] < 16) bits |= 1u << jj; }
-        unsigned lo = (part < 4) ? (bits << (8 * part)) : 0u, hh = (part >= 4) ? (bits << (8 * (part - 4))) : 0u;
-#pragma unroll
-        for (int o = 1; o < 8; o <<= 1) { lo |= __shfl_xor(lo, o); hh |= __shfl_xor(hh, o); }
-        if (part == 0) sel[tk] = ((unsigned long long)hh << 32) | lo;
+        ((LAS unsigned char*)sel)[tk * 8 + part] = (unsigned char)bits;
         __syncthreads();
     }
     selw = sel[tl];
@@ -1288,23 +1333,26 @@
 #pragma unroll 1
     for (int rp_ = 0; rp_ < (((REP_PH >> 10) & 1) ? 2 : 1); ++rp_) {
     if (hi == 0) wsf[32 + r32] = rp_ ? 0.f : g1v;
-    at64::stream(kvr, wsf, stage, qr, F.kr() + (size_t)b * S * 256 + kvh * 64, 256, F.z() + (size_t)b * S * ZLD + ZVS + kvh * 64, ZLD, qb + 1, false, selw, tl, tid);
+    at64::stream(kvr, wsf, stage, qr, F.kr() + (size_t)b * S * 256 + kvh * 64, 256, F.z() + (size_t)b * S * ZLD + ZVS + kvh * 64, ZLD, qb + 1, false, selw, tl, tid, rp_ == 0 ? 1 : 0);
     }
     {
         const int tb = qb >= 8 ? qb - 8 : 0;
 #pragma unroll 1
         for (int rp_ = 0; rp_ < (((REP_PH >> 11) & 1) ? 2 : 1); ++rp_) {
         if (hi == 0) wsf[32 + r32] = rp_ ? 0.f : g2v;
-        at64::stream(kvr, wsf, stage, qr, F.kr() + ((size_t)b * S + tb * 64) * 256 + 128 + kvh * 64, 256, F.z() + ((size_t)b * S + tb * 64) * ZLD + ZVW + kvh * 64, ZLD, qb - tb + 1, qb >= 8, ~0ull, tl, tid);
+        at64::stream(kvr, wsf, stage, qr, F.kr() + ((size_t)b * S + tb * 64) * 256 + 128 + kvh * 64, 256, F.z() + ((size_t)b * S + tb * 64) * ZLD + ZVW + kvh * 64, ZLD, qb - tb + 1, qb >= 8, ~0ull, tl, tid, rp_ == 0 ? 2 : 0);
         }
     }
     {
+        u32x4 gwv[4];
+#pragma unroll
+        for (int i = 0; i < 4; ++i) gwv[i] = *(const u32x4*)(F.z() + ((size_t)b * S + t0 + 32 * (wave & 1) + i * 8 + (lane >> 3)) * ZLD + ZGN + head * 64 + (lane & 7) * 8);
 #pragma unroll
         for (int i = 0; i < 4; ++i) {
             const int row = i * 8 + (lane >> 3), ch = lane & 7;
             const size_t tk2 = (size_t)b * S + t0 + 32 * (wave & 1) + row;
             const f32x4 y0 = *(const LAS f32x4*)(stage + row * at64::STG + ch * 8), y1 = *(const LAS f32x4*)(stage + row * at64::STG + ch * 8 + 4);
-            const u32x4 gw = *(const u32x4*)(F.z() + tk2 * ZLD + ZGN + head * 64 + ch * 8);
+            const u32x4 gw = gwv[i];
             u32x4 w;
             w.x = cvtpk(y0[0] * siluf_(bflo(gw.x)), y0[1] * siluf_(bfhi(gw.x))); w.y = cvtpk(y0[2] * siluf_(bflo(gw.y)), y0[3] * siluf_(bfhi(gw.y)));
             w.z = cvtpk(y1[0] * siluf_(bflo(gw.z)), y1[1] * siluf_(bfhi(gw.z))); w.w = cvtpk(y1[2] * siluf_(bflo(gw.w)), y1[3] * siluf_(bfhi(gw.w)));
@@ -1364,10 +1412,7 @@
 __device__ __forceinline__ void p4_outproj(const Frame& F, int l) {
     pg8::Gemm g{F.ybuf(), F.wt_out() + (size_t)l * D * D, T, D, D};
     pg8::StaticOrder So; So.init(T, D, (int)gridDim.x, F.bid);
-    if (l == DEPTH - 1 && gridDim.x == 256) { pg8::EpiOutFinal E{F.xb(), F.p.out, F.in(17), (unsigned*)(F.p.ws + WS_SSQ), (unsigned*)(F.p.ws + WS_PANEL), (unsigned*)(F.p.ws + WS_BAR) + XB_TMO};
-        pg8::gemm_phase<pg8::EpiOutFinal, pg8::StaticOrder, true, true>(F.lds + LDS_WORK, g, So, E, F.tid); }
-    else if (l == 0) { pg8::EpiOutProj<true> E{F.in(0), F.xb(), F.ssq(), F.p.ws}; pg8::gemm_phase<pg8::EpiOutProj<true>, pg8::StaticOrder, true, true>(F.lds + LDS_WORK, g, So, E, F.tid); }
-    else { pg8::EpiOutProj<false> E{nullptr, F.xb(), F.ssq(), F.p.ws}; pg8::gemm_phase<pg8::EpiOutProj<false>, pg8::StaticOrder, true, true>(F.lds + LDS_WORK, g, So, E, F.tid); }
+    pg8::EpiOutProj<false> E{nullptr, F.xb(), F.ssq(), F.p.ws}; pg8::gemm_phase<pg8::EpiOutProj<false>, pg8::StaticOrder, true, true>(F.lds + LDS_WORK, g, So, E, F.tid);
 }
 
 __device__ __forceinline__ void p5_final(const Frame& F) {
@@ -1438,38 +1483,43 @@
         G.lane = G.tid & 63; G.wave = __builtin_amdgcn_readfirstlane(G.tid >> 6);
         const Frame& F = G;
         if (ph == 0) { if (PHSEL & 1) p0_prologue(F); }
-        else if (ph == NPHASE - 1) { if ((PHSEL & 2) && gridDim.x != 256) p5_final(F); }
+        else if (ph == NPHASE - 1) { if (PHSEL & 2) p5_final(F); }
         else {
             const int l = (ph - 1) >> 2, s = (ph - 1) & 3;
             if (s == 0) { if (PHSEL & 4) p1_inproj(F, l); }
             else if (s == 1) {
-                if (l + 1 < DEPTH) prep_layer(F, l + 1);
                 const bool g256 = (gridDim.x == 256);
-                for (int r3 = 0; r3 < (g256 ? 3 : (640 + (int)gridDim.x - 1) / (int)gridDim.x); ++r3) {
-                    int kind, idx;
-                    if (g256) { if (F.bid < 64) { if (r3) break; kind = 0; idx = F.bid; } else { const int k = (F.bid - 64) + 192 * r3; kind = k < 512 ? 1 : 2; idx = k < 512 ? k : k - 512; } }
-                    else { const int k = F.bid + (int)gridDim.x * r3; if (k >= 640) break; kind = k < 64 ? 0 : (k < 576 ? 1 : 2); idx = k < 64 ? k : (k < 576 ? k - 64 : k - 576); }
-                    asm volatile("" : "+s"(G.lds));
-                    asm volatile("" : "+v"(G.tid));
-                    G.lane = G.tid & 63; G.wave = __builtin_amdgcn_readfirstlane(G.tid >> 6);
-                    if (kind == 0) { if (PHSEL & 8) p2_compress_item(F, l, idx);
-#if (REP_PH >> 5) & 1
-                        p2_compress_item(F, l, idx);
-#endif
+                if (g256 && F.bid < 64) {
+                    if (l + 1 < DEPTH) prep_layer<true>(F, l + 1);
+                    asm volatile("" : "+s"(G.lds)); asm volatile("" : "+v"(G.tid)); G.lane = G.tid & 63; G.wave = __builtin_amdgcn_readfirstlane(G.tid >> 6);
+                    if (PHSEL & 8) p2_compress_item(F, l, F.bid);
+                } else if (g256) {
+                    LruPref PF; LruConst KC;
+                    lru_consts(F, l, KC);
+                    lru_prefetch(F, PF, F.bid - 64);
+                    if (l + 1 < DEPTH) prep_layer<true>(F, l + 1);
+#pragma unroll 1
+                    for (int r3 = 0; r3 < 3; ++r3) {
+                        const int k = (F.bid - 64) + 192 * r3;
+                        asm volatile("" : "+s"(G.lds)); asm volatile("" : "+v"(G.tid)); G.lane = G.tid & 63; G.wave = __builtin_amdgcn_readfirstlane(G.tid >> 6);
+                        if (k < 512) { if (PHSEL & 16) p2_lru_item(F, l, k, PF, k + 192 < 512 ? k + 192 : k, KC); }
+                        else { if (PHSEL & 1) p2_ropek_item(F, k - 512); }
                     }
-                    else if (kind == 1) { if (PHSEL & 16) p2_lru_item(F, l, idx);
-#if (REP_PH >> 6) & 1
-                        p2_lru_item(F, l, idx);
-#endif
-                    }
-                    else { if (PHSEL & 1) p2_ropek_item(F, idx);
-#if (REP_PH >> 7) & 1
-                        p2_ropek_item(F, idx);
-#endif
+                } else {
+                    if (l + 1 < DEPTH) prep_layer<true>(F, l + 1);
+                    for (int r3 = 0; r3 < (640 + (int)gridDim.x - 1) / (int)gridDim.x; ++r3) {
+                        const int k = F.bid + (int)gridDim.x * r3; if (k >= 640) break;
+                        const int kind = k < 64 ? 0 : (k < 576 ? 1 : 2), idx = k < 64 ? k : (k < 576 ? k - 64 : k - 576);
+                        asm volatile("" : "+s"(G.lds)); asm volatile("" : "+v"(G.tid)); G.lane = G.tid & 63; G.wave = __builtin_amdgcn_readfirstlane(G.tid >> 6);
+                        if (kind == 0) p2_compress_item(F, l, idx);
+                        else if (kind == 1) { LruPref PF; LruConst KC; lru_consts(F, l, KC); lru_prefetch(F, PF, idx); p2_lru_item(F, l, idx, PF, idx, KC); }
+                        else p2_ropek_item(F, idx);
                     }
                 }
             } else if (s == 2) {
-                for (int it = F.bid; it < 256; it += gridDim.x) { if (PHSEL & 1) p3_lru_item(F, it);
+                for (int it = F.bid; it < 256; it += gridDim.x) {
+                    const int li_ = it < 64 ? ((it & 3) << 6) | (63 - 2 * (it >> 3) - ((it & 7) >> 2)) : (((it - 64) & 3) << 6) | ((it - 64) >> 2);
+                    if (PHSEL & 1) p3_lru_item(F, li_);
 #if (REP_PH >> 8) & 1
                     p3_lru_item(F, it);
 #endif
@@ -1497,7 +1547,7 @@
         }
         if (rep_ + 1 < nrep_) xcd_barrier(bar);
       }
-        if (ph + 1 < hi && !(ph + 2 == NPHASE && gridDim.x == 256)) xcd_barrier(bar);
+        if (ph + 1 < hi) xcd_barrier(bar);
     }
 }
 
```

New measurement: 1.300 ms, median of 3. -10.4%, faster.
